# Performance work log

Hardware: AMD Instinct MI355X
Metric: run time of the kernel (lower is better)

## Reference

```python
"""One inference step of a 2-layer hybrid decoder trunk with Hymba-style parallel head groups.

Per layer (post-norm, DeepNorm residual scaling, adaLN conditioning):
  shift1, scale1, gate1, shift2, scale2, gate2 = split(silu(c) @ W_ada + b_ada)
  u = x * (1 + scale1) + shift1
  one combined input projection u @ W_in whose columns are split between
    - an mLSTM head group (4 heads x 128): q, k, v, output gate, exp input gate, sigmoid forget gate,
      chunkwise-parallel matrix memory with running-max stabiliser, headwise LayerNorm, output gate
    - a native-sparse-attention head group (8 query heads x 64, 2 KV heads per branch): compressed-block,
      selected-block top-k (gathered) and sliding-window (banded) branches, each with its own K/V columns,
      mixed by per-head sigmoid gates; T5 relative-position bias (one table for all layers) on every logit
  concat(mLSTM heads, NSA heads) @ W_out ;  x = LN(alpha * x + gate1 * mix)
  u2 = x * (1 + scale2) + shift2 ;  x = LN(alpha * x + gate2 * (relu(u2 @ W_up)^2 @ W_down))

Inputs: x_prompt (BATCH, SEQ, D_MODEL), x_sample (DEC_BATCH, DEC_SEQ, D_MODEL),
  cache_cmp_kv, cache_slc_kv: (DEPTH, N_PHYS, PAGE_SIZE, 2, KV_HEADS, NSA_HD) paged raw k/v rows (index 0 = k, 1 = v),
  cache_win_kv: (DEPTH, DEC_BATCH, min(WINDOW, PAST_LEN), 2, KV_HEADS, NSA_HD),
  state_mlstm_C: (DEPTH, DEC_BATCH, ML_HEADS, ML_HD, ML_HD), state_mlstm_n: (DEPTH, DEC_BATCH, ML_HEADS, ML_HD),
  state_mlstm_m: (DEPTH, DEC_BATCH, ML_HEADS), page_table: (DEC_BATCH, PAST_LEN // PAGE_SIZE) int32,
  c_prompt: (BATCH, D_MODEL), c_sample: (DEC_BATCH, D_MODEL), then the weights.
Returns (y_prompt (BATCH, SEQ, D_MODEL), y_sample (DEC_BATCH, DEC_SEQ, D_MODEL),
  cmp_rows_prompt (DEPTH, BATCH, SEQ, 2, KV_HEADS, NSA_HD), cmp_rows_sample (DEPTH, DEC_BATCH, DEC_SEQ, 2, KV_HEADS, NSA_HD),
  slc_rows_prompt, slc_rows_sample (same shapes as the cmp rows),
  win_prompt (DEPTH, BATCH, min(WINDOW, SEQ), 2, KV_HEADS, NSA_HD), win_sample (DEPTH, DEC_BATCH, min(WINDOW, PAST_LEN), 2, KV_HEADS, NSA_HD),
  C_prompt (DEPTH, BATCH, ML_HEADS, ML_HD, ML_HD), C_sample (DEPTH, DEC_BATCH, ML_HEADS, ML_HD, ML_HD),
  n_prompt (DEPTH, BATCH, ML_HEADS, ML_HD), n_sample (DEPTH, DEC_BATCH, ML_HEADS, ML_HD),
  m_prompt (DEPTH, BATCH, ML_HEADS), m_sample (DEPTH, DEC_BATCH, ML_HEADS)).
"""
import math
import jax, jax.numpy as jnp
from jax import lax
import numpy as np

D_MODEL = 1024
BATCH = 2
SEQ = 8192
DEPTH = 2
DEC_BATCH = 128
DEC_SEQ = 4
PAST_LEN = 2048
PAGE_SIZE = 128

MIX_W = D_MODEL
ML_W = MIX_W // 2
ML_HEADS = 4
ML_HD = ML_W // ML_HEADS
ML_CHUNK = 64
NSA_W = MIX_W - ML_W
NSA_HEADS = 8
NSA_HD = NSA_W // NSA_HEADS
KV_HEADS = 2
Q_PER_KV = NSA_HEADS // KV_HEADS
KV_W = KV_HEADS * NSA_HD
CMP_BLOCK = 32
CMP_STRIDE = 16
CMP_HIDDEN = 256
SEL_BLOCK = 64
N_SELECT = 16
WINDOW = 512
Q_BLOCK = 128
NUM_BUCKETS = 32
REL_MAX_DIST = 128
D_FF = 4 * D_MODEL
ALPHA = (2 * DEPTH) ** 0.25
BETA = (8 * DEPTH) ** -0.25
LN_EPS = 1e-5
NEG = -1e30
FORCE = 1e9
IN_SIZES = (ML_W, ML_W, ML_W, ML_W, ML_HEADS, ML_HEADS, NSA_W, KV_W, KV_W, KV_W, KV_W, KV_W, KV_W, 3 * NSA_HEADS)
N_IN = sum(IN_SIZES)


def layer_norm(x, g, b):
    xf = x.astype(jnp.float32)
    mu = xf.mean(-1, keepdims=True)
    var = jnp.square(xf - mu).mean(-1, keepdims=True)
    return ((xf - mu) * lax.rsqrt(var + LN_EPS) * g + b).astype(x.dtype)


def head_norm(h, g):
    mu = h.mean(-1, keepdims=True)
    var = jnp.square(h - mu).mean(-1, keepdims=True)
    return (h - mu) * lax.rsqrt(var + LN_EPS) * g.reshape(ML_HEADS, ML_HD).astype(jnp.float32)


def rel_bucket(dist):
    n = jnp.maximum(dist, 0)
    max_exact = NUM_BUCKETS // 2
    nf = jnp.maximum(n, 1).astype(jnp.float32)
    large = max_exact + (jnp.log(nf / max_exact) / math.log(REL_MAX_DIST / max_exact)
                         * (NUM_BUCKETS - max_exact)).astype(jnp.int32)
    large = jnp.minimum(large, NUM_BUCKETS - 1)
    return jnp.where(n < max_exact, n, large)


def masked_softmax(s, mask):
    return jax.nn.softmax(jnp.where(mask, s, NEG), axis=-1) * mask


def mlstm_chunk(carry, inputs):
    C, n, m0 = carry
    q, k, v, ig, lf = inputs
    T = q.shape[1]
    F = jnp.cumsum(lf, axis=1)
    m = F + jnp.maximum(m0[:, None], lax.cummax(ig - F, axis=1))
    causal = (jnp.arange(T)[:, None] >= jnp.arange(T)[None, :])[None, :, :, None]
    log_d = F[:, :, None] - F[:, None, :] + ig[:, None, :] - m[:, :, None]
    dmat = jnp.exp(jnp.where(causal, log_d, NEG))
    w = jnp.einsum('bthd,bshd->btsh', q, k) * dmat
    decay = jnp.exp(F + m0[:, None] - m)
    num = jnp.einsum('btsh,bshd->bthd', w, v) + jnp.einsum('bthk,bhkv->bthv', q, C) * decay[..., None]
    den = w.sum(axis=2) + jnp.einsum('bthk,bhk->bth', q, n) * decay
    h = num / jnp.maximum(jnp.abs(den), jnp.exp(-m))[..., None]
    m_end = m[:, -1]
    f_end = F[:, -1]
    w_end = jnp.exp(f_end[:, None] - F + ig - m_end[:, None])
    carry_decay = jnp.exp(f_end + m0 - m_end)
    C_new = carry_decay[..., None, None] * C + jnp.einsum('bth,bthk,bthv->bhkv', w_end, k, v)
    n_new = carry_decay[..., None] * n + jnp.einsum('bth,bthk->bhk', w_end, k)
    return (C_new, n_new, m_end), h


def mlstm_prompt(q, k, v, ig, lf):
    B, S = q.shape[0], q.shape[1]
    nc = S // ML_CHUNK
    chunks = tuple(a.reshape(B, nc, ML_CHUNK, *a.shape[2:]).swapaxes(0, 1) for a in (q, k, v, ig, lf))
    carry0 = (jnp.zeros((B, ML_HEADS, ML_HD, ML_HD), jnp.float32),
              jnp.zeros((B, ML_HEADS, ML_HD), jnp.float32),
              jnp.zeros((B, ML_HEADS), jnp.float32))
    carry, h = lax.scan(mlstm_chunk, carry0, chunks)
    return h.swapaxes(0, 1).reshape(B, S, ML_HEADS, ML_HD), carry


def mlstm_sample(q, k, v, ig, lf, C, n, m):
    carry = (C.astype(jnp.float32), n.astype(jnp.float32), m.astype(jnp.float32))
    carry, h = mlstm_chunk(carry, (q, k, v, ig, lf))
    return h, carry


def compress_kv(kv, pe, w1, w2):
    L = kv.shape[1]
    n_cmp = (L - CMP_BLOCK) // CMP_STRIDE + 1
    idx = (jnp.arange(n_cmp) * CMP_STRIDE)[:, None] + jnp.arange(CMP_BLOCK)[None, :]
    blocks = kv[:, idx] + pe.transpose(1, 0, 2)[:, :, None, :]
    w1r = w1.reshape(2, CMP_BLOCK, NSA_HD, CMP_HIDDEN)
    hid = jax.nn.gelu(jnp.einsum('bncsgd,scdh->bnsgh', blocks, w1r))
    return jnp.einsum('bnsgh,shd->bnsgd', hid, w2)


def nsa_attend(q, qpos, kc, vc, ks, vs, kw, vw, wpos, gates, rel_bias):
    B, T = q.shape[0], q.shape[1]
    scale = NSA_HD ** -0.5
    tbl = rel_bias.reshape(NUM_BUCKETS, KV_HEADS, Q_PER_KV)
    n_cmp = kc.shape[1]
    c_start = jnp.arange(n_cmp) * CMP_STRIDE
    dist_c = qpos[:, None] - (c_start + CMP_BLOCK - 1)[None, :]
    bias_c = tbl[rel_bucket(dist_c)].transpose(0, 2, 3, 1)[None]
    s_c = jnp.einsum('btgrd,bngd->btgrn', q, kc).astype(jnp.float32) * scale + bias_c
    p_c = masked_softmax(s_c, (dist_c >= 0)[None, :, None, None, :])
    o_c = jnp.einsum('btgrn,bngd->btgrd', p_c.astype(vc.dtype), vc)
    n_sel = ks.shape[1] // SEL_BLOCK
    s_start = jnp.arange(n_sel) * SEL_BLOCK
    cover = ((c_start[:, None] < s_start[None, :] + SEL_BLOCK)
             & (c_start[:, None] + CMP_BLOCK > s_start[None, :])).astype(jnp.float32)
    imp = jnp.einsum('btgrn,nj->btgj', p_c, cover)
    cur = qpos // SEL_BLOCK
    jb = jnp.arange(n_sel)
    forced = (jb[None] == 0) | (jb[None] == cur[:, None]) | (jb[None] == cur[:, None] - 1)
    future = s_start[None, :] > qpos[:, None]
    score = jnp.where(forced[None, :, None, :], FORCE, jnp.where(future[None, :, None, :], -FORCE, imp))
    n_top = min(N_SELECT, n_sel)
    _, top = lax.top_k(score, n_top)
    pos = (top[..., None] * SEL_BLOCK + jnp.arange(SEL_BLOCK)).reshape(B, T, KV_HEADS, n_top * SEL_BLOCK)
    bi = jnp.arange(B)[:, None, None, None]
    gi = jnp.arange(KV_HEADS)[None, None, :, None]
    k_sel = ks[bi, pos, gi]
    v_sel = vs[bi, pos, gi]
    dist_s = qpos[None, :, None, None] - pos
    bias_s = tbl.transpose(1, 0, 2)[gi, rel_bucket(dist_s)]
    s_s = jnp.einsum('btgrd,btgkd->btgrk', q, k_sel).astype(jnp.float32) * scale + jnp.swapaxes(bias_s, -1, -2)
    p_s = masked_softmax(s_s, (dist_s >= 0)[:, :, :, None, :])
    o_s = jnp.einsum('btgrk,btgkd->btgrd', p_s.astype(v_sel.dtype), v_sel)
    dist_w = qpos[:, None] - wpos[None, :]
    valid_w = ((dist_w >= 0) & (dist_w < WINDOW) & (wpos[None, :] >= 0))[None, :, None, None, :]
    bias_w = tbl[rel_bucket(dist_w)].transpose(0, 2, 3, 1)[None]
    s_w = jnp.einsum('btgrd,bwgd->btgrw', q, kw).astype(jnp.float32) * scale + bias_w
    p_w = masked_softmax(s_w, valid_w)
    o_w = jnp.einsum('btgrw,bwgd->btgrd', p_w.astype(vw.dtype), vw)
    return gates[..., 0:1] * o_c + gates[..., 1:2] * o_s + gates[..., 2:3] * o_w


def nsa_prompt(q, kv_c, kv_s, kv_w, gates, pe, w1, w2, rel_bias):
    B, S = q.shape[0], q.shape[1]
    ckv = compress_kv(kv_c, pe, w1, w2)
    kwp = jnp.pad(kv_w, ((0, 0), (WINDOW, 0), (0, 0), (0, 0), (0, 0)))

    def query_block(blk):
        t0 = blk * Q_BLOCK
        qpos = t0 + jnp.arange(Q_BLOCK)
        kw = lax.dynamic_slice_in_dim(kwp, t0, WINDOW + Q_BLOCK, axis=1)
        wpos = t0 - WINDOW + jnp.arange(WINDOW + Q_BLOCK)
        return nsa_attend(lax.dynamic_slice_in_dim(q, t0, Q_BLOCK, axis=1), qpos,
                          ckv[:, :, 0], ckv[:, :, 1], kv_s[:, :, 0], kv_s[:, :, 1],
                          kw[:, :, 0], kw[:, :, 1], wpos,
                          lax.dynamic_slice_in_dim(gates, t0, Q_BLOCK, axis=1), rel_bias)

    o = lax.map(query_block, jnp.arange(S // Q_BLOCK))
    o = jnp.moveaxis(o, 0, 1).reshape(B, S, KV_HEADS, Q_PER_KV, NSA_HD)
    win = min(WINDOW, S)
    return o, (kv_c, kv_s, kv_w[:, S - win:])


def gather_pages(pool, page_table):
    rows = pool[page_table]
    return rows.reshape(page_table.shape[0], page_table.shape[1] * PAGE_SIZE, *pool.shape[2:])


def nsa_sample(q, kv_c, kv_s, kv_w, gates, pool_c, pool_s, win_buf, page_table, pe, w1, w2, rel_bias):
    T = q.shape[1]
    past = page_table.shape[1] * PAGE_SIZE
    full_c = jnp.concatenate([gather_pages(pool_c, page_table), kv_c], axis=1)
    ckv = compress_kv(full_c, pe, w1, w2)
    full_s = jnp.concatenate([gather_pages(pool_s, page_table), kv_s], axis=1)
    pad = -full_s.shape[1] % SEL_BLOCK
    full_s = jnp.pad(full_s, ((0, 0), (0, pad), (0, 0), (0, 0), (0, 0)))
    kw_all = jnp.concatenate([win_buf, kv_w], axis=1)
    wb = win_buf.shape[1]
    wpos = past - wb + jnp.arange(wb + T)
    qpos = past + jnp.arange(T)
    o = nsa_attend(q, qpos, ckv[:, :, 0], ckv[:, :, 1], full_s[:, :, 0], full_s[:, :, 1],
                   kw_all[:, :, 0], kw_all[:, :, 1], wpos, gates, rel_bias)
    return o, (kv_c, kv_s, kw_all[:, -wb:])


def trunk_layer(x, c, w_ada, b_ada, w_in, b_gate, ml_norm_g, w_out, ln_g, ln_b, w_up, w_down, mlstm_fn, nsa_fn):
    B, T = x.shape[0], x.shape[1]
    f32 = jnp.float32
    sh1, sc1, g1, sh2, sc2, g2 = jnp.split((jax.nn.silu(c) @ w_ada + b_ada)[:, None, :], 6, axis=-1)
    u = x * (1 + sc1) + sh1
    split_idx = np.cumsum(IN_SIZES)[:-1].tolist()
    mq, mk, mv, mo, mi, mf, nq, ck, cv, sk, sv, wk, wv, ng = jnp.split(u @ w_in, split_idx, axis=-1)
    heads = (B, T, ML_HEADS, ML_HD)
    q = mq.reshape(heads).astype(f32)
    k = mk.reshape(heads).astype(f32) * ML_HD ** -0.5
    v = mv.reshape(heads).astype(f32)
    ig = (mi + b_gate[:ML_HEADS]).astype(f32)
    lf = jax.nn.log_sigmoid((mf + b_gate[ML_HEADS:]).astype(f32))
    h_ml, ml_state = mlstm_fn(q, k, v, ig, lf)

    def kv_pair(a, b):
        return jnp.stack([a.reshape(B, T, KV_HEADS, NSA_HD), b.reshape(B, T, KV_HEADS, NSA_HD)], axis=2)

    nsa_q = nq.reshape(B, T, KV_HEADS, Q_PER_KV, NSA_HD)
    gates = jax.nn.sigmoid(ng).reshape(B, T, KV_HEADS, Q_PER_KV, 3)
    o_nsa, nsa_state = nsa_fn(nsa_q, kv_pair(ck, cv), kv_pair(sk, sv), kv_pair(wk, wv), gates)
    h_ml = (head_norm(h_ml, ml_norm_g) * jax.nn.sigmoid(mo.reshape(heads).astype(f32))).reshape(B, T, ML_W)
    mixed = jnp.concatenate([h_ml.astype(x.dtype), o_nsa.reshape(B, T, NSA_W).astype(x.dtype)], axis=-1) @ w_out
    x = layer_norm(ALPHA * x + g1 * mixed, ln_g[0], ln_b[0])
    u2 = x * (1 + sc2) + sh2
    ff = jnp.square(jax.nn.relu(u2 @ w_up)) @ w_down
    x = layer_norm(ALPHA * x + g2 * ff, ln_g[1], ln_b[1])
    return x, ml_state, nsa_state


def setup_inputs(seed: int = 0) -> dict:
    key = jax.random.key(seed)
    k = jax.random.split(key, 28)
    nrm = jax.random.normal
    f32 = jnp.float32
    D = D_MODEL
    n_pages = PAST_LEN // PAGE_SIZE
    n_used = DEC_BATCH * n_pages
    n_phys = (5 * n_used + 3) // 4
    win_len = min(WINDOW, PAST_LEN)
    page_table = jax.random.permutation(k[8], n_phys)[:n_used].reshape(DEC_BATCH, n_pages).astype(jnp.int32)
    gate_off = jnp.concatenate([jnp.zeros((2 * D,), f32), jnp.ones((D,), f32),
                                jnp.zeros((2 * D,), f32), jnp.ones((D,), f32)])
    forget_bias = jnp.linspace(3.0, 6.0, ML_HEADS, dtype=f32)
    return {
        'x_prompt': nrm(k[0], (BATCH, SEQ, D), f32),
        'x_sample': nrm(k[1], (DEC_BATCH, DEC_SEQ, D), f32),
        'cache_cmp_kv': nrm(k[2], (DEPTH, n_phys, PAGE_SIZE, 2, KV_HEADS, NSA_HD), f32),
        'cache_slc_kv': nrm(k[3], (DEPTH, n_phys, PAGE_SIZE, 2, KV_HEADS, NSA_HD), f32),
        'cache_win_kv': nrm(k[4], (DEPTH, DEC_BATCH, win_len, 2, KV_HEADS, NSA_HD), f32),
        'state_mlstm_C': 0.3 * nrm(k[5], (DEPTH, DEC_BATCH, ML_HEADS, ML_HD, ML_HD), f32),
        'state_mlstm_n': 0.3 * nrm(k[6], (DEPTH, DEC_BATCH, ML_HEADS, ML_HD), f32),
        'state_mlstm_m': jax.random.uniform(k[7], (DEPTH, DEC_BATCH, ML_HEADS), f32, 0.0, 3.0),
        'page_table': page_table,
        'c_prompt': nrm(k[9], (BATCH, D), f32),
        'c_sample': nrm(k[10], (DEC_BATCH, D), f32),
        'w_ada': 0.2 * D ** -0.5 * nrm(k[11], (DEPTH, D, 6 * D), f32),
        'b_ada': gate_off + 0.02 * nrm(k[12], (DEPTH, 6 * D), f32),
        'w_in': D ** -0.5 * nrm(k[13], (DEPTH, D, N_IN), f32),
        'b_gate': jnp.concatenate([0.1 * nrm(k[14], (DEPTH, ML_HEADS), f32),
                                   forget_bias + 0.1 * nrm(k[15], (DEPTH, ML_HEADS), f32)], axis=1),
        'ml_norm_g': 1.0 + 0.02 * nrm(k[16], (DEPTH, ML_W), f32),
        'cmp_pe': 0.1 * nrm(k[17], (DEPTH, 2, CMP_BLOCK, NSA_HD), f32),
        'cmp_w1': (CMP_BLOCK * NSA_HD) ** -0.5 * nrm(k[18], (DEPTH, 2, CMP_BLOCK * NSA_HD, CMP_HIDDEN), f32),
        'cmp_w2': CMP_HIDDEN ** -0.5 * nrm(k[19], (DEPTH, 2, CMP_HIDDEN, NSA_HD), f32),
        'rel_bias': 0.2 * nrm(k[20], (NUM_BUCKETS, NSA_HEADS), f32),
        'w_out': BETA * MIX_W ** -0.5 * nrm(k[21], (DEPTH, MIX_W, D), f32),
        'ln_g': 1.0 + 0.02 * nrm(k[22], (DEPTH, 2, D), f32),
        'ln_b': 0.02 * nrm(k[23], (DEPTH, 2, D), f32),
        'w_up': D ** -0.5 * nrm(k[24], (DEPTH, D, D_FF), f32),
        'w_down': BETA * D_FF ** -0.5 * nrm(k[25], (DEPTH, D_FF, D), f32),
    }


def reference(x_prompt, x_sample, cache_cmp_kv, cache_slc_kv, cache_win_kv, state_mlstm_C, state_mlstm_n,
              state_mlstm_m, page_table, c_prompt, c_sample, w_ada, b_ada, w_in, b_gate, ml_norm_g, cmp_pe,
              cmp_w1, cmp_w2, rel_bias, w_out, ln_g, ln_b, w_up, w_down):
    xp, xs = x_prompt, x_sample
    cmp_p, cmp_s, slc_p, slc_s, win_p, win_s = [], [], [], [], [], []
    C_p, C_s, n_p, n_s, m_p, m_s = [], [], [], [], [], []
    for l in range(DEPTH):
        lw = (w_ada[l], b_ada[l], w_in[l], b_gate[l], ml_norm_g[l], w_out[l], ln_g[l], ln_b[l], w_up[l], w_down[l])
        cmp_l = (cmp_pe[l], cmp_w1[l], cmp_w2[l])
        xp, mlp_state, nsp_state = trunk_layer(
            xp, c_prompt, *lw, mlstm_prompt,
            lambda *a: nsa_prompt(*a, *cmp_l, rel_bias))
        ml_s = lambda *a: mlstm_sample(*a, state_mlstm_C[l], state_mlstm_n[l], state_mlstm_m[l])
        nsa_s = lambda *a: nsa_sample(*a, cache_cmp_kv[l], cache_slc_kv[l], cache_win_kv[l], page_table,
                                      *cmp_l, rel_bias)
        xs, mls_state, nss_state = trunk_layer(xs, c_sample, *lw, ml_s, nsa_s)
        cmp_p.append(nsp_state[0]); slc_p.append(nsp_state[1]); win_p.append(nsp_state[2])
        cmp_s.append(nss_state[0]); slc_s.append(nss_state[1]); win_s.append(nss_state[2])
        C_p.append(mlp_state[0]); n_p.append(mlp_state[1]); m_p.append(mlp_state[2])
        C_s.append(mls_state[0]); n_s.append(mls_state[1]); m_s.append(mls_state[2])
    return (xp, xs,
            jnp.stack(cmp_p), jnp.stack(cmp_s),
            jnp.stack(slc_p), jnp.stack(slc_s),
            jnp.stack(win_p), jnp.stack(win_s),
            jnp.stack(C_p), jnp.stack(C_s),
            jnp.stack(n_p), jnp.stack(n_s),
            jnp.stack(m_p), jnp.stack(m_s))
```

## Files before the change

kernel.hip:

```cpp
#include <hip/hip_runtime.h>
#include <cstdio>
#include <cstdint>
namespace pg8 {
#define PG8_LAS __attribute__((address_space(3)))
typedef unsigned short bf16_t;
typedef short bf16x8 __attribute__((ext_vector_type(8)));
typedef float f32x4 __attribute__((ext_vector_type(4)));
typedef unsigned u32x4 __attribute__((ext_vector_type(4)));
constexpr int BM = 256, BK = 64, HALF = 128, HTB = HALF * BK * 2  , STAGE_BYTES = 8 * HTB, NXCD = 8, WGM = 8;

__host__ __device__ __forceinline__ int lds_byte(int r, int c) { const int st = (r >> 4) * 2 + (c >> 5), rr = r & 15, cc = c & 31, ob = rr * 64 + cc * 2; return st * 1024 + (ob ^ (((ob >> 9) & 1) << 5)); }
__host__ __device__ __forceinline__ void stage_rc(int b, int& R, int& C) { const int st = b / 1024, sb = b % 1024, swz = sb ^ (((sb >> 9) & 1) << 5); R = (st >> 1) * 16 + swz / 64; C = (st & 1) * 32 + (swz % 64) / 2; }
__host__ __device__ __forceinline__ int perm32(int rho) { const int n = rho >> 4, i = rho & 15; return 8 * (i >> 2) + 4 * n + (i & 3); }

struct Unit { int pm, pn; };
struct Gemm { const bf16_t* A; const bf16_t* Bt; int K, lda, ldb; };

struct StaticOrder {
    int nM, nN, nwg, G, c;
    __host__ __device__ void init(int M, int N, int G_, int c_) { nM = M / BM; nN = N / BM; nwg = nM * nN; G = G_; c = c_; }
    __host__ __device__ bool next(int i, Unit& u) const {
        const long L = (long)i * G + c; if (L >= nwg) return false;
        int wgid = (int)L; { const int q = nwg / NXCD, r = nwg % NXCD, xcd = wgid % NXCD, off = wgid / NXCD; wgid = (xcd < r ? xcd * (q + 1) : r * (q + 1) + (xcd - r) * q) + off; }
        const int nig = WGM * nN, gid = wgid / nig, fm = gid * WGM, gsz = (nM - fm) < WGM ? (nM - fm) : WGM;
        u.pm = fm + ((wgid % nig) % gsz); u.pn = (wgid % nig) / gsz; return true;
    }
    __device__ __forceinline__ void a_ready(const Unit&) const {}
    __device__ __forceinline__ void done(const Unit&) const {}
};

template <class Epi, class Sched, bool ALIGN_EPI = false, bool SP2 = false>
__device__ __forceinline__ void gemm_phase(PG8_LAS unsigned char* lds, const Gemm g, const Sched& S, const Epi& E, const int tid) {
    const int wid = __builtin_amdgcn_readfirstlane(tid >> 6), lane = tid & 63, wr = wid >> 2, wc = wid & 3, fr = lane & 15, fq = lane >> 4;
    const int K = g.K, nt = K / BK;
    unsigned voffA[2], voffB[2];
#pragma unroll
    for (int i = 0; i < 2; ++i) { int R, C; stage_rc(tid * 16 + i * 8192, R, C); const int Rb = Epi::PERM ? ((R & ~31) + perm32(R & 31)) : R;
        voffA[i] = (unsigned)(R * g.lda + C) * 2u; voffB[i] = (unsigned)(Rb * g.ldb + C) * 2u; }
    const size_t kstep = (size_t)(BK * 2);
    const size_t hstepA = (size_t)HALF * g.lda * 2, hstepB = (size_t)HALF * g.ldb * 2;
    const size_t tstepA = 2 * hstepA, tstepB = 2 * hstepB;
    const unsigned ldsw = (unsigned)wid * 1024u;
    const int aoff = lds_byte(wr * 64 + fr, fq * 8), boff = lds_byte(wc * 32 + fr, fq * 8);
#define PG8_SA(b, h) (((b) * 2 + (h)) * HTB)
#define PG8_SB(b, h) ((4 + (b) * 2 + (h)) * HTB)
#define PG8_STAGE(bufoff, gbase, voff) do { _Pragma("unroll") for (int _i = 0; _i < 2; ++_i) \
        __builtin_amdgcn_global_load_lds((const unsigned*)((const char*)(gbase) + (voff)[_i]), (PG8_LAS unsigned*)(lds + (bufoff) + ldsw + _i * 8192), 16, 0, 0); } while (0)
#define PG8_LDA(dst, b, h) do { _Pragma("unroll") for (int m = 0; m < 4; ++m) _Pragma("unroll") for (int k = 0; k < 2; ++k) dst[m][k] = *(const PG8_LAS bf16x8*)(lds + PG8_SA(b, h) + aoff + m * 2048 + k * 1024); } while (0)
#define PG8_LDB(dst, b, h) do { _Pragma("unroll") for (int n = 0; n < 2; ++n) _Pragma("unroll") for (int k = 0; k < 2; ++k) dst[n][k] = *(const PG8_LAS bf16x8*)(lds + PG8_SB(b, h) + boff + n * 2048 + k * 1024); } while (0)
#define PG8_MMA(ai, bj, At, Bt) do { __builtin_amdgcn_s_setprio(1); _Pragma("unroll") for (int m = 0; m < 4; ++m) _Pragma("unroll") for (int n = 0; n < 2; ++n) _Pragma("unroll") for (int k = 0; k < 2; ++k) \
        acc[ai][bj][m][n] = __builtin_amdgcn_mfma_f32_16x16x32_bf16(Bt[n][k], At[m][k], acc[ai][bj][m][n], 0, 0, 0); __builtin_amdgcn_s_setprio(0); } while (0)
#define PG8_WAIT_V(n) asm volatile("s_waitcnt vmcnt(" #n ")" ::: "memory")
#define PG8_WAIT_L(n) asm volatile("s_waitcnt lgkmcnt(" #n ")" ::: "memory")
#define PG8_BAR __builtin_amdgcn_s_barrier()
#define PG8_SCHED __builtin_amdgcn_sched_barrier(0)
    Unit cur, nxt; int ui = 0;
    if (!S.next(0, cur)) return;
    f32x4 acc[2][2][4][2];
#pragma unroll
    for (int a = 0; a < 2; ++a)
#pragma unroll
        for (int b = 0; b < 2; ++b)
#pragma unroll
            for (int m = 0; m < 4; ++m)
#pragma unroll
                for (int n = 0; n < 2; ++n) acc[a][b][m][n] = (f32x4){0.f, 0.f, 0.f, 0.f};
    bf16x8 At[4][2], B0[2][2], B1[2][2];
    const char* cA = (const char*)g.A + (size_t)cur.pm * tstepA; const char* cB = (const char*)g.Bt + (size_t)cur.pn * tstepB;
    S.a_ready(cur);
    if constexpr (SP2) {
        PG8_STAGE(PG8_SB(0, 0), cB, voffB); PG8_STAGE(PG8_SB(0, 1), cB + hstepB, voffB); PG8_STAGE(PG8_SA(0, 0), cA, voffA); PG8_STAGE(PG8_SA(0, 1), cA + hstepA, voffA);
        if (wr == 1) PG8_BAR;
        PG8_WAIT_V(2); PG8_BAR;
        PG8_STAGE(PG8_SB(1, 0), cB + kstep, voffB); PG8_STAGE(PG8_SA(1, 0), cA + kstep, voffA); PG8_STAGE(PG8_SB(1, 1), cB + hstepB + kstep, voffB);
        PG8_WAIT_V(6); PG8_BAR;
    } else {
        PG8_STAGE(PG8_SB(0, 0), cB, voffB); PG8_STAGE(PG8_SA(0, 0), cA, voffA); PG8_STAGE(PG8_SB(0, 1), cB + hstepB, voffB); PG8_STAGE(PG8_SA(0, 1), cA + hstepA, voffA);
        if (wr == 1) PG8_BAR;
        PG8_WAIT_V(4); PG8_BAR;
        PG8_STAGE(PG8_SB(1, 0), cB + kstep, voffB); PG8_STAGE(PG8_SA(1, 0), cA + kstep, voffA); PG8_STAGE(PG8_SB(1, 1), cB + hstepB + kstep, voffB);
        PG8_WAIT_V(6); PG8_BAR;
    }
    for (;;) {
        const bool has_next = S.next(ui + 1, nxt);
        const char* nA = has_next ? (const char*)g.A + (size_t)nxt.pm * tstepA : cA; const char* nB = has_next ? (const char*)g.Bt + (size_t)nxt.pn * tstepB : cB;
        for (int t = 0; t < nt; t += 2) {
            const bool last = (t == nt - 2);
            const char* a1 = cA + (size_t)(t + 1) * kstep;
            const char* a2 = last ? nA : cA + (size_t)(t + 2) * kstep; const char* b2 = last ? nB : cB + (size_t)(t + 2) * kstep;
            const char* a3 = a2 + kstep; const char* b3 = b2 + kstep;
            if (last && has_next) S.a_ready(nxt);
            if constexpr (SP2) {
            PG8_LDB(B0, 0, 0); PG8_LDB(B1, 0, 1); PG8_SCHED; PG8_LDA(At, 0, 0); PG8_STAGE(PG8_SA(1, 1), a1 + hstepA, voffA);
            PG8_WAIT_V(8); PG8_WAIT_L(0); PG8_BAR; PG8_MMA(0, 0, At, B0); PG8_MMA(0, 1, At, B1); PG8_BAR; PG8_SCHED;
            PG8_LDA(At, 0, 1); PG8_STAGE(PG8_SB(0, 0), b2, voffB); PG8_STAGE(PG8_SB(0, 1), b2 + hstepB, voffB); PG8_STAGE(PG8_SA(0, 0), a2, voffA);
            PG8_WAIT_V(8); PG8_WAIT_L(0); PG8_BAR; PG8_MMA(1, 0, At, B0); PG8_MMA(1, 1, At, B1); PG8_BAR; PG8_SCHED;
            PG8_LDB(B0, 1, 0); PG8_LDB(B1, 1, 1); PG8_SCHED; PG8_LDA(At, 1, 0); PG8_STAGE(PG8_SA(0, 1), a2 + hstepA, voffA);
            PG8_WAIT_V(8); PG8_WAIT_L(0); PG8_BAR; PG8_MMA(0, 0, At, B0); PG8_MMA(0, 1, At, B1); PG8_BAR; PG8_SCHED;
            PG8_LDA(At, 1, 1); PG8_STAGE(PG8_SB(1, 0), b3, voffB); PG8_STAGE(PG8_SB(1, 1), b3 + hstepB, voffB); PG8_STAGE(PG8_SA(1, 0), a3, voffA);
            PG8_WAIT_V(8); PG8_WAIT_L(0); PG8_BAR; PG8_MMA(1, 0, At, B0); PG8_MMA(1, 1, At, B1); PG8_BAR; PG8_SCHED;
            } else {
            PG8_LDB(B0, 0, 0); PG8_SCHED; PG8_LDA(At, 0, 0); PG8_STAGE(PG8_SA(1, 1), a1 + hstepA, voffA);
            PG8_WAIT_L(8); PG8_BAR; PG8_WAIT_L(0); PG8_MMA(0, 0, At, B0); PG8_BAR; PG8_SCHED;
            PG8_LDB(B1, 0, 1); PG8_STAGE(PG8_SB(0, 0), b2, voffB);
            PG8_BAR; PG8_WAIT_L(0); PG8_MMA(0, 1, At, B1); PG8_BAR;
            PG8_LDA(At, 0, 1); PG8_STAGE(PG8_SA(0, 0), a2, voffA);
            PG8_BAR; PG8_WAIT_L(0); PG8_MMA(1, 0, At, B0); PG8_BAR; PG8_SCHED;
            PG8_STAGE(PG8_SB(0, 1), b2 + hstepB, voffB);
            PG8_WAIT_V(6); PG8_BAR; PG8_MMA(1, 1, At, B1); PG8_BAR;
            PG8_LDB(B0, 1, 0); PG8_SCHED; PG8_LDA(At, 1, 0); PG8_STAGE(PG8_SA(0, 1), a2 + hstepA, voffA);
            PG8_WAIT_L(8); PG8_BAR; PG8_WAIT_L(0); PG8_MMA(0, 0, At, B0); PG8_BAR; PG8_SCHED;
            PG8_LDB(B1, 1, 1); PG8_STAGE(PG8_SB(1, 0), b3, voffB);
            PG8_BAR; PG8_WAIT_L(0); PG8_MMA(0, 1, At, B1); PG8_BAR;
            PG8_LDA(At, 1, 1); PG8_STAGE(PG8_SA(1, 0), a3, voffA);
            PG8_BAR; PG8_WAIT_L(0); PG8_MMA(1, 0, At, B0); PG8_BAR; PG8_SCHED;
            PG8_STAGE(PG8_SB(1, 1), b3 + hstepB, voffB);
            PG8_WAIT_V(6); PG8_BAR; PG8_MMA(1, 1, At, B1); PG8_BAR;
            }
        }
        if constexpr (ALIGN_EPI) { if (wr == 0) PG8_BAR; }
        if constexpr (!Epi::AFTER_DRAIN) { E(acc, cur, wr, wc, fr, fq); S.done(cur); }
        if (!has_next) break;
#pragma unroll
        for (int a = 0; a < 2; ++a)
#pragma unroll
            for (int b = 0; b < 2; ++b)
#pragma unroll
                for (int m = 0; m < 4; ++m)
#pragma unroll
                    for (int n = 0; n < 2; ++n) acc[a][b][m][n] = (f32x4){0.f, 0.f, 0.f, 0.f};
        cur = nxt; cA = nA; cB = nB; ++ui;
        if constexpr (ALIGN_EPI) { if (wr == 1) PG8_BAR; }
    }
    PG8_WAIT_V(0);
    if constexpr (!ALIGN_EPI) { if (wr == 0) PG8_BAR; }
    PG8_BAR;
    if constexpr (Epi::AFTER_DRAIN) { E.fused(acc, cur, wr, wc, fr, fq, lds, wid, lane); S.done(cur); }
#undef PG8_SA
#undef PG8_SB
#undef PG8_STAGE
#undef PG8_LDA
#undef PG8_LDB
#undef PG8_MMA
#undef PG8_WAIT_V
#undef PG8_WAIT_L
#undef PG8_BAR
#undef PG8_SCHED
}
}

constexpr int D = 1024, BATCH = 2, SEQ = 8192, DEPTH = 2, DB = 128, DS = 4, PAST = 2048, PAGE = 128, NPG = 16, NPHYS = 2560;
constexpr int MP = BATCH * SEQ, MS = DB * DS, M = MP + MS;
constexpr int NINP = 3584, FF = 4096, NCOND = BATCH + DB;
constexpr int NH = 4, HD = 128;
constexpr int LCH = 256, NCH = SEQ / LCH, NUNIT = BATCH * NH * NCH;
constexpr int NCB = 17408;
constexpr int XCP = NCB * 16;
constexpr float ALPHA = 1.4142135623730951f;
constexpr float LN_EPS = 1e-5f;
constexpr size_t O_YP = 0, O_YS = O_YP + (size_t)MP * D, O_CMPP = O_YS + (size_t)MS * D, O_CMPS = O_CMPP + (size_t)DEPTH * MP * 256, O_SLCP = O_CMPS + (size_t)DEPTH * MS * 256,
                 O_SLCS = O_SLCP + (size_t)DEPTH * MP * 256, O_WINP = O_SLCS + (size_t)DEPTH * MS * 256, O_WINS = O_WINP + (size_t)DEPTH * BATCH * 512 * 256,
                 O_CP = O_WINS + (size_t)DEPTH * DB * 512 * 256, O_CS = O_CP + (size_t)DEPTH * BATCH * NH * HD * HD, O_NP = O_CS + (size_t)DEPTH * DB * NH * HD * HD,
                 O_NS = O_NP + (size_t)DEPTH * BATCH * NH * HD, O_MP = O_NS + (size_t)DEPTH * DB * NH * HD, O_MS = O_MP + (size_t)DEPTH * BATCH * NH, O_END = O_MS + (size_t)DEPTH * DB * NH;

constexpr size_t al1m(size_t x) { return (x + 0xFFFFFull) & ~(size_t)0xFFFFFull; }
constexpr size_t WS_CTL = 0, CTL_ZERO_BYTES = 1u << 20;
constexpr size_t WS_WIN  = CTL_ZERO_BYTES;
constexpr size_t WS_WOUT = WS_WIN  + al1m((size_t)DEPTH * NINP * D * 2);
constexpr size_t WS_WUP  = WS_WOUT + al1m((size_t)DEPTH * D * D * 2);
constexpr size_t WS_WDN  = WS_WUP  + al1m((size_t)DEPTH * FF * D * 2);
constexpr size_t WS_W1   = WS_WDN  + al1m((size_t)DEPTH * D * FF * 2);
constexpr size_t WS_ADA  = WS_W1   + al1m((size_t)DEPTH * 2 * 256 * 2048 * 2);
constexpr size_t WS_B1   = WS_ADA  + al1m((size_t)DEPTH * NCOND * 6144 * 4);
constexpr size_t WS_BT   = WS_B1   + al1m(4096);
constexpr size_t WS_X    = WS_BT   + al1m(8 * 132 * 4);
constexpr size_t WS_Z    = WS_X    + al1m((size_t)M * D * 4);
constexpr size_t WS_U    = WS_Z    + al1m((size_t)M * D * 4);
constexpr size_t WS_QKVO = WS_U    + al1m((size_t)M * D * 2);
constexpr size_t WS_NQ   = WS_QKVO + al1m((size_t)M * 2048 * 2);
constexpr size_t WS_GATE = WS_NQ   + al1m((size_t)M * 512 * 2);
constexpr size_t WS_KVR  = WS_GATE + al1m((size_t)M * 32 * 4);
constexpr size_t WS_XC   = WS_KVR  + al1m((size_t)3 * M * 256 * 4);
constexpr size_t WS_HID  = WS_XC   + al1m((size_t)DEPTH * 4 * XCP * 64 * 2 + 4096);
constexpr size_t WS_CKV  = WS_HID  + al1m((size_t)DEPTH * 4 * NCB * 256 * 2);
constexpr size_t WS_KS   = WS_CKV  + al1m((size_t)DEPTH * 4 * NCB * 64 * 4);
constexpr size_t WS_VTS  = WS_KS   + al1m((size_t)DEPTH * 2 * (MP + DB * 2112) * 64 * 2 + 65536);
constexpr size_t WS_KW   = WS_VTS  + al1m((size_t)DEPTH * 2 * (MP + DB * 2112) * 64 * 2 + 65536);
constexpr size_t WS_VTW  = WS_KW   + al1m((size_t)DEPTH * 2 * (MP + DB * 528 + 64) * 64 * 2 + 65536);
constexpr size_t WS_KC   = WS_VTW  + al1m((size_t)DEPTH * 2 * (MP + DB * 528 + 64) * 64 * 2 + 65536);
constexpr size_t WS_VCT  = WS_KC   + al1m((size_t)DEPTH * 2 * NCB * 64 * 2 + 65536);
constexpr size_t WS_W2T  = WS_VCT  + al1m((size_t)DEPTH * 2 * NCB * 64 * 2 + 65536);
constexpr size_t WS_MIX  = WS_W2T  + al1m(65536);
constexpr size_t WS_H    = WS_MIX  + al1m((size_t)M * D * 2);
constexpr size_t WS_DCT  = WS_H    + al1m((size_t)M * FF * 2);
constexpr size_t WS_DN   = WS_DCT  + al1m((size_t)NUNIT * HD * HD * 4);
constexpr size_t WS_CHS  = WS_DN   + al1m((size_t)NUNIT * HD * 4);
constexpr size_t WS_CTP  = WS_CHS  + al1m((size_t)NUNIT * 4 * 4);
constexpr size_t WS_NPV  = WS_CTP  + al1m((size_t)NUNIT * HD * HD * 2);
constexpr size_t WS_WSC  = WS_NPV  + al1m((size_t)NUNIT * HD * 4);
constexpr size_t WS_HRAW = WS_WSC  + al1m((size_t)NUNIT * LCH * LCH * 4);
constexpr size_t WS_END  = WS_HRAW + al1m((size_t)NUNIT * LCH * HD * 4);

constexpr int CW_BAR = 4096;

constexpr int RING_BYTES = 131072, LDSCTL_OFF = RING_BYTES, MISC_OFF = LDSCTL_OFF + 320, LDS_BYTES = 147456;
constexpr int NWAVES = 8, NTHR = NWAVES * 64;

#define GAS __attribute__((address_space(1)))
#define LAS __attribute__((address_space(3)))
typedef unsigned short bf16;
typedef unsigned v4u __attribute__((ext_vector_type(4)));
typedef unsigned v2u __attribute__((ext_vector_type(2)));
typedef float f32x4 __attribute__((ext_vector_type(4)));
typedef float f32x2 __attribute__((ext_vector_type(2)));

__device__ __forceinline__ unsigned f2bf(float f) { unsigned u = __builtin_bit_cast(unsigned, f); return (u + 0x7fffu + ((u >> 16) & 1u)) >> 16; }
__device__ __forceinline__ unsigned pk2(float lo, float hi) { return f2bf(lo) | (f2bf(hi) << 16); }
__device__ __forceinline__ float bflo(unsigned u) { return __builtin_bit_cast(float, u << 16); }
__device__ __forceinline__ float bfhi(unsigned u) { return __builtin_bit_cast(float, u & 0xffff0000u); }
__device__ __forceinline__ float bf2f(bf16 h) { return __builtin_bit_cast(float, (unsigned)h << 16); }
__device__ __forceinline__ float sigmoidf_(float x) { return 1.f / (1.f + __expf(-x)); }
__device__ __forceinline__ float wave_sum(float v) {
#pragma unroll
    for (int o = 1; o < 64; o <<= 1) v += __shfl_xor(v, o);
    return v;
}
__device__ __forceinline__ float wave_max(float v) {
#pragma unroll
    for (int o = 1; o < 64; o <<= 1) v = fmaxf(v, __shfl_xor(v, o));
    return v;
}

#define XB_TMO      128
#define XB_XCNT(j)  (256  + 64 * (j))
#define XB_XSUB(j)  (1280 + 64 * (j))
#define XB_XGEN(j)  (2304 + 64 * (j))
#define XB_TOP      3328
#define XB_TOPGEN   3392
#define XCD_BAR_WORDS 3456
#define XB_SPIN_CAP (1u << 18)

__device__ __forceinline__ unsigned xb_ld(unsigned* p)              { return __hip_atomic_load(p, __ATOMIC_RELAXED, __HIP_MEMORY_SCOPE_AGENT); }
__device__ __forceinline__ unsigned xb_add(unsigned* p, unsigned v) { return __hip_atomic_fetch_add(p, v, __ATOMIC_RELAXED, __HIP_MEMORY_SCOPE_AGENT); }
__device__ __forceinline__ unsigned xb_xcc_id() { return (unsigned)__builtin_amdgcn_s_getreg((3 << 11) | 20) & 0xFu; }
#define XB_SPIN(cond, bar) do { unsigned _sp = 0; while (cond) { __builtin_amdgcn_s_sleep(1); \
    if ((++_sp & 255u) == 0u) { if (xb_ld(&(bar)[XB_TMO])) break; if (_sp > XB_SPIN_CAP) { atomicAdd(&(bar)[XB_TMO], 1u); break; } } } } while (0)

struct XcdBarrier {
    unsigned* bar; unsigned x;
    volatile LAS unsigned* st;
};

__device__ __forceinline__ XcdBarrier xcd_barrier_post(unsigned* bar, volatile LAS unsigned* st) {
    XcdBarrier b; b.bar = bar; b.x = xb_xcc_id(); b.st = st;
    if (threadIdx.x == 0) (void)xb_add(&bar[XB_XCNT(b.x)], 1u);
    return b;
}
__device__ __forceinline__ void xcd_barrier_complete(unsigned* bar, unsigned x, unsigned& nloc, unsigned& nx) {
    const unsigned G = gridDim.x * gridDim.y * gridDim.z;
    unsigned sum, cnt, mine, sp = 0u;
    for (;;) {
        sum = 0u; cnt = 0u; mine = 0u;
#pragma unroll
        for (unsigned j = 0; j < 16; ++j) { const unsigned c = xb_ld(&bar[XB_XCNT(j)]); sum += c; cnt += (c > 0u) ? 1u : 0u; mine = (j == x) ? c : mine; }
        if (sum == G) break;
        __builtin_amdgcn_s_sleep(1);
        if ((++sp & 255u) == 0u) { if (xb_ld(&bar[XB_TMO])) break; if (sp > XB_SPIN_CAP) { atomicAdd(&bar[XB_TMO], 1u); break; } }
    }
    nloc = mine > 0u ? mine : 1u; nx = cnt > 0u ? cnt : 1u;
}

__device__ __forceinline__ void xcd_barrier(const XcdBarrier& b) {
    asm volatile("s_waitcnt vmcnt(0)" ::: "memory");
    __syncthreads();
    if (threadIdx.x == 0) {
        unsigned* bar = b.bar;
        __builtin_amdgcn_s_waitcnt(0);
        unsigned nloc = b.st[0], nx = b.st[1];
        if (nloc == 0u) { xcd_barrier_complete(bar, b.x, nloc, nx); b.st[0] = nloc; b.st[1] = nx; }
        const unsigned old = xb_add(&bar[XB_XSUB(b.x)], 1u);
        const unsigned gen = old / nloc;
        if (old + 1u == (gen + 1u) * nloc) {
            __builtin_amdgcn_fence(__ATOMIC_RELEASE, "agent");
            asm volatile("s_waitcnt vmcnt(0)" ::: "memory");
            const unsigned og = xb_add(&bar[XB_TOP], 1u);
            const unsigned tg = og / nx;
            if (og + 1u == (tg + 1u) * nx) xb_add(&bar[XB_TOPGEN], 1u);
            else XB_SPIN(xb_ld(&bar[XB_TOPGEN]) == tg, bar);
            __builtin_amdgcn_fence(__ATOMIC_ACQUIRE, "agent");
            xb_add(&bar[XB_XGEN(b.x)], 1u);
            asm volatile("s_waitcnt vmcnt(0)" ::: "memory");
        } else {
            XB_SPIN(xb_ld(&bar[XB_XGEN(b.x)]) == gen, bar);
            __builtin_amdgcn_fence(__ATOMIC_ACQUIRE, "agent");
            asm volatile("s_waitcnt vmcnt(0)" ::: "memory");
        }
    }
    __syncthreads();
}

struct Args {
    const float* x_prompt; const float* x_sample; const float* cache_cmp; const float* cache_slc; const float* cache_win;
    const float* st_C; const float* st_n; const float* st_m; const int* page_table; const float* c_prompt; const float* c_sample;
    const float* w_ada; const float* b_ada; const float* w_in; const float* b_gate; const float* ml_norm_g; const float* cmp_pe;
    const float* cmp_w1; const float* cmp_w2; const float* rel_bias; const float* w_out; const float* ln_g; const float* ln_b;
    const float* w_up; const float* w_down;
    float* out; unsigned char* ws; int ph_lo, ph_hi;
};
static_assert(sizeof(Args) == 27 * 8 + 8, "Args has no padding");
typedef const __attribute__((address_space(4))) Args CArgs;

__device__ __forceinline__ int cond_of_row(int r) { return r < MP ? (r >> 13) : BATCH + ((r - MP) >> 2); }

struct EpiInProj {
    static constexpr bool PERM = true, AFTER_DRAIN = false;
    bf16* QKVO; bf16* NQ; float* GATE; float* KVR; bf16* XC; float* out; int l;
    __device__ __forceinline__ void operator()(const f32x4 (&acc)[2][2][4][2], const pg8::Unit& u, int wr, int wc, int fr, int fq) const {
        const int row0 = u.pm * 256 + wr * 64 + fr, pn = u.pn, col8 = wc * 32 + 8 * fq;
#pragma unroll
        for (int ai = 0; ai < 2; ++ai)
#pragma unroll
            for (int m = 0; m < 4; ++m) {
                const int r = row0 + ai * 128 + m * 16;
#pragma unroll
                for (int bj = 0; bj < 2; ++bj) {
                    const f32x4 v0 = acc[ai][bj][m][0], v1 = acc[ai][bj][m][1];
                    const int cc = bj * 128 + col8;
                    if (pn < 10) {
                        v4u w; w.x = pk2(v0[0], v0[1]); w.y = pk2(v0[2], v0[3]); w.z = pk2(v1[0], v1[1]); w.w = pk2(v1[2], v1[3]);
                        if (pn < 8) *(v4u*)(QKVO + (size_t)r * 2048 + pn * 256 + cc) = w;
                        else        *(v4u*)(NQ + (size_t)r * 512 + (pn - 8) * 256 + cc) = w;
                    } else if (pn < 13) {
                        const int kind = pn - 10;
                        float* kr = KVR + ((size_t)kind * M + r) * 256 + cc;
                        *(f32x4*)kr = v0; *(f32x4*)(kr + 4) = v1;
                        float* o = nullptr;
                        if (r < MP) {
                            if (kind < 2) o = out + (kind == 0 ? O_CMPP : O_SLCP) + ((size_t)l * MP + r) * 256 + cc;
                            else { const int t = r & (SEQ - 1); if (t >= SEQ - 512) o = out + O_WINP + (((size_t)l * BATCH + (r >> 13)) * 512 + (t - (SEQ - 512))) * 256 + cc; }
                        } else {
                            const int rs = r - MP;
                            if (kind < 2) o = out + (kind == 0 ? O_CMPS : O_SLCS) + ((size_t)l * MS + rs) * 256 + cc;
                            else o = out + O_WINS + (((size_t)l * DB + (rs >> 2)) * 512 + 508 + (rs & 3)) * 256 + cc;
                        }
                        if (o) { *(f32x4*)o = v0; *(f32x4*)(o + 4) = v1; }
                        if (kind == 0 && r < MP) {
                            v4u w; w.x = pk2(v0[0], v0[1]); w.y = pk2(v0[2], v0[3]); w.z = pk2(v1[0], v1[1]); w.w = pk2(v1[2], v1[3]);
                            *(v4u*)(XC + ((size_t)(bj * 2 + (wc >> 1)) * XCP + r) * 64 + (wc & 1) * 32 + 8 * fq) = w;
                        }
                    } else {
                        if (bj == 0 && wc == 0) { float* gp = GATE + (size_t)r * 32 + 8 * fq; *(f32x4*)gp = v0; *(f32x4*)(gp + 4) = v1; }
                    }
                }
            }
    }
};

struct EpiResid {
    static constexpr bool PERM = true, AFTER_DRAIN = false;
    const float* xa; const float* xb; const float* gate; float* Z;
    __device__ __forceinline__ void operator()(const f32x4 (&acc)[2][2][4][2], const pg8::Unit& u, int wr, int wc, int fr, int fq) const {
        const int row0 = u.pm * 256 + wr * 64 + fr, col0 = u.pn * 256 + wc * 32 + 8 * fq;
#pragma unroll
        for (int ai = 0; ai < 2; ++ai)
#pragma unroll
            for (int m = 0; m < 4; ++m) {
                const int r = row0 + ai * 128 + m * 16;
                const float* xr = (r < MP ? xa + (size_t)r * D : xb + (size_t)(r - MP) * D) + col0;
                const float* gr = gate + (size_t)cond_of_row(r) * 6144 + col0;
                float* zr = Z + (size_t)r * D + col0;
#pragma unroll
                for (int bj = 0; bj < 2; ++bj) {
                    const f32x4 x0 = *(const f32x4*)(xr + bj * 128), x1 = *(const f32x4*)(xr + bj * 128 + 4);
                    const f32x4 g0 = *(const f32x4*)(gr + bj * 128), g1 = *(const f32x4*)(gr + bj * 128 + 4);
                    *(f32x4*)(zr + bj * 128) = x0 * ALPHA + g0 * acc[ai][bj][m][0];
                    *(f32x4*)(zr + bj * 128 + 4) = x1 * ALPHA + g1 * acc[ai][bj][m][1];
                }
            }
    }
};

struct EpiRelu2 {
    static constexpr bool PERM = true, AFTER_DRAIN = false;
    bf16* H;
    __device__ __forceinline__ void operator()(const f32x4 (&acc)[2][2][4][2], const pg8::Unit& u, int wr, int wc, int fr, int fq) const {
        const int row0 = u.pm * 256 + wr * 64 + fr, col0 = u.pn * 256 + wc * 32 + 8 * fq;
#pragma unroll
        for (int ai = 0; ai < 2; ++ai)
#pragma unroll
            for (int m = 0; m < 4; ++m) {
                bf16* hr = H + (size_t)(row0 + ai * 128 + m * 16) * FF + col0;
#pragma unroll
                for (int bj = 0; bj < 2; ++bj) {
                    f32x4 a = acc[ai][bj][m][0], b = acc[ai][bj][m][1];
#pragma unroll
                    for (int i = 0; i < 4; ++i) { a[i] = fmaxf(a[i], 0.f); a[i] *= a[i]; b[i] = fmaxf(b[i], 0.f); b[i] *= b[i]; }
                    v4u w; w.x = pk2(a[0], a[1]); w.y = pk2(a[2], a[3]); w.z = pk2(b[0], b[1]); w.w = pk2(b[2], b[3]);
                    *(v4u*)(hr + bj * 128) = w;
                }
            }
    }
};

__device__ __forceinline__ float gelu_tanh(float x) {
    const float y = 0.7978845608028654f * (x + 0.044715f * x * x * x);
    const float t = 1.f - 2.f / (__expf(2.f * y) + 1.f);
    return 0.5f * x * (1.f + t);
}
struct EpiCmpHid {
    static constexpr bool PERM = true, AFTER_DRAIN = false;
    bf16* HID; const float* B1;
    __device__ __forceinline__ void operator()(const f32x4 (&acc)[2][2][4][2], const pg8::Unit& u, int wr, int wc, int fr, int fq) const {
        const int row0 = u.pm * 256 + wr * 64 + fr, col0 = wc * 32 + 8 * fq;
        const float* bp = B1 + u.pn * 256 + col0;
        f32x4 bv[2][2];
#pragma unroll
        for (int bj = 0; bj < 2; ++bj) { bv[bj][0] = *(const f32x4*)(bp + bj * 128); bv[bj][1] = *(const f32x4*)(bp + bj * 128 + 4); }
#pragma unroll
        for (int ai = 0; ai < 2; ++ai)
#pragma unroll
            for (int m = 0; m < 4; ++m) {
                bf16* hr = HID + (size_t)(row0 + ai * 128 + m * 16) * 256 + col0;
#pragma unroll
                for (int bj = 0; bj < 2; ++bj) {
                    f32x4 a = acc[ai][bj][m][0] + bv[bj][0], b = acc[ai][bj][m][1] + bv[bj][1];
#pragma unroll
                    for (int i = 0; i < 4; ++i) { a[i] = gelu_tanh(a[i]); b[i] = gelu_tanh(b[i]); }
                    v4u w; w.x = pk2(a[0], a[1]); w.y = pk2(a[2], a[3]); w.z = pk2(b[0], b[1]); w.w = pk2(b[2], b[3]);
                    *(v4u*)(hr + bj * 128) = w;
                }
            }
    }
};

struct CmpOrder {
    int G, c, l0, nl, t0, ntile;
    __device__ __forceinline__ bool next(int i, pg8::Unit& u) const {
        const int L = i * G + c; if (L >= nl * 4 * ntile) return false;
        const int blk = L / ntile, tile = L % ntile, l = l0 + (blk >> 2), sg = blk & 3;
        u.pm = (l * 4 + sg) * 68 + t0 + tile; u.pn = l * 2 + (sg >> 1); return true;
    }
    __device__ __forceinline__ void a_ready(const pg8::Unit&) const {}
    __device__ __forceinline__ void done(const pg8::Unit&) const {}
};

typedef short sg_bf16x8 __attribute__((ext_vector_type(8)));
template <class Epi>
__device__ __forceinline__ void small_gemm(const bf16* A, size_t strideA, int lda, const bf16* Bt, size_t strideB, int ldb, int K, int nbatch, int Mrows, int N, const Epi& E, LAS unsigned char* lds, int tid) {
    const int lane = tid & 63, wave = tid >> 6, fr = lane & 15, fq = lane >> 4;
    const int ntn = N / 64, ntm = Mrows / 32, ntask = nbatch * ntm * ntn, kw = K / 8;
    LAS f32x4* red = (LAS f32x4*)lds;
    for (int task = blockIdx.x; task < ntask; task += gridDim.x) {
        const int batch = task / (ntm * ntn), tr = task % (ntm * ntn), tm = tr / ntn, tn = tr % ntn;
        const bf16* ap = A + (size_t)batch * strideA + (size_t)(tm * 32 + fr) * lda + wave * kw + 8 * fq;
        const bf16* bp = Bt + (size_t)E.bsel(batch) * strideB + (size_t)(tn * 64 + fr) * ldb + wave * kw + 8 * fq;
        f32x4 acc[2][4];
#pragma unroll
        for (int i = 0; i < 2; ++i)
#pragma unroll
            for (int j = 0; j < 4; ++j) acc[i][j] = (f32x4){0.f, 0.f, 0.f, 0.f};
#pragma unroll 4
        for (int k = 0; k < kw; k += 32) {
            sg_bf16x8 af[2], bf[4];
#pragma unroll
            for (int i = 0; i < 2; ++i) af[i] = *(const sg_bf16x8*)(ap + (size_t)i * 16 * lda + k);
#pragma unroll
            for (int j = 0; j < 4; ++j) bf[j] = *(const sg_bf16x8*)(bp + (size_t)j * 16 * ldb + k);
#pragma unroll
            for (int i = 0; i < 2; ++i)
#pragma unroll
                for (int j = 0; j < 4; ++j) acc[i][j] = __builtin_amdgcn_mfma_f32_16x16x32_bf16(bf[j], af[i], acc[i][j], 0, 0, 0);
        }
        __syncthreads();
#pragma unroll
        for (int i = 0; i < 2; ++i)
#pragma unroll
            for (int j = 0; j < 4; ++j) red[(wave * 8 + i * 4 + j) * 64 + lane] = acc[i][j];
        __syncthreads();
        f32x4 sum = red[wave * 64 + lane];
#pragma unroll
        for (int w = 1; w < 8; ++w) sum = sum + red[(w * 8 + wave) * 64 + lane];
        E(batch, tm * 32 + (wave >> 2) * 16 + fr, tn * 64 + (wave & 3) * 16 + 4 * fq, sum);
    }
}
struct SgResid {
    const float* xb; const float* gate; float* Z;
    __device__ __forceinline__ int bsel(int) const { return 0; }
    __device__ __forceinline__ void operator()(int, int rl, int c, const f32x4& acc) const {
        const int r = MP + rl;
        const f32x4 x = *(const f32x4*)(xb + (size_t)rl * D + c), gg = *(const f32x4*)(gate + (size_t)cond_of_row(r) * 6144 + c);
        *(f32x4*)(Z + (size_t)r * D + c) = x * ALPHA + gg * acc;
    }
};
struct SgRelu2 {
    bf16* H;
    __device__ __forceinline__ int bsel(int) const { return 0; }
    __device__ __forceinline__ void operator()(int, int rl, int c, const f32x4& acc) const {
        f32x4 a = acc;
#pragma unroll
        for (int i = 0; i < 4; ++i) { a[i] = fmaxf(a[i], 0.f); a[i] *= a[i]; }
        v2u w; w.x = pk2(a[0], a[1]); w.y = pk2(a[2], a[3]);
        *(v2u*)(H + (size_t)(MP + rl) * FF + c) = w;
    }
};
struct SgCmpHid {
    bf16* HIDl; const float* B1l;
    __device__ __forceinline__ int bsel(int img) const { return img >> 1; }
    __device__ __forceinline__ void operator()(int img, int R, int c, const f32x4& acc) const {
        const f32x4 bb = *(const f32x4*)(B1l + (img >> 1) * 256 + c);
        f32x4 a = acc + bb;
#pragma unroll
        for (int i = 0; i < 4; ++i) a[i] = gelu_tanh(a[i]);
        v2u w; w.x = pk2(a[0], a[1]); w.y = pk2(a[2], a[3]);
        *(v2u*)(HIDl + ((size_t)img * NCB + R) * 256 + c) = w;
    }
};

#define LDS_WAIT() asm volatile("s_waitcnt lgkmcnt(0)" ::: "memory")
#define VM_WAIT() asm volatile("s_waitcnt vmcnt(0)" ::: "memory")

template <class CM>
__device__ __forceinline__ void transpose_item(const float* W, int ldw, int K, bf16* WT, LAS float* scr, int item, int nblk, int lane, const CM& cm) {
    const int kb = item / nblk, nb = item % nblk, k0 = 64 * kb, n0 = 32 * nb;
    const int sc = cm.col(n0 + (lane & 31)); const float scl = cm.scl(n0 + (lane & 31));
#pragma unroll 8
    for (int i = 0; i < 32; ++i) { const int kk = 2 * i + (lane >> 5); scr[kk * 33 + (lane & 31)] = sc >= 0 ? W[(size_t)(k0 + kk) * ldw + sc] * scl : 0.f; }
    LDS_WAIT();
    const int c = lane & 7;
#pragma unroll
    for (int j = 0; j < 4; ++j) { const int n = (lane >> 3) + 8 * j; const LAS float* s = scr + (8 * c) * 33 + n;
        v4u o; o.x = pk2(s[0 * 33], s[1 * 33]); o.y = pk2(s[2 * 33], s[3 * 33]); o.z = pk2(s[4 * 33], s[5 * 33]); o.w = pk2(s[6 * 33], s[7 * 33]);
        *(v4u*)(WT + (size_t)(n0 + n) * K + k0 + 8 * c) = o; }
    LDS_WAIT();
}
struct CmId { __device__ __forceinline__ int col(int n) const { return n; } __device__ __forceinline__ float scl(int) const { return 1.f; } };
struct CmIn {
    __device__ __forceinline__ int col(int n) const { return n < 2048 ? n : (n < 3328 ? n + 8 : (n < 3336 ? n - 1280 : (n < 3360 ? n : -1))); }
    __device__ __forceinline__ float scl(int n) const { return (n >= 512 && n < 1024) ? 0.08838834764831845f : ((n >= 2048 && n < 2560) ? 0.18033688011112042f : 1.f); }
};

__device__ __forceinline__ int rel_bucket_dev(int n) {
    if (n < 16) return n;
    const float nf = (float)n;
    int large = 16 + (int)(__logf(nf / 16.f) / 2.0794415416798357f * 16.f);
    return large < 31 ? large : 31;
}

__device__ __forceinline__ void phase_p0a(CArgs& A, LAS unsigned char* lds, int gw, int NGW, int lane, int wave) {
    unsigned char* ws = A.ws;
    LAS float* scr = (LAS float*)(lds + wave * 16384);
    constexpr int I_IN = 16 * 112, I_OUT = 16 * 32, I_UP = 16 * 128, I_DN = 64 * 32, I_W1 = 32 * 8;
    constexpr int I_L = I_IN + I_OUT + I_UP + I_DN + 2 * I_W1;
    for (int it = gw; it < DEPTH * I_L; it += NGW) {
        const int l = it / I_L; int r = it % I_L;
        if (r < I_IN) { transpose_item(A.w_in + (size_t)l * D * 3360, 3360, D, (bf16*)(ws + WS_WIN) + (size_t)l * NINP * D, scr, r, 112, lane, CmIn{}); continue; } r -= I_IN;
        if (r < I_OUT) { transpose_item(A.w_out + (size_t)l * D * D, D, D, (bf16*)(ws + WS_WOUT) + (size_t)l * D * D, scr, r, 32, lane, CmId{}); continue; } r -= I_OUT;
        if (r < I_UP) { transpose_item(A.w_up + (size_t)l * D * FF, FF, D, (bf16*)(ws + WS_WUP) + (size_t)l * FF * D, scr, r, 128, lane, CmId{}); continue; } r -= I_UP;
        if (r < I_DN) { transpose_item(A.w_down + (size_t)l * FF * D, D, FF, (bf16*)(ws + WS_WDN) + (size_t)l * D * FF, scr, r, 32, lane, CmId{}); continue; } r -= I_DN;
        const int s = r / I_W1; r %= I_W1;
        transpose_item(A.cmp_w1 + (size_t)(l * 2 + s) * 2048 * 256, 256, 2048, (bf16*)(ws + WS_W1) + (size_t)(l * 2 + s) * 256 * 2048, scr, r, 8, lane, CmId{});
    }
    for (int it = gw; it < DEPTH * DB * NPG * 2; it += NGW) {
        const int half = it & 1, pg = (it >> 1) & 15, seq = (it >> 5) & 127, l = it >> 12;
        const int phys = A.page_table[seq * NPG + pg];
        const float* src = A.cache_cmp + (((size_t)l * NPHYS + phys) * PAGE + half * 64) * 256 + 4 * lane;
        const int cc = 4 * lane, s = cc >> 7, g = (cc >> 6) & 1, d = cc & 63;
        bf16* dst = (bf16*)(ws + WS_XC) + ((size_t)((l * 2 + s) * 2 + g) * XCP + MP + seq * PAST + pg * PAGE + half * 64) * 64 + d;
#pragma unroll 16
        for (int sl = 0; sl < 64; ++sl) { const f32x4 v = *(const f32x4*)(src + (size_t)sl * 256); v2u w; w.x = pk2(v[0], v[1]); w.y = pk2(v[2], v[3]); *(v2u*)(dst + (size_t)sl * 64) = w; }
    }
    for (int it = gw; it < DEPTH * DB * 8; it += NGW) {
        const int ch = it & 7, ls = it >> 3;
        const float* src = A.cache_win + ((size_t)ls * 512 + 4 + ch * 64) * 256 + 4 * lane;
        float* dst = A.out + O_WINS + ((size_t)ls * 512 + ch * 64) * 256 + 4 * lane;
        const int n = ch == 7 ? 60 : 64;
#pragma unroll 12
        for (int i = 0; i < n; ++i) *(f32x4*)(dst + (size_t)i * 256) = *(const f32x4*)(src + (size_t)i * 256);
    }
    for (int it = gw; it < 8; it += NGW) {
        float* BT = (float*)(ws + WS_BT) + it * 132;
        for (int dd = lane; dd < 132; dd += 64) BT[dd] = dd <= 128 ? A.rel_bias[rel_bucket_dev(dd) * 8 + it] * 1.4426950408889634f : -INFINITY;
    }
    for (int it = gw; it < DEPTH * 2 * 4 * 16; it += NGW) {
        const int kp = it & 15, hq = (it >> 4) & 3, ls = it >> 6, h = hq * 64 + lane;
        const float* pe = A.cmp_pe + (size_t)ls * 2048 + kp * 128; const float* w1 = A.cmp_w1 + ((size_t)ls * 2048 + kp * 128) * 256 + h;
        float acc = 0.f;
#pragma unroll 16
        for (int k = 0; k < 128; ++k) acc += pe[k] * w1[(size_t)k * 256];
        ((float*)(ws + WS_B1))[2048 + (ls * 16 + kp) * 256 + h] = acc;
    }
    for (int it = gw; it < DEPTH * 2 * 64; it += NGW) {
        const int d = it & 63, ls = it >> 6;
        for (int h = lane; h < 256; h += 64) ((bf16*)(ws + WS_W2T))[((size_t)ls * 64 + d) * 256 + h] = (bf16)f2bf(A.cmp_w2[((size_t)ls * 256 + h) * 64 + d]);
    }
}

__device__ __forceinline__ void b1_reduce(CArgs& A, int tid) {
    for (int i = blockIdx.x * NTHR + tid; i < DEPTH * 2 * 256; i += gridDim.x * NTHR) { const float* p = (const float*)(A.ws + WS_B1) + 2048 + (i >> 8) * 16 * 256 + (i & 255);
        float acc = 0.f;
#pragma unroll
        for (int kp = 0; kp < 16; ++kp) acc += p[kp * 256];
        ((float*)(A.ws + WS_B1))[i] = acc; }
}
__device__ __forceinline__ void phase_ada(CArgs& A, LAS unsigned char* lds, int tid) {
    LAS float* a = (LAS float*)lds;
    for (int task = blockIdx.x; task < DEPTH * 12 * 10; task += gridDim.x) {
        const int rb = task % 10, cb = (task / 10) % 12, l = task / 120;
        __syncthreads();
        for (int i = tid; i < 13 * 1024; i += NTHR) { const int row = rb * 13 + i / 1024, k = i & 1023;
            const float c = row < BATCH ? A.c_prompt[row * D + k] : A.c_sample[(row - BATCH) * D + k]; a[i] = c / (1.f + __expf(-c)); }
        __syncthreads();
        const int j = cb * 512 + tid;
        const float* w = A.w_ada + (size_t)l * D * 6144 + j;
        float acc[13];
#pragma unroll
        for (int r = 0; r < 13; ++r) acc[r] = 0.f;
        for (int k = 0; k < D; k += 4) { const float w0 = w[(size_t)k * 6144], w1 = w[(size_t)(k + 1) * 6144], w2 = w[(size_t)(k + 2) * 6144], w3 = w[(size_t)(k + 3) * 6144];
#pragma unroll
            for (int r = 0; r < 13; ++r) { const f32x4 a4 = *(const LAS f32x4*)(a + r * 1024 + k); acc[r] += (a4[0] * w0 + a4[1] * w1) + (a4[2] * w2 + a4[3] * w3); } }
        const float bb = A.b_ada[l * 6144 + j];
        float* o = (float*)(A.ws + WS_ADA) + ((size_t)l * NCOND + rb * 13) * 6144 + j;
#pragma unroll
        for (int r = 0; r < 13; ++r) o[(size_t)r * 6144] = acc[r] + bb;
    }
}

__device__ __forceinline__ void mod_row(const float* xrow, const float* sh, const float* sc, bf16* urow, int lane) {
#pragma unroll
    for (int j = 0; j < 4; ++j) { const int c = 4 * lane + 256 * j;
        const f32x4 x = *(const f32x4*)(xrow + c), a = *(const f32x4*)(sh + c), b = *(const f32x4*)(sc + c);
        v2u w; w.x = pk2(x[0] * (1.f + b[0]) + a[0], x[1] * (1.f + b[1]) + a[1]); w.y = pk2(x[2] * (1.f + b[2]) + a[2], x[3] * (1.f + b[3]) + a[3]);
        *(v2u*)(urow + c) = w; }
}
__device__ __forceinline__ void ln_row(const float* zrow, const float* g, const float* b, float* xout, const float* sh, const float* sc, bf16* urow, int lane) {
    f32x4 v[4]; float s = 0.f;
#pragma unroll
    for (int j = 0; j < 4; ++j) { v[j] = *(const f32x4*)(zrow + 4 * lane + 256 * j); s += (v[j][0] + v[j][1]) + (v[j][2] + v[j][3]); }
    const float mean = wave_sum(s) * (1.f / D); float s2 = 0.f;
#pragma unroll
    for (int j = 0; j < 4; ++j) { v[j] = v[j] - mean; s2 += (v[j][0] * v[j][0] + v[j][1] * v[j][1]) + (v[j][2] * v[j][2] + v[j][3] * v[j][3]); }
    const float rstd = 1.f / sqrtf(wave_sum(s2) * (1.f / D) + LN_EPS);
#pragma unroll
    for (int j = 0; j < 4; ++j) { const int c = 4 * lane + 256 * j;
        const f32x4 gg = *(const f32x4*)(g + c), bb = *(const f32x4*)(b + c);
        const f32x4 x = v[j] * rstd * gg + bb;
        *(f32x4*)(xout + c) = x;
        if (urow) { const f32x4 a = *(const f32x4*)(sh + c), q = *(const f32x4*)(sc + c);
            v2u w; w.x = pk2(x[0] * (1.f + q[0]) + a[0], x[1] * (1.f + q[1]) + a[1]); w.y = pk2(x[2] * (1.f + q[2]) + a[2], x[3] * (1.f + q[3]) + a[3]);
            *(v2u*)(urow + c) = w; } }
}

__device__ __forceinline__ float scan_sum256(float v, LAS float* buf, int tid) {
    const int lane = tid & 63, w = tid >> 6;
#pragma unroll
    for (int o = 1; o < 64; o <<= 1) { const float y = __shfl_up(v, o); if (lane >= o) v += y; }
    __syncthreads();
    if (lane == 63) buf[w] = v;
    __syncthreads();
    float add = 0.f;
#pragma unroll
    for (int i = 0; i < 3; ++i) if (i < w) add += buf[i];
    return v + add;
}
__device__ __forceinline__ float scan_max256(float v, LAS float* buf, int tid) {
    const int lane = tid & 63, w = tid >> 6;
#pragma unroll
    for (int o = 1; o < 64; o <<= 1) { const float y = __shfl_up(v, o); if (lane >= o) v = fmaxf(v, y); }
    __syncthreads();
    if (lane == 63) buf[w] = v;
    __syncthreads();
#pragma unroll
    for (int i = 0; i < 3; ++i) if (i < w) v = fmaxf(v, buf[i]);
    return v;
}
__device__ __forceinline__ void ml_gates(CArgs& A, int l, int r, int h, float& ig, float& lf) {
    const float* G = (const float*)(A.ws + WS_GATE) + (size_t)r * 32;
    ig = G[h] + A.b_gate[l * 8 + h];
    const float fr = G[4 + h] + A.b_gate[l * 8 + 4 + h];
    lf = fminf(fr, 0.f) - log1pf(__expf(-fabsf(fr)));
}

__device__ __forceinline__ void phase_m2(CArgs& A, int l, LAS unsigned char* lds, int tid) {
    LAS float* buf = (LAS float*)lds;
    LAS float* wl = (LAS float*)(lds + 1024);
    const bf16* QKVO = (const bf16*)(A.ws + WS_QKVO);
    for (int unit = blockIdx.x; unit < NUNIT; unit += gridDim.x) {
        const int b = unit >> 7, h = (unit >> 5) & 3, c = unit & 31, r0 = b * SEQ + c * LCH;
        float ig = 0.f, lf = 0.f;
        if (tid < 256) ml_gates(A, l, r0 + tid, h, ig, lf);
        const float F = scan_sum256(lf, buf, tid);
        __syncthreads();
        if (tid == 255) buf[16] = F;
        __syncthreads();
        const float Fend = buf[16];
        const float gl = tid < 256 ? Fend - F + ig : -3.0e38f;
        float mw = wave_max(gl);
        if ((tid & 63) == 0) buf[20 + (tid >> 6)] = mw;
        __syncthreads();
        const float mloc = fmaxf(fmaxf(buf[20], buf[21]), fmaxf(buf[22], buf[23]));
        if (tid < 256) wl[tid] = __expf(gl - mloc);
        if (tid == 0) { float* ch = (float*)(A.ws + WS_CHS) + unit * 4; ch[0] = Fend; ch[1] = mloc; }
        __syncthreads();
        const int k = tid & 127, vq = tid >> 7;
        float acc[32]; float accn = 0.f;
#pragma unroll
        for (int i = 0; i < 32; ++i) acc[i] = 0.f;
        const bf16* kp = QKVO + (size_t)r0 * 2048 + 512 + h * HD + k;
        const bf16* vp = QKVO + (size_t)r0 * 2048 + 1024 + h * HD + 32 * vq;
        for (int s = 0; s < LCH; ++s) {
            const float wk = wl[s] * bf2f(kp[(size_t)s * 2048]);
            accn += wk;
            const v4u* v4 = (const v4u*)(vp + (size_t)s * 2048);
#pragma unroll
            for (int q = 0; q < 4; ++q) { const v4u vv = v4[q];
                acc[8 * q + 0] += wk * bflo(vv.x); acc[8 * q + 1] += wk * bfhi(vv.x); acc[8 * q + 2] += wk * bflo(vv.y); acc[8 * q + 3] += wk * bfhi(vv.y);
                acc[8 * q + 4] += wk * bflo(vv.z); acc[8 * q + 5] += wk * bfhi(vv.z); acc[8 * q + 6] += wk * bflo(vv.w); acc[8 * q + 7] += wk * bfhi(vv.w); }
        }
        float* dct = (float*)(A.ws + WS_DCT) + ((size_t)unit * HD + 32 * vq) * HD + k;
#pragma unroll
        for (int i = 0; i < 32; ++i) dct[(size_t)i * HD] = acc[i];
        if (vq == 0) ((float*)(A.ws + WS_DN))[unit * HD + k] = accn;
        __syncthreads();
    }
}

__device__ __forceinline__ void phase_m3(CArgs& A, int l, int tid) {
    for (int task = blockIdx.x; task < BATCH * NH * 33; task += gridDim.x) {
        const int bh = task / 33, part = task % 33;
        const bool isn = part == 32; if (isn && tid >= HD) continue;
        const int e = isn ? tid : part * 512 + tid;
        const float* chs = (const float*)(A.ws + WS_CHS) + (size_t)bh * NCH * 4;
        float st = 0.f, m0 = 0.f;
        for (int c = 0; c < NCH; ++c) {
            const int unit = bh * NCH + c;
            const float Fend = chs[c * 4], mloc = chs[c * 4 + 1];
            float dv;
            if (isn) { ((float*)(A.ws + WS_NPV))[unit * HD + e] = st; dv = ((const float*)(A.ws + WS_DN))[unit * HD + e]; if (tid == 0) ((float*)(A.ws + WS_CHS))[unit * 4 + 2] = m0; }
            else { ((bf16*)(A.ws + WS_CTP))[(size_t)unit * HD * HD + e] = (bf16)f2bf(st); dv = ((const float*)(A.ws + WS_DCT))[(size_t)unit * HD * HD + e]; }
            const float mend = fmaxf(m0 + Fend, mloc);
            st = __expf(m0 + Fend - mend) * st + __expf(mloc - mend) * dv;
            m0 = mend;
        }
        if (isn) { A.out[O_NP + ((size_t)l * BATCH * NH + bh) * HD + e] = st; if (tid == 0) A.out[O_MP + l * BATCH * NH + bh] = m0; }
        else { const int v = e >> 7, k = e & 127; A.out[O_CP + (((size_t)l * BATCH * NH + bh) * HD + k) * HD + v] = st; }
    }
}

__device__ __forceinline__ void phase_m4(CArgs& A, int l, LAS unsigned char* lds, int tid) {
    LAS float* buf = (LAS float*)lds;
    LAS float* sa = (LAS float*)(lds + 1024);
    LAS float* smx = sa + 256;
    LAS float* sdec = smx + 256;
    LAS float* sem = sdec + 256;
    LAS bf16* sv = (LAS bf16*)(lds + 8192);
    const bf16* QKVO = (const bf16*)(A.ws + WS_QKVO);
    const int lane = tid & 63, wave = tid >> 6;
    for (int unit = blockIdx.x; unit < NUNIT; unit += gridDim.x) {
        const int b = unit >> 7, h = (unit >> 5) & 3, c = unit & 31, r0 = b * SEQ + c * LCH;
        float ig = 0.f, lf = 0.f;
        if (tid < 256) ml_gates(A, l, r0 + tid, h, ig, lf);
        const float F = scan_sum256(lf, buf, tid);
        const float a = tid < 256 ? ig - F : -3.0e38f;
        const float cm = scan_max256(a, buf, tid);
        const float m0 = ((const float*)(A.ws + WS_CHS))[unit * 4 + 2];
        if (tid < 256) { const float mx = fmaxf(m0, cm); sa[tid] = a; smx[tid] = mx; sdec[tid] = __expf(m0 - mx); sem[tid] = __expf(-(F + mx)); }
        for (int i = tid; i < LCH * HD / 8; i += NTHR) { const int s = i >> 4, q = i & 15;
            *(LAS v4u*)(sv + s * HD + 8 * q) = *(const v4u*)(QKVO + (size_t)(r0 + s) * 2048 + 1024 + h * HD + 8 * q); }
        __syncthreads();
        float* W = (float*)(A.ws + WS_WSC) + (size_t)unit * LCH * LCH;
        for (int idx = tid; idx < LCH * LCH; idx += NTHR) {
            const int t = idx >> 8, s = idx & 255; float w = 0.f;
            if (s <= t) {
                const v4u* qp = (const v4u*)(QKVO + (size_t)(r0 + t) * 2048 + h * HD); const v4u* kp = (const v4u*)(QKVO + (size_t)(r0 + s) * 2048 + 512 + h * HD);
                float d = 0.f;
#pragma unroll 4
                for (int q = 0; q < 16; ++q) { const v4u x = qp[q], y = kp[q];
                    d += bflo(x.x) * bflo(y.x) + bfhi(x.x) * bfhi(y.x) + bflo(x.y) * bflo(y.y) + bfhi(x.y) * bfhi(y.y)
                       + bflo(x.z) * bflo(y.z) + bfhi(x.z) * bfhi(y.z) + bflo(x.w) * bflo(y.w) + bfhi(x.w) * bfhi(y.w); }
                w = d * __expf(sa[s] - smx[t]);
            }
            W[idx] = w;
        }
        __syncthreads();
        {
            const int v = tid & 127, tq = tid >> 7;
            const bf16* ctp = (const bf16*)(A.ws + WS_CTP) + ((size_t)unit * HD + v) * HD;
            const float* npv = (const float*)(A.ws + WS_NPV) + unit * HD;
            float* hraw = (float*)(A.ws + WS_HRAW) + (size_t)unit * LCH * HD;
            for (int i = 0; i < 64; ++i) {
                const int t = 4 * i + tq;
                float num = 0.f, den = 0.f;
                const float* wr = W + (size_t)t * LCH;
                for (int s = 0; s <= t; s += 4) { const f32x4 w4 = *(const f32x4*)(wr + s);
                    num += w4[0] * bf2f(sv[(s + 0) * HD + v]) + w4[1] * bf2f(sv[(s + 1) * HD + v]) + w4[2] * bf2f(sv[(s + 2) * HD + v]) + w4[3] * bf2f(sv[(s + 3) * HD + v]);
                    den += (w4[0] + w4[1]) + (w4[2] + w4[3]); }
                float qc = 0.f, qn = 0.f;
                const v4u* qp = (const v4u*)(QKVO + (size_t)(r0 + t) * 2048 + h * HD);
#pragma unroll 4
                for (int q = 0; q < 16; ++q) { const v4u x = qp[q], y = *(const v4u*)(ctp + 8 * q); const f32x4 n0 = *(const f32x4*)(npv + 8 * q), n1 = *(const f32x4*)(npv + 8 * q + 4);
                    qc += bflo(x.x) * bflo(y.x) + bfhi(x.x) * bfhi(y.x) + bflo(x.y) * bflo(y.y) + bfhi(x.y) * bfhi(y.y)
                        + bflo(x.z) * bflo(y.z) + bfhi(x.z) * bfhi(y.z) + bflo(x.w) * bflo(y.w) + bfhi(x.w) * bfhi(y.w);
                    qn += bflo(x.x) * n0[0] + bfhi(x.x) * n0[1] + bflo(x.y) * n0[2] + bfhi(x.y) * n0[3] + bflo(x.z) * n1[0] + bfhi(x.z) * n1[1] + bflo(x.w) * n1[2] + bfhi(x.w) * n1[3]; }
                const float dec = sdec[t];
                const float numt = num + dec * qc, dent = den + dec * qn;
                hraw[(size_t)t * HD + v] = numt / fmaxf(fabsf(dent), sem[t]);
            }
        }
        __syncthreads();
        {
            const float* hraw = (const float*)(A.ws + WS_HRAW) + (size_t)unit * LCH * HD;
            const float g0 = A.ml_norm_g[l * 512 + h * HD + lane], g1 = A.ml_norm_g[l * 512 + h * HD + 64 + lane];
            for (int t = wave; t < LCH; t += NWAVES) {
                const float x0 = hraw[(size_t)t * HD + lane], x1 = hraw[(size_t)t * HD + 64 + lane];
                const float mu = wave_sum(x0 + x1) * (1.f / HD);
                const float d0 = x0 - mu, d1 = x1 - mu;
                const float rstd = 1.f / sqrtf(wave_sum(d0 * d0 + d1 * d1) * (1.f / HD) + LN_EPS);
                const bf16* op = QKVO + (size_t)(r0 + t) * 2048 + 1536 + h * HD;
                bf16* mp = (bf16*)(A.ws + WS_MIX) + (size_t)(r0 + t) * D + h * HD;
                mp[lane] = (bf16)f2bf(d0 * rstd * g0 * sigmoidf_(bf2f(op[lane])));
                mp[64 + lane] = (bf16)f2bf(d1 * rstd * g1 * sigmoidf_(bf2f(op[64 + lane])));
            }
        }
        __syncthreads();
    }
}

__device__ __forceinline__ void phase_mls(CArgs& A, int l, LAS unsigned char* lds, int tid) {
    LAS float* sq = (LAS float*)lds;
    LAS float* sc = sq + 1536;
    LAS float* sw = sc + 64;
    LAS float* part = sw + 16;
    LAS float* red = part + 2048;
    const bf16* QKVO = (const bf16*)(A.ws + WS_QKVO);
    for (int task = blockIdx.x; task < DB * NH; task += gridDim.x) {
        const int seq = task >> 2, h = task & 3, r0 = MP + seq * DS, sidx = (l * DB + seq) * NH + h;
        __syncthreads();
        for (int i = tid; i < 1536; i += NTHR) { const int which = i >> 9, t = (i >> 7) & 3, d = i & 127; sq[i] = bf2f(QKVO[(size_t)(r0 + t) * 2048 + which * 512 + h * HD + d]); }
        const float m0 = A.st_m[sidx];
        if (tid == 0) {
            float F = 0.f, cmx = -3.0e38f, Fs[4], igs[4], mlast = 0.f;
#pragma unroll
            for (int t = 0; t < 4; ++t) { float ig, lf; ml_gates(A, l, r0 + t, h, ig, lf); F += lf; Fs[t] = F; igs[t] = ig; const float a = ig - F; cmx = fmaxf(cmx, a); const float mx = fmaxf(m0, cmx);
                sc[8 + t] = a; sc[12 + t] = mx; sc[16 + t] = __expf(m0 - mx); sc[20 + t] = __expf(-(F + mx)); mlast = F + mx; }
#pragma unroll
            for (int t = 0; t < 4; ++t) sc[24 + t] = __expf(Fs[3] - Fs[t] + igs[t] - mlast);
            sc[28] = __expf(Fs[3] + m0 - mlast); sc[29] = mlast;
        }
        __syncthreads();
        if (tid < 16) { const int t = tid >> 2, s = tid & 3; float w = 0.f;
            if (s <= t) { float d = 0.f; for (int k = 0; k < HD; ++k) d += sq[t * HD + k] * sq[512 + s * HD + k]; w = d * __expf(sc[8 + s] - sc[12 + t]); }
            sw[tid] = w; }
        else if (tid < 20) { const int t = tid - 16; const float* n0 = A.st_n + (size_t)sidx * HD; float d = 0.f; for (int k = 0; k < HD; ++k) d += sq[t * HD + k] * n0[k]; sc[32 + t] = d; }
        __syncthreads();
        {
            const int v = tid & 127, kq = tid >> 7;
            const float* C0 = A.st_C + (size_t)sidx * HD * HD; float* Co = A.out + O_CS + (size_t)sidx * HD * HD;
            const float cd = sc[28];
            float wv[4]; float qc[4] = {0.f, 0.f, 0.f, 0.f};
#pragma unroll
            for (int t = 0; t < 4; ++t) wv[t] = sc[24 + t] * sq[1024 + t * HD + v];
            for (int kk = 0; kk < 32; ++kk) { const int k = kq * 32 + kk; const float c0 = C0[(size_t)k * HD + v];
                float cn = cd * c0;
#pragma unroll
                for (int t = 0; t < 4; ++t) { qc[t] += sq[t * HD + k] * c0; cn += wv[t] * sq[512 + t * HD + k]; }
                Co[(size_t)k * HD + v] = cn; }
#pragma unroll
            for (int t = 0; t < 4; ++t) part[(kq * 4 + t) * HD + v] = qc[t];
        }
        __syncthreads();
        float hv[4] = {0.f, 0.f, 0.f, 0.f};
        if (tid < HD) {
            const int v = tid;
#pragma unroll
            for (int t = 0; t < 4; ++t) { const float qct = part[(0 * 4 + t) * HD + v] + part[(1 * 4 + t) * HD + v] + part[(2 * 4 + t) * HD + v] + part[(3 * 4 + t) * HD + v];
                float num = sc[16 + t] * qct, den = sc[16 + t] * sc[32 + t];
#pragma unroll
                for (int s = 0; s < 4; ++s) { num += sw[t * 4 + s] * sq[1024 + s * HD + v]; den += sw[t * 4 + s]; }
                hv[t] = num / fmaxf(fabsf(den), sc[20 + t]); }
        }
#pragma unroll
        for (int t = 0; t < 4; ++t) { const float s1 = wave_sum(hv[t]); if ((tid & 63) == 0 && tid < HD) red[t * 2 + (tid >> 6)] = s1; }
        __syncthreads();
        float dv[4];
#pragma unroll
        for (int t = 0; t < 4; ++t) { dv[t] = hv[t] - (red[t * 2] + red[t * 2 + 1]) * (1.f / HD); const float s2 = wave_sum(dv[t] * dv[t]); if ((tid & 63) == 0 && tid < HD) red[8 + t * 2 + (tid >> 6)] = s2; }
        __syncthreads();
        if (tid < HD) {
            const int v = tid; const float gn = A.ml_norm_g[l * 512 + h * HD + v];
#pragma unroll
            for (int t = 0; t < 4; ++t) { const float rstd = 1.f / sqrtf((red[8 + t * 2] + red[8 + t * 2 + 1]) * (1.f / HD) + LN_EPS);
                const float og = bf2f(QKVO[(size_t)(r0 + t) * 2048 + 1536 + h * HD + v]);
                ((bf16*)(A.ws + WS_MIX))[(size_t)(r0 + t) * D + h * HD + v] = (bf16)f2bf(dv[t] * rstd * gn * sigmoidf_(og)); }
        } else if (tid < 2 * HD) {
            const int k = tid - HD; float nn = sc[28] * A.st_n[(size_t)sidx * HD + k];
#pragma unroll
            for (int t = 0; t < 4; ++t) nn += sc[24 + t] * sq[512 + t * HD + k];
            A.out[O_NS + (size_t)sidx * HD + k] = nn;
        }
        if (tid == 0) A.out[O_MS + sidx] = sc[29];
    }
}

typedef short bf16x8c __attribute__((ext_vector_type(8)));
__device__ __forceinline__ void phase_cmp2(CArgs& A, int l0, int nl, int r_lo, int nrows, int gw, int NGW, int lane) {
    const int fr = lane & 15, fq = lane >> 4, ntile = nrows / 16;
    for (int task = gw; task < nl * 4 * ntile; task += NGW) {
        const int img = task / ntile, tr = task % ntile, l = l0 + (img >> 2), sg = img & 3, s = sg >> 1, g = sg & 1, R0 = r_lo + tr * 16;
        const bf16* hp = (const bf16*)(A.ws + WS_HID) + ((size_t)(l * 4 + sg) * NCB + R0 + fr) * 256 + 8 * fq;
        const bf16* wp = (const bf16*)(A.ws + WS_W2T) + ((size_t)(l * 2 + s) * 64 + fr) * 256 + 8 * fq;
        f32x4 acc[4];
#pragma unroll
        for (int dt = 0; dt < 4; ++dt) acc[dt] = (f32x4){0.f, 0.f, 0.f, 0.f};
#pragma unroll
        for (int ks = 0; ks < 8; ++ks) {
            const bf16x8c hf = *(const bf16x8c*)(hp + 32 * ks);
#pragma unroll
            for (int dt = 0; dt < 4; ++dt) { const bf16x8c wf = *(const bf16x8c*)(wp + (size_t)dt * 16 * 256 + 32 * ks);
                acc[dt] = s == 0 ? __builtin_amdgcn_mfma_f32_16x16x32_bf16(wf, hf, acc[dt], 0, 0, 0) : __builtin_amdgcn_mfma_f32_16x16x32_bf16(hf, wf, acc[dt], 0, 0, 0); }
        }
        if (s == 0) {
            bf16* o = (bf16*)(A.ws + WS_KC) + ((size_t)(l * 2 + g) * NCB + R0 + fr) * 64 + 4 * fq;
#pragma unroll
            for (int dt = 0; dt < 4; ++dt) { v2u w; w.x = pk2(acc[dt][0], acc[dt][1]); w.y = pk2(acc[dt][2], acc[dt][3]); *(v2u*)(o + 16 * dt) = w; }
        } else {
            bf16* o = (bf16*)(A.ws + WS_VCT) + ((size_t)(l * 2 + g) * 64 + fr) * NCB + R0 + 4 * fq;
#pragma unroll
            for (int dt = 0; dt < 4; ++dt) { v2u w; w.x = pk2(acc[dt][0], acc[dt][1]); w.y = pk2(acc[dt][2], acc[dt][3]); *(v2u*)(o + (size_t)dt * 16 * NCB) = w; }
        }
    }
}

__device__ __forceinline__ void topk_sel(float imp0, float imp1, int cur, int lane, unsigned long long& s0, unsigned long long& s1) {
    const int nforced = cur == 0 ? 1 : (cur == 1 ? 2 : 3), need = 16 - nforced, ncand = cur - 2 > 0 ? cur - 2 : 0;
    const unsigned k0 = (lane >= 1 && lane <= cur - 2) ? __builtin_bit_cast(unsigned, imp0) + 1u : 0u;
    const unsigned k1 = (lane + 64 <= cur - 2) ? __builtin_bit_cast(unsigned, imp1) + 1u : 0u;
    unsigned long long c0, c1;
    if (ncand <= need) { c0 = __ballot(k0 != 0u); c1 = __ballot(k1 != 0u); }
    else {
        unsigned T = 0u;
        for (int bit = 31; bit >= 0; --bit) { const unsigned cand = T | (1u << bit);
            const int cnt = __popcll(__ballot(k0 >= cand)) + __popcll(__ballot(k1 >= cand)); if (cnt >= need) T = cand; }
        const unsigned long long g0 = __ballot(k0 > T), g1 = __ballot(k1 > T); unsigned long long e0 = __ballot(k0 == T), e1 = __ballot(k1 == T);
        int rem = need - __popcll(g0) - __popcll(g1);
        unsigned long long t0 = 0ull, t1 = 0ull;
        while (rem > 0 && e0) { const unsigned long long lb = e0 & (~e0 + 1ull); t0 |= lb; e0 ^= lb; --rem; }
        while (rem > 0 && e1) { const unsigned long long lb = e1 & (~e1 + 1ull); t1 |= lb; e1 ^= lb; --rem; }
        c0 = g0 | t0; c1 = g1 | t1;
    }
    unsigned long long f0 = 1ull, f1 = 0ull;
    if (cur < 64) f0 |= 1ull << cur; else f1 |= 1ull << (cur - 64);
    if (cur >= 1) { if (cur - 1 < 64) f0 |= 1ull << (cur - 1); else f1 |= 1ull << (cur - 65); }
    s0 = c0 | f0; s1 = c1 | f1;
}


typedef short bf16x8 __attribute__((ext_vector_type(8)));
#define MFMA16(a, b, c) __builtin_amdgcn_mfma_f32_16x16x32_bf16((a), (b), (c), 0, 0, 0)
constexpr int TOTS = MP + DB * 2112, TOTW = MP + DB * 528, TOTWP = TOTW + 64;
constexpr size_t KS_L = (size_t)2 * TOTS * 64, KW_L = (size_t)2 * TOTWP * 64, KC_L = (size_t)2 * NCB * 64;

template <int NP>
__device__ __forceinline__ void kv_tile(const float* src, bf16* Kimg, size_t kgs, bf16* Vt, size_t vgs, size_t vpitch, size_t gp0, LAS bf16* scr, int lane) {
    const int cc = 4 * lane, s = cc >> 7, g = (cc >> 6) & 1, d = cc & 63;
#pragma unroll 16
    for (int sl = 0; sl < NP; ++sl) {
        const f32x4 v = *(const f32x4*)(src + (size_t)sl * 256 + cc);
        v2u w; w.x = pk2(v[0], v[1]); w.y = pk2(v[2], v[3]);
        if (s == 0) *(v2u*)(Kimg + (size_t)g * kgs + (gp0 + sl) * 64 + d) = w;
        else *(LAS v2u*)(scr + sl * 128 + (cc - 128)) = w;
    }
    LDS_WAIT();
#pragma unroll
    for (int g2 = 0; g2 < 2; ++g2) {
        const int gd = lane + 64 * g2;
        bf16* dst = Vt + (size_t)g2 * vgs + (size_t)lane * vpitch + gp0;
#pragma unroll
        for (int oc = 0; oc < NP / 8; ++oc) {
            const LAS bf16* p = scr + (8 * oc) * 128 + gd;
            v4u o; o.x = (unsigned)p[0] | ((unsigned)p[128] << 16); o.y = (unsigned)p[256] | ((unsigned)p[384] << 16); o.z = (unsigned)p[512] | ((unsigned)p[640] << 16); o.w = (unsigned)p[768] | ((unsigned)p[896] << 16);
            *(v4u*)(dst + 8 * oc) = o;
        }
    }
    LDS_WAIT();
}
#define kv_tile64 kv_tile<64>

__device__ __forceinline__ void prep_cache_images(CArgs& A, LAS unsigned char* lds, int gw, int NGW, int lane, int wave) {
    LAS bf16* scr = (LAS bf16*)(lds + wave * 16384);
    bf16* KS = (bf16*)(A.ws + WS_KS); bf16* VTS = (bf16*)(A.ws + WS_VTS); bf16* KW = (bf16*)(A.ws + WS_KW); bf16* VTW = (bf16*)(A.ws + WS_VTW);
    for (int it = gw; it < DEPTH * DB * 32; it += NGW) {
        const int ti = it & 31, seq = (it >> 5) & 127, l = it >> 12;
        const int phys = A.page_table[seq * NPG + (ti >> 1)];
        const float* src = A.cache_slc + (((size_t)l * NPHYS + phys) * PAGE + (ti & 1) * 64) * 256;
        kv_tile64(src, KS + l * KS_L, (size_t)TOTS * 64, VTS + l * KS_L, (size_t)64 * TOTS, TOTS, (size_t)MP + seq * 2112 + ti * 64, scr, lane);
    }
    for (int it = gw; it < DEPTH * DB * 8; it += NGW) {
        const int ti = it & 7, ls = it >> 3, seq = ls & 127, l = ls >> 7;
        const float* src = A.cache_win + ((size_t)ls * 512 + ti * 64) * 256;
        kv_tile64(src, KW + l * KW_L, (size_t)TOTWP * 64, VTW + l * KW_L, (size_t)64 * TOTWP, TOTWP, (size_t)MP + seq * 528 + ti * 64, scr, lane);
    }
}
__device__ __forceinline__ void prep_layer_images(CArgs& A, int l, LAS unsigned char* lds, int gw, int NGW, int lane, int wave) {
    LAS bf16* scr = (LAS bf16*)(lds + wave * 16384);
    bf16* KS = (bf16*)(A.ws + WS_KS) + l * KS_L; bf16* VTS = (bf16*)(A.ws + WS_VTS) + l * KS_L; bf16* KW = (bf16*)(A.ws + WS_KW) + l * KW_L; bf16* VTW = (bf16*)(A.ws + WS_VTW) + l * KW_L;
    const float* KVR = (const float*)(A.ws + WS_KVR);
    for (int it = gw; it < 2 * (MP / 16); it += NGW) {
        const int kind = it / (MP / 16), ti = it % (MP / 16);
        const float* src = KVR + ((size_t)(1 + kind) * M + ti * 16) * 256;
        if (kind == 0) kv_tile<16>(src, KS, (size_t)TOTS * 64, VTS, (size_t)64 * TOTS, TOTS, (size_t)ti * 16, scr, lane);
        else           kv_tile<16>(src, KW, (size_t)TOTWP * 64, VTW, (size_t)64 * TOTWP, TOTWP, (size_t)ti * 16, scr, lane);
    }
    for (int it = gw; it < 2 * DB; it += NGW) {
        const int kind = it / DB, seq = it % DB;
        const float* src = KVR + ((size_t)(1 + kind) * M + MP + seq * DS) * 256;
        bf16* Kimg = kind == 0 ? KS : KW; bf16* Vt = kind == 0 ? VTS : VTW;
        const size_t tot = kind == 0 ? TOTS : TOTWP, gp0 = kind == 0 ? (size_t)MP + seq * 2112 + PAST : (size_t)MP + seq * 528 + 512;
        const int cc = 4 * lane, s = cc >> 7, g = (cc >> 6) & 1, d = cc & 63;
#pragma unroll
        for (int t = 0; t < DS; ++t) {
            const f32x4 v = *(const f32x4*)(src + (size_t)t * 256 + cc);
            if (s == 0) { v2u w; w.x = pk2(v[0], v[1]); w.y = pk2(v[2], v[3]); *(v2u*)(Kimg + (size_t)g * tot * 64 + (gp0 + t) * 64 + d) = w; }
            else {
#pragma unroll
                for (int i = 0; i < 4; ++i) Vt[(size_t)g * 64 * tot + (size_t)(d + i) * tot + gp0 + t] = (bf16)f2bf(v[i]);
            }
        }
    }
}

struct KV { bf16x8 k[8]; v4u v[8]; };
__device__ __forceinline__ void k_load(KV& f, const bf16* Kb, int fr, int fq) {
#pragma unroll
    for (int t = 0; t < 4; ++t) { f.k[2 * t] = *(const bf16x8*)(Kb + (size_t)(16 * t + fr) * 64 + 8 * fq); f.k[2 * t + 1] = *(const bf16x8*)(Kb + (size_t)(16 * t + fr) * 64 + 32 + 8 * fq); }
}
__device__ __forceinline__ void v_load(KV& f, const bf16* Vb, size_t pitch, int fr, int fq) {
#pragma unroll
    for (int h = 0; h < 2; ++h)
#pragma unroll
        for (int dt = 0; dt < 4; ++dt) { const bf16* vp = Vb + (size_t)(16 * dt + fr) * pitch + 32 * h + 4 * fq;
            const v2u a = *(const v2u*)vp, b = *(const v2u*)(vp + 16); v4u w; w.x = a.x; w.y = a.y; w.z = b.x; w.w = b.y; f.v[4 * h + dt] = w; }
}
__device__ __forceinline__ void qk_frag(const KV& f, const bf16x8 (&q)[2], f32x4 (&st)[4]) {
#pragma unroll
    for (int t = 0; t < 4; ++t) { f32x4 z = {0.f, 0.f, 0.f, 0.f}; z = MFMA16(f.k[2 * t], q[0], z); st[t] = MFMA16(f.k[2 * t + 1], q[1], z); }
}
__device__ __forceinline__ void pv_frag(const KV& f, const f32x4 (&st)[4], f32x4 (&o)[4]) {
#pragma unroll
    for (int h = 0; h < 2; ++h) {
        v4u pw; pw.x = pk2(st[2 * h][0], st[2 * h][1]); pw.y = pk2(st[2 * h][2], st[2 * h][3]); pw.z = pk2(st[2 * h + 1][0], st[2 * h + 1][1]); pw.w = pk2(st[2 * h + 1][2], st[2 * h + 1][3]);
        const bf16x8 pf = __builtin_bit_cast(bf16x8, pw);
#pragma unroll
        for (int dt = 0; dt < 4; ++dt) o[dt] = MFMA16(__builtin_bit_cast(bf16x8, f.v[4 * h + dt]), pf, o[dt]);
    }
}
__device__ __forceinline__ float xfq_max(float v) { v = fmaxf(v, __shfl_xor(v, 16)); return fmaxf(v, __shfl_xor(v, 32)); }
__device__ __forceinline__ float xfq_sum(float v) { v += __shfl_xor(v, 16); return v + __shfl_xor(v, 32); }
__device__ __forceinline__ float quad_sum(float v) { v += __shfl_xor(v, 1); return v + __shfl_xor(v, 2); }

__device__ __forceinline__ void softmax_pv(const KV& f, f32x4 (&st)[4], f32x4 (&o)[4], float& m, float& ls) {
    float bm = -INFINITY;
#pragma unroll
    for (int t = 0; t < 4; ++t) bm = fmaxf(bm, fmaxf(fmaxf(st[t][0], st[t][1]), fmaxf(st[t][2], st[t][3])));
    bm = xfq_max(bm);
    const float mn = fmaxf(m, bm), sc = __builtin_amdgcn_exp2f(m - mn);
    m = mn; ls *= sc;
#pragma unroll
    for (int dt = 0; dt < 4; ++dt) o[dt] = o[dt] * sc;
#pragma unroll
    for (int t = 0; t < 4; ++t)
#pragma unroll
        for (int i = 0; i < 4; ++i) { const float p = __builtin_amdgcn_exp2f(st[t][i] - mn); st[t][i] = p; ls += p; }
    pv_frag(f, st, o);
}
template <class Br>
__device__ __forceinline__ void run_branch(Br& br, const bf16x8 (&q)[2], int fr, int fq, f32x4 (&o)[4], float& m, float& ls) {
    int j;
    if (!br.first(j)) return;
    KV cur; k_load(cur, br.kp(j), fr, fq); v_load(cur, br.vp(j), br.pitch, fr, fq);
    for (;;) {
        int jn = 0; const bool hn = br.next(jn);
        KV nxt;
        if (hn) { k_load(nxt, br.kp(jn), fr, fq); v_load(nxt, br.vp(jn), br.pitch, fr, fq); }
        f32x4 st[4]; qk_frag(cur, q, st);
        br.mask(st, j);
        softmax_pv(cur, st, o, m, ls);
        if (!hn) break;
        cur = nxt; j = jn;
    }
}
struct BrSel {
    const bf16* K; const bf16* V; size_t pitch; unsigned long long u0, u1, my0, my1; int cur, qpos, fq; const LAS float* bt; float farb;
    __device__ __forceinline__ bool pop(int& j) { if (u0) { j = __builtin_ctzll(u0); u0 &= u0 - 1ull; return true; } if (u1) { j = 64 + __builtin_ctzll(u1); u1 &= u1 - 1ull; return true; } return false; }
    __device__ __forceinline__ bool first(int& j) { return pop(j); }
    __device__ __forceinline__ bool next(int& j) { return pop(j); }
    __device__ __forceinline__ const bf16* kp(int j) const { return K + (size_t)j * 64 * 64; }
    __device__ __forceinline__ const bf16* vp(int j) const { return V + (size_t)j * 64; }
    __device__ __forceinline__ void mask(f32x4 (&st)[4], int j) const {
        const bool mine = j < 64 ? ((my0 >> j) & 1ull) != 0ull : ((my1 >> (j - 64)) & 1ull) != 0ull;
        if (j >= cur - 2) {
#pragma unroll
            for (int t = 0; t < 4; ++t)
#pragma unroll
                for (int i = 0; i < 4; ++i) { const int dist = qpos - (64 * j + 16 * t + 4 * fq + i); st[t][i] = st[t][i] + bt[(!mine || dist < 0) ? 129 : (dist > 128 ? 128 : dist)]; }
        } else {
#pragma unroll
            for (int t = 0; t < 4; ++t)
#pragma unroll
                for (int i = 0; i < 4; ++i) st[t][i] = mine ? st[t][i] + farb : -INFINITY;
        }
    }
};
struct BrWin {
    const bf16* K; const bf16* V; size_t pitch; int jb, cur, qpos, fq; const LAS float* bt;
    __device__ __forceinline__ bool first(int& j) { j = jb; return jb <= cur; }
    __device__ __forceinline__ bool next(int& j) { ++jb; j = jb; return jb <= cur; }
    __device__ __forceinline__ const bf16* kp(int j) const { return K + (long)j * 64 * 64; }
    __device__ __forceinline__ const bf16* vp(int j) const { return V + (long)j * 64; }
    __device__ __forceinline__ void mask(f32x4 (&st)[4], int j) const {
#pragma unroll
        for (int t = 0; t < 4; ++t)
#pragma unroll
            for (int i = 0; i < 4; ++i) { const int dist = qpos - (64 * j + 16 * t + 4 * fq + i); st[t][i] = st[t][i] + bt[(unsigned)dist >= 512u ? 129 : (dist > 128 ? 128 : dist)]; }
    }
};

__device__ __forceinline__ void nsa_tile(CArgs& A, int l, bool smp, int bs, int g, int tq, LAS float* wl, const LAS float* BT, int lane) {
    asm volatile("" : "+v"(lane));
    const int fr = lane & 15, fq = lane >> 4, tl = fr >> 2, rr = fr & 3;
    const int qpos0 = smp ? PAST : 4 * tq, row0 = smp ? MP + bs * DS : bs * SEQ + qpos0;
    const int qpos = qpos0 + tl, cur = qpos0 >> 6, h = g * 4 + rr;
    const size_t sbase = smp ? (size_t)MP + bs * 2112 : (size_t)bs * SEQ;
    const long wbase = smp ? (long)MP + bs * 528 - (PAST - 512) : (long)bs * SEQ;
    const size_t cbase = smp ? (size_t)1024 + bs * 128 : (size_t)bs * 512;
    const bf16* KS = (const bf16*)(A.ws + WS_KS) + l * KS_L + (size_t)g * TOTS * 64; const bf16* VTS = (const bf16*)(A.ws + WS_VTS) + l * KS_L + (size_t)g * 64 * TOTS;
    const bf16* KW = (const bf16*)(A.ws + WS_KW) + l * KW_L + (size_t)g * TOTWP * 64; const bf16* VTW = (const bf16*)(A.ws + WS_VTW) + l * KW_L + (size_t)g * 64 * TOTWP;
    const bf16* KC = (const bf16*)(A.ws + WS_KC) + l * KC_L + (size_t)g * NCB * 64 + cbase * 64; const bf16* VCT = (const bf16*)(A.ws + WS_VCT) + l * KC_L + (size_t)g * 64 * NCB + cbase;
    const LAS float* bt = BT + h * 132;
    const float farb = bt[128];
    bf16x8 q[2];
    {   const bf16* qp = (const bf16*)(A.ws + WS_NQ) + (size_t)(row0 + tl) * 512 + g * 256 + rr * 64 + 8 * fq;
        q[0] = *(const bf16x8*)qp; q[1] = *(const bf16x8*)(qp + 32); }
    const float* gt = (const float*)(A.ws + WS_GATE) + (size_t)(row0 + tl) * 32 + 8 + h * 3;
    const float gc = sigmoidf_(gt[0]), gs = sigmoidf_(gt[1]), gwn = sigmoidf_(gt[2]);
    f32x4 out[4];
#pragma unroll
    for (int dt = 0; dt < 4; ++dt) out[dt] = (f32x4){0.f, 0.f, 0.f, 0.f};
    LAS float* impA = wl;
    LAS float* impB = wl + 544;
    for (int i = lane; i < 1088; i += 64) wl[i] = 0.f;
    LDS_WAIT();

    {
        const int ncv_max = qpos0 + 3 >= 31 ? ((qpos0 + 3 - 31) >> 4) + 1 : 0, nb64 = (ncv_max + 63) >> 6;
        float m = -1.0e30f, ls = 0.f;
        {
            for (int ib = 0; ib < nb64; ++ib) {
                KV cur; k_load(cur, KC + (size_t)ib * 64 * 64, fr, fq);
                f32x4 st[4]; qk_frag(cur, q, st);
                float bm = -INFINITY;
#pragma unroll
                for (int t = 0; t < 4; ++t)
#pragma unroll
                    for (int i = 0; i < 4; ++i) { const int n = 64 * ib + 16 * t + 4 * fq + i; const int dist = qpos - 16 * n - 31;
                        const float s = st[t][i] + bt[dist < 0 ? 129 : (dist > 128 ? 128 : dist)]; st[t][i] = s; bm = fmaxf(bm, s); }
                bm = xfq_max(bm);
                const float mn = fmaxf(m, bm); ls *= __builtin_amdgcn_exp2f(m - mn); m = mn;
#pragma unroll
                for (int t = 0; t < 4; ++t)
#pragma unroll
                    for (int i = 0; i < 4; ++i) ls += __builtin_amdgcn_exp2f(st[t][i] - mn);
            }
        }
        ls = xfq_sum(ls);
        const float inv = ls > 0.f ? 1.f / ls : 0.f;
        f32x4 o[4];
#pragma unroll
        for (int dt = 0; dt < 4; ++dt) o[dt] = (f32x4){0.f, 0.f, 0.f, 0.f};
        {
            for (int ib = 0; ib < nb64; ++ib) {
                KV cur; k_load(cur, KC + (size_t)ib * 64 * 64, fr, fq); v_load(cur, VCT + ib * 64, NCB, fr, fq);
                f32x4 st[4]; qk_frag(cur, q, st);
#pragma unroll
                for (int t = 0; t < 4; ++t) {
#pragma unroll
                    for (int i = 0; i < 4; ++i) { const int n = 64 * ib + 16 * t + 4 * fq + i; const int dist = qpos - 16 * n - 31;
                        st[t][i] = __builtin_amdgcn_exp2f(st[t][i] + bt[dist < 0 ? 129 : (dist > 128 ? 128 : dist)] - m) * inv; }
                    const float s4 = quad_sum((st[t][0] + st[t][1]) + (st[t][2] + st[t][3])), s3 = quad_sum(st[t][3]);
                    const int j0 = 16 * ib + 4 * t + fq;
                    if (rr == 0) { impA[tl * 136 + j0] = s4; impB[tl * 136 + j0 + 1] = s3; }
                }
                pv_frag(cur, st, o);
            }
        }
#pragma unroll
        for (int dt = 0; dt < 4; ++dt) out[dt] = out[dt] + o[dt] * gc;
    }
    LDS_WAIT();
    unsigned long long s0[4], s1[4];
#pragma unroll
    for (int t = 0; t < 4; ++t) topk_sel(impA[t * 136 + lane] + impB[t * 136 + lane], impA[t * 136 + 64 + lane] + impB[t * 136 + 64 + lane], cur, lane, s0[t], s1[t]);
    {
        float m = -1.0e30f, ls = 0.f; f32x4 o[4];
#pragma unroll
        for (int dt = 0; dt < 4; ++dt) o[dt] = (f32x4){0.f, 0.f, 0.f, 0.f};
        BrSel br{KS + sbase * 64, VTS + sbase, (size_t)TOTS, (s0[0] | s0[1]) | (s0[2] | s0[3]), (s1[0] | s1[1]) | (s1[2] | s1[3]),
                 tl == 0 ? s0[0] : (tl == 1 ? s0[1] : (tl == 2 ? s0[2] : s0[3])), tl == 0 ? s1[0] : (tl == 1 ? s1[1] : (tl == 2 ? s1[2] : s1[3])), cur, qpos, fq, bt, farb};
        run_branch(br, q, fr, fq, o, m, ls);
        ls = xfq_sum(ls);
        const float w = ls > 0.f ? gs / ls : 0.f;
#pragma unroll
        for (int dt = 0; dt < 4; ++dt) out[dt] = out[dt] + o[dt] * w;
    }
    {
        float m = -1.0e30f, ls = 0.f; f32x4 o[4];
#pragma unroll
        for (int dt = 0; dt < 4; ++dt) o[dt] = (f32x4){0.f, 0.f, 0.f, 0.f};
        const int lo_blk = smp ? (PAST - 512) >> 6 : 0; int jb = (qpos0 - 511) >> 6; if (jb < lo_blk) jb = lo_blk;
        BrWin br{KW + wbase * 64, VTW + wbase, (size_t)TOTWP, jb, cur, qpos, fq, bt};
        run_branch(br, q, fr, fq, o, m, ls);
        ls = xfq_sum(ls);
        const float w = ls > 0.f ? gwn / ls : 0.f;
#pragma unroll
        for (int dt = 0; dt < 4; ++dt) out[dt] = out[dt] + o[dt] * w;
    }
    bf16* mp = (bf16*)(A.ws + WS_MIX) + (size_t)(row0 + tl) * D + 512 + h * 64 + 4 * fq;
#pragma unroll
    for (int dt = 0; dt < 4; ++dt) { v2u w; w.x = pk2(out[dt][0], out[dt][1]); w.y = pk2(out[dt][2], out[dt][3]); *(v2u*)(mp + 16 * dt) = w; }
}
__device__ __forceinline__ void phase_nsa(CArgs& A, int l, LAS float* wl, const LAS float* BT, int lane, int wave) {
    const int G = gridDim.x, bx = blockIdx.x;
    const bool xmap = (G & 7) == 0;
    const int x = bx & 7, nw = (G >> 3) * NWAVES, ww = (bx >> 3) * NWAVES + wave;
    const int gwv = bx * NWAVES + wave, ngw = G * NWAVES;
    for (int it = 0;; ++it) {
        bool smp; int bs, g, tq;
        if (xmap) {
            const int np = ww < 512 ? 2 * ((512 - ww + nw - 1) / nw) : 0;
            if (it < np) { const int i = ww + nw * (it >> 1), tq2 = (it & 1) ? 1023 - i : i; smp = false; bs = x >> 2; g = (x >> 1) & 1; tq = 2 * tq2 + (x & 1); }
            else { const int t = ww * 8 + x + 8 * nw * (it - np); if (t >= 2 * DB) break; smp = true; bs = t >> 1; g = t & 1; tq = 0; }
        } else {
            const int t = gwv + ngw * it; if (t >= 4 * 2048 + 2 * DB) break;
            if (t < 4 * 2048) { smp = false; bs = t >> 12; g = (t >> 11) & 1; tq = t & 2047; } else { smp = true; bs = (t - 4 * 2048) >> 1; g = t & 1; tq = 0; }
        }
        nsa_tile(A, l, smp, bs, g, tq, wl, BT, lane);
    }
}

__device__ __forceinline__ void phase_m2x(CArgs& A, int l, LAS unsigned char* lds, int tid) {
    LAS float* buf = (LAS float*)lds;
    LAS float* wl = (LAS float*)(lds + 1024);
    LAS float* red = (LAS float*)(lds + 2048);
    LAS bf16* kt = (LAS bf16*)(lds + 8192);
    LAS bf16* vt = (LAS bf16*)(lds + 8192 + 34816);
    const bf16* QKVO = (const bf16*)(A.ws + WS_QKVO);
    const int lane = tid & 63, wave = tid >> 6, fr = lane & 15, fq = lane >> 4;
    for (int unit = blockIdx.x; unit < NUNIT; unit += gridDim.x) {
        const int b = unit >> 7, h = (unit >> 5) & 3, c = unit & 31, r0 = b * SEQ + c * LCH;
        float ig = 0.f, lf = 0.f;
        if (tid < 256) ml_gates(A, l, r0 + tid, h, ig, lf);
        const float F = scan_sum256(lf, buf, tid);
        __syncthreads();
        if (tid == 255) buf[16] = F;
        __syncthreads();
        const float Fend = buf[16];
        const float gl = tid < 256 ? Fend - F + ig : -3.0e38f;
        const float mw = wave_max(gl);
        if (lane == 0) buf[20 + wave] = mw;
        __syncthreads();
        const float mloc = fmaxf(fmaxf(buf[20], buf[21]), fmaxf(buf[22], buf[23]));
        if (tid < 256) wl[tid] = __expf(gl - mloc);
        if (tid == 0) { float* ch = (float*)(A.ws + WS_CHS) + unit * 4; ch[0] = Fend; ch[1] = mloc; }
        f32x4 acc[8];
#pragma unroll
        for (int kt_ = 0; kt_ < 8; ++kt_) acc[kt_] = (f32x4){0.f, 0.f, 0.f, 0.f};
        float dnp = 0.f;
        for (int half = 0; half < 2; ++half) {
            __syncthreads();
            for (int i = tid; i < 4096; i += NTHR) { const int which = i >> 11, oc = (i >> 7) & 15, s = i & 127;
                const v4u x = *(const v4u*)(QKVO + (size_t)(r0 + 128 * half + s) * 2048 + (which ? 1024 : 512) + h * HD + 8 * oc);
                LAS bf16* dst = (which ? vt : kt) + (8 * oc) * 136 + s;
                dst[0] = (bf16)x.x; dst[136] = (bf16)(x.x >> 16); dst[272] = (bf16)x.y; dst[408] = (bf16)(x.y >> 16); dst[544] = (bf16)x.z; dst[680] = (bf16)(x.z >> 16); dst[816] = (bf16)x.w; dst[952] = (bf16)(x.w >> 16); }
            __syncthreads();
#pragma unroll
            for (int ks = 0; ks < 4; ++ks) {
                const int s0 = 32 * ks + 8 * fq;
                const v4u xv = *(const LAS v4u*)(vt + (16 * wave + fr) * 136 + s0);
                const f32x4 w0 = *(const LAS f32x4*)(wl + 128 * half + s0), w1 = *(const LAS f32x4*)(wl + 128 * half + s0 + 4);
                v4u av; av.x = pk2(bflo(xv.x) * w0[0], bfhi(xv.x) * w0[1]); av.y = pk2(bflo(xv.y) * w0[2], bfhi(xv.y) * w0[3]); av.z = pk2(bflo(xv.z) * w1[0], bfhi(xv.z) * w1[1]); av.w = pk2(bflo(xv.w) * w1[2], bfhi(xv.w) * w1[3]);
                const bf16x8 af = __builtin_bit_cast(bf16x8, av);
#pragma unroll
                for (int kt_ = 0; kt_ < 8; ++kt_) { const bf16x8 bfr = *(const LAS bf16x8*)(kt + (16 * kt_ + fr) * 136 + s0); acc[kt_] = MFMA16(af, bfr, acc[kt_]); }
            }
            {   const int k = tid & 127, q = tid >> 7;
#pragma unroll
                for (int e = 0; e < 4; ++e) { const v4u x = *(const LAS v4u*)(kt + k * 136 + 32 * q + 8 * e); const LAS float* w = wl + 128 * half + 32 * q + 8 * e;
                    dnp += bflo(x.x) * w[0] + bfhi(x.x) * w[1] + bflo(x.y) * w[2] + bfhi(x.y) * w[3] + bflo(x.z) * w[4] + bfhi(x.z) * w[5] + bflo(x.w) * w[6] + bfhi(x.w) * w[7]; } }
        }
        float* dct = (float*)(A.ws + WS_DCT) + ((size_t)unit * HD + 16 * wave + 4 * fq) * HD + fr;
#pragma unroll
        for (int kt_ = 0; kt_ < 8; ++kt_)
#pragma unroll
            for (int i = 0; i < 4; ++i) dct[(size_t)i * HD + 16 * kt_] = acc[kt_][i];
        red[(tid >> 7) * 128 + (tid & 127)] = dnp;
        __syncthreads();
        if (tid < HD) ((float*)(A.ws + WS_DN))[unit * HD + tid] = (red[tid] + red[128 + tid]) + (red[256 + tid] + red[384 + tid]);
        __syncthreads();
    }
}

__device__ __forceinline__ void phase_m4x(CArgs& A, int l, LAS unsigned char* lds, int tid) {
    LAS float* buf = (LAS float*)lds;
    LAS float* sa = (LAS float*)(lds + 1024);
    LAS float* smx = sa + 256;
    LAS float* sdec = smx + 256;
    LAS float* sem = sdec + 256;
    LAS bf16* vt = (LAS bf16*)(lds + 8192);
    const bf16* QKVO = (const bf16*)(A.ws + WS_QKVO);
    const int lane = tid & 63, wave = tid >> 6, fr = lane & 15, fq = lane >> 4;
    for (int unit = blockIdx.x; unit < NUNIT; unit += gridDim.x) {
        const int b = unit >> 7, h = (unit >> 5) & 3, c = unit & 31, r0 = b * SEQ + c * LCH;
        float ig = 0.f, lf = 0.f;
        if (tid < 256) ml_gates(A, l, r0 + tid, h, ig, lf);
        const float F = scan_sum256(lf, buf, tid);
        const float a = tid < 256 ? ig - F : -3.0e38f;
        const float cm = scan_max256(a, buf, tid);
        const float m0 = ((const float*)(A.ws + WS_CHS))[unit * 4 + 2];
        if (tid < 256) { const float mx = fmaxf(m0, cm); sa[tid] = a; smx[tid] = mx; sdec[tid] = __expf(m0 - mx); sem[tid] = __expf(-(F + mx)); }
        for (int i = tid; i < 4096; i += NTHR) { const int oc = i >> 8, s = i & 255;
            const v4u x = *(const v4u*)(QKVO + (size_t)(r0 + s) * 2048 + 1024 + h * HD + 8 * oc);
            LAS bf16* dst = vt + (8 * oc) * 264 + s;
            dst[0] = (bf16)x.x; dst[264] = (bf16)(x.x >> 16); dst[528] = (bf16)x.y; dst[792] = (bf16)(x.y >> 16); dst[1056] = (bf16)x.z; dst[1320] = (bf16)(x.z >> 16); dst[1584] = (bf16)x.w; dst[1848] = (bf16)(x.w >> 16); }
        __syncthreads();
        const bf16* ctp = (const bf16*)(A.ws + WS_CTP) + (size_t)unit * HD * HD;
        const float* npv = (const float*)(A.ws + WS_NPV) + unit * HD;
        for (int pass = 0; pass < 2; ++pass) {
            const int sub = pass == 0 ? wave : 15 - wave, t0 = 16 * sub, t = t0 + fr;
            const float mxt = smx[t], dect = sdec[t], emt = sem[t];
            bf16x8 qf[4];
#pragma unroll
            for (int kk = 0; kk < 4; ++kk) qf[kk] = *(const bf16x8*)(QKVO + (size_t)(r0 + t) * 2048 + h * HD + 32 * kk + 8 * fq);
            f32x4 ah[8], ac[8];
#pragma unroll
            for (int v = 0; v < 8; ++v) { ah[v] = (f32x4){0.f, 0.f, 0.f, 0.f}; ac[v] = (f32x4){0.f, 0.f, 0.f, 0.f}; }
            float den = 0.f;
            const int nblk = (t0 + 47) >> 5;
            for (int ib = 0; ib < nblk; ++ib) {
                const int s0 = 32 * ib;
                f32x4 st[2];
#pragma unroll
                for (int j = 0; j < 2; ++j) {
                    f32x4 z = {0.f, 0.f, 0.f, 0.f};
                    const bf16* kp = QKVO + (size_t)(r0 + s0 + 16 * j + fr) * 2048 + 512 + h * HD + 8 * fq;
#pragma unroll
                    for (int kk = 0; kk < 4; ++kk) z = MFMA16(*(const bf16x8*)(kp + 32 * kk), qf[kk], z);
                    const f32x4 a4 = *(const LAS f32x4*)(sa + s0 + 16 * j + 4 * fq);
#pragma unroll
                    for (int i = 0; i < 4; ++i) { const float w = (s0 + 16 * j + 4 * fq + i <= t) ? z[i] * __expf(a4[i] - mxt) : 0.f; z[i] = w; den += w; }
                    st[j] = z;
                }
                v4u pw; pw.x = pk2(st[0][0], st[0][1]); pw.y = pk2(st[0][2], st[0][3]); pw.z = pk2(st[1][0], st[1][1]); pw.w = pk2(st[1][2], st[1][3]);
                const bf16x8 pf = __builtin_bit_cast(bf16x8, pw);
#pragma unroll
                for (int v = 0; v < 8; ++v) { const LAS bf16* vp = vt + (16 * v + fr) * 264 + s0 + 4 * fq;
                    const v2u x = *(const LAS v2u*)vp, y = *(const LAS v2u*)(vp + 16);
                    v4u vw; vw.x = x.x; vw.y = x.y; vw.z = y.x; vw.w = y.y;
                    ah[v] = MFMA16(__builtin_bit_cast(bf16x8, vw), pf, ah[v]); }
            }
            float qn = 0.f;
#pragma unroll
            for (int kk = 0; kk < 4; ++kk) {
                const v4u qx = __builtin_bit_cast(v4u, qf[kk]); const f32x4 n0 = *(const f32x4*)(npv + 32 * kk + 8 * fq), n1 = *(const f32x4*)(npv + 32 * kk + 8 * fq + 4);
                qn += bflo(qx.x) * n0[0] + bfhi(qx.x) * n0[1] + bflo(qx.y) * n0[2] + bfhi(qx.y) * n0[3] + bflo(qx.z) * n1[0] + bfhi(qx.z) * n1[1] + bflo(qx.w) * n1[2] + bfhi(qx.w) * n1[3];
#pragma unroll
                for (int v = 0; v < 8; ++v) ac[v] = MFMA16(*(const bf16x8*)(ctp + (size_t)(16 * v + fr) * HD + 32 * kk + 8 * fq), qf[kk], ac[v]);
            }
            const float dent = xfq_sum(den) + dect * xfq_sum(qn);
            const float rden = 1.f / fmaxf(fabsf(dent), emt);
            float s1 = 0.f;
#pragma unroll
            for (int v = 0; v < 8; ++v) { ah[v] = (ah[v] + ac[v] * dect) * rden; s1 += (ah[v][0] + ah[v][1]) + (ah[v][2] + ah[v][3]); }
            const float mu = xfq_sum(s1) * (1.f / HD);
            float s2 = 0.f;
#pragma unroll
            for (int v = 0; v < 8; ++v) { ah[v] = ah[v] - mu; s2 += (ah[v][0] * ah[v][0] + ah[v][1] * ah[v][1]) + (ah[v][2] * ah[v][2] + ah[v][3] * ah[v][3]); }
            const float rstd = 1.f / sqrtf(xfq_sum(s2) * (1.f / HD) + LN_EPS);
            const bf16* op = QKVO + (size_t)(r0 + t) * 2048 + 1536 + h * HD + 4 * fq;
            bf16* mp = (bf16*)(A.ws + WS_MIX) + (size_t)(r0 + t) * D + h * HD + 4 * fq;
            const float* gp = A.ml_norm_g + l * 512 + h * HD + 4 * fq;
#pragma unroll
            for (int v = 0; v < 8; ++v) { const v2u og = *(const v2u*)(op + 16 * v); const f32x4 gn = *(const f32x4*)(gp + 16 * v);
                v2u w; w.x = pk2(ah[v][0] * rstd * gn[0] * sigmoidf_(bflo(og.x)), ah[v][1] * rstd * gn[1] * sigmoidf_(bfhi(og.x)));
                w.y = pk2(ah[v][2] * rstd * gn[2] * sigmoidf_(bflo(og.y)), ah[v][3] * rstd * gn[3] * sigmoidf_(bfhi(og.y)));
                *(v2u*)(mp + 16 * v) = w; }
        }
        __syncthreads();
    }
}

constexpr int SKP = 72;
constexpr int NG_KB = 0, NG_IMP = 2 * 4 * 64 * SKP * 2, NG_BT = NG_IMP + NWAVES * 1088 * 4, NG_MSK = NG_BT + 8 * 132 * 4, NG_TASK = NG_MSK + NWAVES * 16, NG_JL = NG_TASK + 16, NG_END = NG_JL + 136 * 4;
static_assert(NG_END <= RING_BYTES, "NSA LDS map");
constexpr int CW_NSAQ = 8192;

__device__ __forceinline__ v4u stage_issue(const bf16* src, unsigned pitch, int tid) { const unsigned off = (unsigned)(tid >> 3) * pitch + (unsigned)(tid & 7) * 8u; return *(const v4u*)(src + off); }
__device__ __forceinline__ void stage_commit(LAS bf16* buf, const v4u& r, int tid) { *(LAS v4u*)(buf + (tid >> 3) * SKP + (tid & 7) * 8) = r; }
__device__ __forceinline__ void qk_lds(const LAS bf16* kb, const bf16x8 (&q)[2], int fr, int fq, f32x4 (&st)[4]) {
#pragma unroll
    for (int t = 0; t < 4; ++t) { const LAS bf16* p = kb + (16 * t + fr) * SKP + 8 * fq;
        f32x4 z = {0.f, 0.f, 0.f, 0.f}; z = MFMA16(*(const LAS bf16x8*)p, q[0], z); st[t] = MFMA16(*(const LAS bf16x8*)(p + 32), q[1], z); }
}
__device__ __forceinline__ void pv_lds(const LAS bf16* vb, int fr, int fq, const f32x4 (&st)[4], f32x4 (&o)[4]) {
#pragma unroll
    for (int h = 0; h < 2; ++h) {
        v4u pw; pw.x = pk2(st[2 * h][0], st[2 * h][1]); pw.y = pk2(st[2 * h][2], st[2 * h][3]); pw.z = pk2(st[2 * h + 1][0], st[2 * h + 1][1]); pw.w = pk2(st[2 * h + 1][2], st[2 * h + 1][3]);
        const bf16x8 pf = __builtin_bit_cast(bf16x8, pw);
#pragma unroll
        for (int dt = 0; dt < 4; ++dt) { const LAS bf16* p = vb + (16 * dt + fr) * SKP + 32 * h + 4 * fq;
            const v2u a = *(const LAS v2u*)p, b = *(const LAS v2u*)(p + 16); v4u w; w.x = a.x; w.y = a.y; w.z = b.x; w.w = b.y;
            o[dt] = MFMA16(__builtin_bit_cast(bf16x8, w), pf, o[dt]); }
    }
}
__device__ __forceinline__ void softmax_pv_lds(const LAS bf16* vb, int fr, int fq, f32x4 (&st)[4], float c, f32x4 (&o)[4], float& m, float& ls) {
    float bm = fmaxf(fmaxf(st[0][0], st[0][1]), fmaxf(st[0][2], st[0][3]));
#pragma unroll
    for (int t = 1; t < 4; ++t) bm = fmaxf(bm, fmaxf(fmaxf(st[t][0], st[t][1]), fmaxf(st[t][2], st[t][3])));
    bm = xfq_max(bm + c);
    if (__any(bm > m)) {
        const float mn = fmaxf(m, bm), sc = __builtin_amdgcn_exp2f(m - mn);
        m = mn; ls *= sc;
#pragma unroll
        for (int dt = 0; dt < 4; ++dt) o[dt] = o[dt] * sc;
    }
    const float d = c - m;
#pragma unroll
    for (int t = 0; t < 4; ++t)
#pragma unroll
        for (int i = 0; i < 4; ++i) { const float p = __builtin_amdgcn_exp2f(st[t][i] + d); st[t][i] = p; ls += p; }
    pv_lds(vb, fr, fq, st, o);
}

template <bool HASK, bool HASV, class Addr, class Body>
__device__ __forceinline__ void staged_sweep2(int n, const Addr& ad, Body& body, LAS bf16* sbuf, int tid) {
    if (n <= 0) return;
    constexpr int BLK = 64 * SKP, SET = 4 * BLK;
    {   v4u k0, k1, v0, v1;
        if (HASK) { k0 = ad.k(0, tid); if (1 < n) k1 = ad.k(1, tid); }
        if (HASV) { v0 = ad.v(0, tid); if (1 < n) v1 = ad.v(1, tid); }
        if (HASK) { stage_commit(sbuf, k0, tid); if (1 < n) stage_commit(sbuf + BLK, k1, tid); }
        if (HASV) { stage_commit(sbuf + 2 * BLK, v0, tid); if (1 < n) stage_commit(sbuf + 3 * BLK, v1, tid); } }
    __syncthreads();
    const int nstep = (n + 1) >> 1;
    for (int s = 0; s < nstep; ++s) {
        const int i0 = 2 * s, i2 = i0 + 2, i3 = i0 + 3;
        v4u k0, k1, v0, v1;
        if (i2 < n) { if (HASK) k0 = ad.k(i2, tid); if (HASV) v0 = ad.v(i2, tid); }
        if (i3 < n) { if (HASK) k1 = ad.k(i3, tid); if (HASV) v1 = ad.v(i3, tid); }
        LAS bf16* cur = sbuf + (s & 1) * SET; LAS bf16* nxt = sbuf + ((s & 1) ^ 1) * SET;
        body(i0, cur, cur + 2 * BLK);
        if (i0 + 1 < n) body(i0 + 1, cur + BLK, cur + 3 * BLK);
        if (i2 < n) { if (HASK) stage_commit(nxt, k0, tid); if (HASV) stage_commit(nxt + 2 * BLK, v0, tid); }
        if (i3 < n) { if (HASK) stage_commit(nxt + BLK, k1, tid); if (HASV) stage_commit(nxt + 3 * BLK, v1, tid); }
        __syncthreads();
    }
}
struct AdLin {
    const bf16* K; const bf16* V; unsigned vpitch;
    __device__ __forceinline__ v4u k(int i, int tid) const { return stage_issue(K + (size_t)i * 64 * 64, 64, tid); }
    __device__ __forceinline__ v4u v(int i, int tid) const { return stage_issue(V + (size_t)i * 64, vpitch, tid); }
};
struct AdList {
    const bf16* K; const bf16* V; unsigned vpitch; const LAS int* jl;
    __device__ __forceinline__ v4u k(int i, int tid) const { const int j = __builtin_amdgcn_readfirstlane(jl[i]); return stage_issue(K + (size_t)j * 64 * 64, 64, tid); }
    __device__ __forceinline__ v4u v(int i, int tid) const { const int j = __builtin_amdgcn_readfirstlane(jl[i]); return stage_issue(V + (size_t)j * 64, vpitch, tid); }
};
struct TileCtx { int fr, fq, qposA, qposB, qpos0, cur; const LAS float* bt; float farb; };
struct KF { bf16x8 k[8]; };
struct VF { v4u v[8]; };
__device__ __forceinline__ void kf_load(KF& f, const LAS bf16* kb, int fr, int fq) {
#pragma unroll
    for (int t = 0; t < 4; ++t) { const LAS bf16* p = kb + (16 * t + fr) * SKP + 8 * fq; f.k[2 * t] = *(const LAS bf16x8*)p; f.k[2 * t + 1] = *(const LAS bf16x8*)(p + 32); }
}
__device__ __forceinline__ void vf_load(VF& f, const LAS bf16* vb, int fr, int fq) {
#pragma unroll
    for (int h = 0; h < 2; ++h)
#pragma unroll
        for (int dt = 0; dt < 4; ++dt) { const LAS bf16* p = vb + (16 * dt + fr) * SKP + 32 * h + 4 * fq;
            const v2u a = *(const LAS v2u*)p, b = *(const LAS v2u*)(p + 16); v4u w; w.x = a.x; w.y = a.y; w.z = b.x; w.w = b.y; f.v[4 * h + dt] = w; }
}
__device__ __forceinline__ void qk2(const KF& f, const bf16x8 (&qa)[2], const bf16x8 (&qb)[2], f32x4 (&sa)[4], f32x4 (&sb)[4]) {
#pragma unroll
    for (int t = 0; t < 4; ++t) { const f32x4 z = {0.f, 0.f, 0.f, 0.f};
        sa[t] = MFMA16(f.k[2 * t + 1], qa[1], MFMA16(f.k[2 * t], qa[0], z)); sb[t] = MFMA16(f.k[2 * t + 1], qb[1], MFMA16(f.k[2 * t], qb[0], z)); }
}
__device__ __forceinline__ void pv2(const VF& f, const f32x4 (&sa)[4], const f32x4 (&sb)[4], f32x4 (&oa)[4], f32x4 (&ob)[4]) {
#pragma unroll
    for (int h = 0; h < 2; ++h) {
        v4u pa, pb;
        pa.x = pk2(sa[2 * h][0], sa[2 * h][1]); pa.y = pk2(sa[2 * h][2], sa[2 * h][3]); pa.z = pk2(sa[2 * h + 1][0], sa[2 * h + 1][1]); pa.w = pk2(sa[2 * h + 1][2], sa[2 * h + 1][3]);
        pb.x = pk2(sb[2 * h][0], sb[2 * h][1]); pb.y = pk2(sb[2 * h][2], sb[2 * h][3]); pb.z = pk2(sb[2 * h + 1][0], sb[2 * h + 1][1]); pb.w = pk2(sb[2 * h + 1][2], sb[2 * h + 1][3]);
        const bf16x8 fa = __builtin_bit_cast(bf16x8, pa), fb = __builtin_bit_cast(bf16x8, pb);
#pragma unroll
        for (int dt = 0; dt < 4; ++dt) { const bf16x8 vv = __builtin_bit_cast(bf16x8, f.v[4 * h + dt]); oa[dt] = MFMA16(vv, fa, oa[dt]); ob[dt] = MFMA16(vv, fb, ob[dt]); }
    }
}
__device__ __forceinline__ float max16(const f32x4 (&st)[4]) {
    float bm = fmaxf(fmaxf(st[0][0], st[0][1]), fmaxf(st[0][2], st[0][3]));
#pragma unroll
    for (int t = 1; t < 4; ++t) bm = fmaxf(bm, fmaxf(fmaxf(st[t][0], st[t][1]), fmaxf(st[t][2], st[t][3])));
    return bm;
}
__device__ __forceinline__ void softmax_pv2(const LAS bf16* vb, int fr, int fq, f32x4 (&sa)[4], f32x4 (&sb)[4], float ca, float cb, f32x4 (&oa)[4], f32x4 (&ob)[4], float (&m)[2], float (&ls)[2]) {
    float ba = max16(sa) + ca, bb = max16(sb) + cb;
    ba = fmaxf(ba, __shfl_xor(ba, 16)); bb = fmaxf(bb, __shfl_xor(bb, 16)); ba = fmaxf(ba, __shfl_xor(ba, 32)); bb = fmaxf(bb, __shfl_xor(bb, 32));
    const float ma = fmaxf(m[0], ba), mb = fmaxf(m[1], bb), xa = __builtin_amdgcn_exp2f(m[0] - ma), xb = __builtin_amdgcn_exp2f(m[1] - mb);
    m[0] = ma; m[1] = mb; ls[0] *= xa; ls[1] *= xb;
#pragma unroll
    for (int dt = 0; dt < 4; ++dt) { oa[dt] = oa[dt] * xa; ob[dt] = ob[dt] * xb; }
    const float da = ca - ma, db = cb - mb;
#pragma unroll
    for (int t = 0; t < 4; ++t)
#pragma unroll
        for (int i = 0; i < 4; ++i) { const float pa = __builtin_amdgcn_exp2f(sa[t][i] + da), pb = __builtin_amdgcn_exp2f(sb[t][i] + db); sa[t][i] = pa; sb[t][i] = pb; ls[0] += pa; ls[1] += pb; }
    VF vf; vf_load(vf, vb, fr, fq);
    pv2(vf, sa, sb, oa, ob);
}
__device__ __forceinline__ void qk1(const KF& f, const bf16x8 (&q)[2], f32x4 (&st)[4]) {
#pragma unroll
    for (int t = 0; t < 4; ++t) { const f32x4 z = {0.f, 0.f, 0.f, 0.f}; st[t] = MFMA16(f.k[2 * t + 1], q[1], MFMA16(f.k[2 * t], q[0], z)); }
}
__device__ __forceinline__ void softmax_pv1(const LAS bf16* vb, int fr, int fq, f32x4 (&st)[4], float c, f32x4 (&o)[4], float& m, float& ls) {
    float bm = max16(st) + c;
    bm = fmaxf(bm, __shfl_xor(bm, 16)); bm = fmaxf(bm, __shfl_xor(bm, 32));
    const float mn = fmaxf(m, bm), x = __builtin_amdgcn_exp2f(m - mn);
    m = mn; ls *= x;
#pragma unroll
    for (int dt = 0; dt < 4; ++dt) o[dt] = o[dt] * x;
    const float d = c - mn;
#pragma unroll
    for (int t = 0; t < 4; ++t)
#pragma unroll
        for (int i = 0; i < 4; ++i) { const float p = __builtin_amdgcn_exp2f(st[t][i] + d); st[t][i] = p; ls += p; }
    pv_lds(vb, fr, fq, st, o);
}
struct BodyCmpStat2 {
    const bf16x8 (&qa)[2]; const bf16x8 (&qb)[2]; const TileCtx& c; float (&ml)[2]; float (&lsl)[2];
    __device__ __forceinline__ void operator()(int ib, const LAS bf16* kb, const LAS bf16*) {
        KF kf; kf_load(kf, kb, c.fr, c.fq);
        f32x4 sa[4], sb[4]; qk2(kf, qa, qb, sa, sb);
        if (c.qpos0 - 16 * (64 * ib + 63) - 31 >= 128) {
#pragma unroll
            for (int t = 0; t < 4; ++t) { sa[t] = sa[t] + c.farb; sb[t] = sb[t] + c.farb; }
        } else {
#pragma unroll
            for (int t = 0; t < 4; ++t)
#pragma unroll
                for (int i = 0; i < 4; ++i) { const int n = 64 * ib + 16 * t + 4 * c.fq + i; const int da = c.qposA - 16 * n - 31, db = c.qposB - 16 * n - 31;
                    sa[t][i] += c.bt[da < 0 ? 129 : (da > 128 ? 128 : da)]; sb[t][i] += c.bt[db < 0 ? 129 : (db > 128 ? 128 : db)]; }
        }
        const float ma = fmaxf(ml[0], max16(sa)), mb = fmaxf(ml[1], max16(sb));
        lsl[0] *= __builtin_amdgcn_exp2f(ml[0] - ma); lsl[1] *= __builtin_amdgcn_exp2f(ml[1] - mb); ml[0] = ma; ml[1] = mb;
#pragma unroll
        for (int t = 0; t < 4; ++t)
#pragma unroll
            for (int i = 0; i < 4; ++i) { lsl[0] += __builtin_amdgcn_exp2f(sa[t][i] - ma); lsl[1] += __builtin_amdgcn_exp2f(sb[t][i] - mb); }
    }
};
struct BodyCmpProb2 {
    const bf16x8 (&qa)[2]; const bf16x8 (&qb)[2]; const TileCtx& c; f32x4 (&oa)[4]; f32x4 (&ob)[4]; float m0, m1, inv0, inv1; LAS float* imp; int tl, rr;
    __device__ __forceinline__ void operator()(int ib, const LAS bf16* kb, const LAS bf16* vb) {
        KF kf; kf_load(kf, kb, c.fr, c.fq);
        f32x4 sa[4], sb[4]; qk2(kf, qa, qb, sa, sb);
        if (c.qpos0 - 16 * (64 * ib + 63) - 31 >= 128) {
            const float da = c.farb - m0, db = c.farb - m1;
#pragma unroll
            for (int t = 0; t < 4; ++t)
#pragma unroll
                for (int i = 0; i < 4; ++i) { sa[t][i] = __builtin_amdgcn_exp2f(sa[t][i] + da) * inv0; sb[t][i] = __builtin_amdgcn_exp2f(sb[t][i] + db) * inv1; }
        } else {
#pragma unroll
            for (int t = 0; t < 4; ++t)
#pragma unroll
                for (int i = 0; i < 4; ++i) { const int n = 64 * ib + 16 * t + 4 * c.fq + i; const int da = c.qposA - 16 * n - 31, db = c.qposB - 16 * n - 31;
                    sa[t][i] = __builtin_amdgcn_exp2f(sa[t][i] + c.bt[da < 0 ? 129 : (da > 128 ? 128 : da)] - m0) * inv0;
                    sb[t][i] = __builtin_amdgcn_exp2f(sb[t][i] + c.bt[db < 0 ? 129 : (db > 128 ? 128 : db)] - m1) * inv1; }
        }
#pragma unroll
        for (int t = 0; t < 4; ++t) {
            const float a4 = quad_sum((sa[t][0] + sa[t][1]) + (sa[t][2] + sa[t][3])), a3 = quad_sum(sa[t][3]), b4 = quad_sum((sb[t][0] + sb[t][1]) + (sb[t][2] + sb[t][3])), b3 = quad_sum(sb[t][3]);
            const int j0 = 16 * ib + 4 * t + c.fq;
            if (rr == 0) { LAS float* ip = imp + tl * 136 + j0;
                __hip_atomic_fetch_add(ip, a4, __ATOMIC_RELAXED, __HIP_MEMORY_SCOPE_WORKGROUP); __hip_atomic_fetch_add(ip + 1, a3, __ATOMIC_RELAXED, __HIP_MEMORY_SCOPE_WORKGROUP);
                __hip_atomic_fetch_add(ip + 4 * 136, b4, __ATOMIC_RELAXED, __HIP_MEMORY_SCOPE_WORKGROUP); __hip_atomic_fetch_add(ip + 4 * 136 + 1, b3, __ATOMIC_RELAXED, __HIP_MEMORY_SCOPE_WORKGROUP); }
        }
        VF vf; vf_load(vf, vb, c.fr, c.fq);
        pv2(vf, sa, sb, oa, ob);
    }
};
struct BodySel2 {
    const bf16x8 (&qa)[2]; const bf16x8 (&qb)[2]; const TileCtx& c; f32x4 (&oa)[4]; f32x4 (&ob)[4]; float (&m)[2]; float (&ls)[2]; const LAS int* jl;
    unsigned long long wu0a, wu1a, wu0b, wu1b, my0a, my1a, my0b, my1b;
    __device__ __forceinline__ void operator()(int i, const LAS bf16* kb, const LAS bf16* vb) {
        const int j = __builtin_amdgcn_readfirstlane(jl[i]);
        const bool hasa = j < 64 ? ((wu0a >> j) & 1ull) != 0ull : ((wu1a >> (j - 64)) & 1ull) != 0ull, hasb = j < 64 ? ((wu0b >> j) & 1ull) != 0ull : ((wu1b >> (j - 64)) & 1ull) != 0ull;
        if (!(hasa || hasb)) return;
        const bool minea = j < 64 ? ((my0a >> j) & 1ull) != 0ull : ((my1a >> (j - 64)) & 1ull) != 0ull, mineb = j < 64 ? ((my0b >> j) & 1ull) != 0ull : ((my1b >> (j - 64)) & 1ull) != 0ull;
        const bool near = j >= c.cur - 2;
        if (hasa && hasb) {
            KF kf; kf_load(kf, kb, c.fr, c.fq);
            f32x4 sa[4], sb[4]; qk2(kf, qa, qb, sa, sb);
            float ca = minea ? c.farb : -INFINITY, cb = mineb ? c.farb : -INFINITY;
            if (near) {
                ca = minea ? 0.f : -INFINITY; cb = mineb ? 0.f : -INFINITY;
#pragma unroll
                for (int t = 0; t < 4; ++t)
#pragma unroll
                    for (int e = 0; e < 4; ++e) { const int key = 64 * j + 16 * t + 4 * c.fq + e; const int da = c.qposA - key, db = c.qposB - key;
                        sa[t][e] += c.bt[da < 0 ? 129 : (da > 128 ? 128 : da)]; sb[t][e] += c.bt[db < 0 ? 129 : (db > 128 ? 128 : db)]; }
            }
            softmax_pv2(vb, c.fr, c.fq, sa, sb, ca, cb, oa, ob, m, ls);
        } else {
            const bool mine = hasa ? minea : mineb; const int qpos = hasa ? c.qposA : c.qposB;
            f32x4 st[4];
            if (hasa) qk_lds(kb, qa, c.fr, c.fq, st); else qk_lds(kb, qb, c.fr, c.fq, st);
            float cc = mine ? c.farb : -INFINITY;
            if (near) {
                cc = mine ? 0.f : -INFINITY;
#pragma unroll
                for (int t = 0; t < 4; ++t)
#pragma unroll
                    for (int e = 0; e < 4; ++e) { const int d1 = qpos - (64 * j + 16 * t + 4 * c.fq + e); st[t][e] += c.bt[d1 < 0 ? 129 : (d1 > 128 ? 128 : d1)]; }
            }
            if (hasa) softmax_pv1(vb, c.fr, c.fq, st, cc, oa, m[0], ls[0]); else softmax_pv1(vb, c.fr, c.fq, st, cc, ob, m[1], ls[1]);
        }
    }
};
struct BodyWin2 {
    const bf16x8 (&qa)[2]; const bf16x8 (&qb)[2]; const TileCtx& c; f32x4 (&oa)[4]; f32x4 (&ob)[4]; float (&m)[2]; float (&ls)[2]; int j0;
    __device__ __forceinline__ void operator()(int i, const LAS bf16* kb, const LAS bf16* vb) {
        const int j = j0 + i;
        if (c.qpos0 + 7 - 64 * j < 0 || c.qpos0 - (64 * j + 63) >= 512) return;
        KF kf; kf_load(kf, kb, c.fr, c.fq);
        f32x4 sa[4], sb[4]; qk2(kf, qa, qb, sa, sb);
        float ca = c.farb, cb = c.farb;
        const bool interior = (c.qpos0 + 7 - 64 * j < 512) && (c.qpos0 - (64 * j + 63) >= 128);
        if (!interior) {
            ca = 0.f; cb = 0.f;
#pragma unroll
            for (int t = 0; t < 4; ++t)
#pragma unroll
                for (int e = 0; e < 4; ++e) { const int key = 64 * j + 16 * t + 4 * c.fq + e; const int da = c.qposA - key, db = c.qposB - key;
                    sa[t][e] += c.bt[(unsigned)da >= 512u ? 129 : (da > 128 ? 128 : da)]; sb[t][e] += c.bt[(unsigned)db >= 512u ? 129 : (db > 128 ? 128 : db)]; }
        }
        softmax_pv2(vb, c.fr, c.fq, sa, sb, ca, cb, oa, ob, m, ls);
    }
};

__device__ __forceinline__ void nsa_group(CArgs& A, int l, int b, int g, int tg, LAS unsigned char* lds, int tid) {
    asm volatile("" : "+v"(tid));
    const int lane = tid & 63, wave = tid >> 6, fr = lane & 15, fq = lane >> 4, tl = fr >> 2, rr = fr & 3;
    LAS bf16* sbuf = (LAS bf16*)(lds + NG_KB);
    LAS float* imp = (LAS float*)(lds + NG_IMP) + wave * 1088; const LAS float* BT = (const LAS float*)(lds + NG_BT);
    LAS unsigned long long* msk = (LAS unsigned long long*)(lds + NG_MSK);
    LAS int* jl = (LAS int*)(lds + NG_JL);
    const int qpos0 = 64 * tg + 8 * wave, cur = tg, row0 = b * SEQ + qpos0, h = g * 4 + rr;
    const LAS float* bt = BT + h * 132;
    const TileCtx cx{fr, fq, qpos0 + tl, qpos0 + 4 + tl, qpos0, cur, bt, bt[128]};
    bf16x8 qa[2], qb[2];
    {   const bf16* qp = (const bf16*)(A.ws + WS_NQ) + (size_t)(row0 + tl) * 512 + g * 256 + rr * 64 + 8 * fq;
        qa[0] = *(const bf16x8*)qp; qa[1] = *(const bf16x8*)(qp + 32); qb[0] = *(const bf16x8*)(qp + 4 * 512); qb[1] = *(const bf16x8*)(qp + 4 * 512 + 32); }
    f32x4 outa[4], outb[4];
    for (int i = lane; i < 1088; i += 64) imp[i] = 0.f;

    {
        const int nb64 = (4 * tg + 3 + 63) >> 6;
        const AdLin ad{(const bf16*)(A.ws + WS_KC) + l * KC_L + (size_t)g * NCB * 64 + (size_t)b * 512 * 64, (const bf16*)(A.ws + WS_VCT) + l * KC_L + (size_t)g * 64 * NCB + (size_t)b * 512, (unsigned)NCB};
        float ml[2] = {-1.0e30f, -1.0e30f}, lsl[2] = {0.f, 0.f};
        { BodyCmpStat2 bd{qa, qb, cx, ml, lsl}; staged_sweep2<true, false>(nb64, ad, bd, sbuf, tid); }
        const float m0 = xfq_max(ml[0]), m1 = xfq_max(ml[1]);
        const float l0 = xfq_sum(lsl[0] * __builtin_amdgcn_exp2f(ml[0] - m0)), l1 = xfq_sum(lsl[1] * __builtin_amdgcn_exp2f(ml[1] - m1));
        f32x4 oa[4], ob[4];
#pragma unroll
        for (int dt = 0; dt < 4; ++dt) { oa[dt] = (f32x4){0.f, 0.f, 0.f, 0.f}; ob[dt] = (f32x4){0.f, 0.f, 0.f, 0.f}; }
        { BodyCmpProb2 bd{qa, qb, cx, oa, ob, m0, m1, l0 > 0.f ? 1.f / l0 : 0.f, l1 > 0.f ? 1.f / l1 : 0.f, imp, tl, rr}; staged_sweep2<true, true>(nb64, ad, bd, sbuf, tid); }
        const float* gt = (const float*)(A.ws + WS_GATE) + (size_t)(row0 + tl) * 32 + 8 + h * 3;
        const float ga = sigmoidf_(gt[0]), gb = sigmoidf_(gt[4 * 32]);
#pragma unroll
        for (int dt = 0; dt < 4; ++dt) { outa[dt] = oa[dt] * ga; outb[dt] = ob[dt] * gb; }
    }
    unsigned long long s0[8], s1[8];
#pragma unroll
    for (int t = 0; t < 8; ++t) topk_sel(imp[t * 136 + lane], imp[t * 136 + 64 + lane], cur, lane, s0[t], s1[t]);
    const unsigned long long wu0a = (s0[0] | s0[1]) | (s0[2] | s0[3]), wu1a = (s1[0] | s1[1]) | (s1[2] | s1[3]), wu0b = (s0[4] | s0[5]) | (s0[6] | s0[7]), wu1b = (s1[4] | s1[5]) | (s1[6] | s1[7]);
    const unsigned long long my0a = tl == 0 ? s0[0] : (tl == 1 ? s0[1] : (tl == 2 ? s0[2] : s0[3])), my1a = tl == 0 ? s1[0] : (tl == 1 ? s1[1] : (tl == 2 ? s1[2] : s1[3]));
    const unsigned long long my0b = tl == 0 ? s0[4] : (tl == 1 ? s0[5] : (tl == 2 ? s0[6] : s0[7])), my1b = tl == 0 ? s1[4] : (tl == 1 ? s1[5] : (tl == 2 ? s1[6] : s1[7]));
    if (lane == 0) { msk[2 * wave] = wu0a | wu0b; msk[2 * wave + 1] = wu1a | wu1b; }
    __syncthreads();
    unsigned long long gu0 = 0ull, gu1 = 0ull;
#pragma unroll
    for (int w = 0; w < NWAVES; ++w) { gu0 |= msk[2 * w]; gu1 |= msk[2 * w + 1]; }
    gu0 = __builtin_amdgcn_readfirstlane((unsigned)gu0) | ((unsigned long long)__builtin_amdgcn_readfirstlane((unsigned)(gu0 >> 32)) << 32);
    gu1 = __builtin_amdgcn_readfirstlane((unsigned)gu1) | ((unsigned long long)__builtin_amdgcn_readfirstlane((unsigned)(gu1 >> 32)) << 32);
    const int nsel0 = __popcll(gu0), nsel = nsel0 + __popcll(gu1);
    if (wave == 0) {
        const unsigned long long below = (1ull << lane) - 1ull;
        if ((gu0 >> lane) & 1ull) jl[__popcll(gu0 & below)] = lane;
        if ((gu1 >> lane) & 1ull) jl[nsel0 + __popcll(gu1 & below)] = 64 + lane;
    }
    __syncthreads();
    const float* gt = (const float*)(A.ws + WS_GATE) + (size_t)(row0 + tl) * 32 + 8 + h * 3;
    {
        float m[2] = {-1.0e30f, -1.0e30f}, ls[2] = {0.f, 0.f}; f32x4 oa[4], ob[4];
#pragma unroll
        for (int dt = 0; dt < 4; ++dt) { oa[dt] = (f32x4){0.f, 0.f, 0.f, 0.f}; ob[dt] = (f32x4){0.f, 0.f, 0.f, 0.f}; }
        const AdList ad{(const bf16*)(A.ws + WS_KS) + l * KS_L + (size_t)g * TOTS * 64 + (size_t)b * SEQ * 64, (const bf16*)(A.ws + WS_VTS) + l * KS_L + (size_t)g * 64 * TOTS + (size_t)b * SEQ, (unsigned)TOTS, jl};
        { BodySel2 bd{qa, qb, cx, oa, ob, m, ls, jl, wu0a, wu1a, wu0b, wu1b, my0a, my1a, my0b, my1b}; staged_sweep2<true, true>(nsel, ad, bd, sbuf, tid); }
        const float la = xfq_sum(ls[0]), lb = xfq_sum(ls[1]);
        const float wa = la > 0.f ? sigmoidf_(gt[1]) / la : 0.f, wb = lb > 0.f ? sigmoidf_(gt[4 * 32 + 1]) / lb : 0.f;
#pragma unroll
        for (int dt = 0; dt < 4; ++dt) { outa[dt] = outa[dt] + oa[dt] * wa; outb[dt] = outb[dt] + ob[dt] * wb; }
    }
    {
        float m[2] = {-1.0e30f, -1.0e30f}, ls[2] = {0.f, 0.f}; f32x4 oa[4], ob[4];
#pragma unroll
        for (int dt = 0; dt < 4; ++dt) { oa[dt] = (f32x4){0.f, 0.f, 0.f, 0.f}; ob[dt] = (f32x4){0.f, 0.f, 0.f, 0.f}; }
        int j0 = (64 * tg - 511) >> 6; if (j0 < 0) j0 = 0;
        const AdLin ad{(const bf16*)(A.ws + WS_KW) + l * KW_L + (size_t)g * TOTWP * 64 + ((size_t)b * SEQ + (size_t)j0 * 64) * 64, (const bf16*)(A.ws + WS_VTW) + l * KW_L + (size_t)g * 64 * TOTWP + (size_t)b * SEQ + (size_t)j0 * 64, (unsigned)TOTWP};
        { BodyWin2 bd{qa, qb, cx, oa, ob, m, ls, j0}; staged_sweep2<true, true>(cur - j0 + 1, ad, bd, sbuf, tid); }
        const float la = xfq_sum(ls[0]), lb = xfq_sum(ls[1]);
        const float wa = la > 0.f ? sigmoidf_(gt[2]) / la : 0.f, wb = lb > 0.f ? sigmoidf_(gt[4 * 32 + 2]) / lb : 0.f;
#pragma unroll
        for (int dt = 0; dt < 4; ++dt) { outa[dt] = outa[dt] + oa[dt] * wa; outb[dt] = outb[dt] + ob[dt] * wb; }
    }
    bf16* mp = (bf16*)(A.ws + WS_MIX) + (size_t)(row0 + tl) * D + 512 + h * 64 + 4 * fq;
#pragma unroll
    for (int dt = 0; dt < 4; ++dt) { v2u w; w.x = pk2(outa[dt][0], outa[dt][1]); w.y = pk2(outa[dt][2], outa[dt][3]); *(v2u*)(mp + 16 * dt) = w;
        v2u w2; w2.x = pk2(outb[dt][0], outb[dt][1]); w2.y = pk2(outb[dt][2], outb[dt][3]); *(v2u*)(mp + 4 * D + 16 * dt) = w2; }
}

__device__ __forceinline__ void phase_nsa2(CArgs& A, int l, int rep, LAS unsigned char* lds, int tid) {
    const int lane = tid & 63, wave = tid >> 6;
    LAS float* btl = (LAS float*)(lds + NG_BT);
    LAS int* tw = (LAS int*)(lds + NG_TASK);
    for (int i = tid; i < 8 * 132; i += NTHR) btl[i] = ((const float*)(A.ws + WS_BT))[i];
    unsigned* qh = (unsigned*)(A.ws + WS_CTL) + CW_NSAQ + (l * 2 + rep) * 5 * 64;
    const int own = (blockIdx.x & 7) >> 1;
    for (int qi = 0; qi < 5; ++qi) {
        const int qsel = qi == 0 ? 4 : (qi == 1 ? own : ((own + qi - 1) & 3));
        const int qlen = qsel == 4 ? 2 * DB / NWAVES : 128;
        for (;;) {
            __syncthreads();
            if (tid == 0) tw[0] = (int)__hip_atomic_fetch_add(qh + qsel * 64, 1u, __ATOMIC_RELAXED, __HIP_MEMORY_SCOPE_AGENT);
            __syncthreads();
            const int t = tw[0];
            if (t >= qlen) break;
            if (qsel < 4) nsa_group(A, l, qsel >> 1, qsel & 1, 127 - t, lds, tid);
            else { const int tt = t * NWAVES + wave; nsa_tile(A, l, true, tt >> 1, tt & 1, 0, (LAS float*)(lds + NG_IMP) + wave * 1088, btl, lane); }
        }
    }
}

constexpr int PH_PER_LAYER = 9, PH_L0 = 3, N_PHASES = PH_L0 + DEPTH * PH_PER_LAYER;
#ifndef REP_MASK
#define REP_MASK 0
#endif
__device__ __forceinline__ int rep_count(int b) { int n = (((REP_MASK) >> b) & 1) + 1; asm volatile("" : "+s"(n)); return n; }
#if REP_MASK
#define REPS(b) _Pragma("unroll 1") for (int rep_ = 0, nrep_ = rep_count(b); rep_ < nrep_; ++rep_)
#else
#define REPS(b) for (int rep_ = 0; rep_ < 1; ++rep_)
#endif
#ifndef MK_PER_PHASE
#define MK_PER_PHASE 0
#endif

__device__ __forceinline__ int fresh_tid(int wave_s) { int lane = __builtin_amdgcn_mbcnt_hi(~0u, __builtin_amdgcn_mbcnt_lo(~0u, 0u)); asm volatile("" : "+v"(lane)); return wave_s * 64 + lane; }
__device__ __forceinline__ CArgs* kargs() { unsigned long long p = (unsigned long long)__builtin_amdgcn_kernarg_segment_ptr(); asm volatile("" : "+s"(p)); return (CArgs*)p; }
#define A (*kargs())
#define IN(k) (lo <= (k) && (k) < hi)
#define SEAM(k) do { if (IN(k) && IN((k) + 1)) xcd_barrier(bar); } while (0)
template <int l>
__device__ __forceinline__ void layer_phases(LAS unsigned char* lds, const XcdBarrier& bar, int wave_s, int G, int NGW, int lo, int hi) {
    unsigned char* ws = A.ws;
    float* const ADA = (float*)(ws + WS_ADA);
    float* const X = (float*)(ws + WS_X);
    float* const Z = (float*)(ws + WS_Z);
    bf16* const U = (bf16*)(ws + WS_U);
        const int pb_ = PH_L0 + l * PH_PER_LAYER;
        const float* adal = ADA + (size_t)l * NCOND * 6144;
        const float* xa = l == 0 ? A.x_prompt : X; const float* xb = l == 0 ? A.x_sample : X + (size_t)MP * D;
        if (IN(pb_ + 0)) {
            const int tid = fresh_tid(wave_s), lane = tid & 63, wave = __builtin_amdgcn_readfirstlane(tid >> 6), gw = blockIdx.x * NWAVES + wave; (void)lane; (void)gw;
            {
                pg8::Gemm g{U, (const bf16*)(ws + WS_WIN) + (size_t)l * NINP * D, D, D, D};
                pg8::StaticOrder S; S.init(M, NINP, G, (int)blockIdx.x);
                EpiInProj E{(bf16*)(ws + WS_QKVO), (bf16*)(ws + WS_NQ), (float*)(ws + WS_GATE), (float*)(ws + WS_KVR), (bf16*)(ws + WS_XC) + (size_t)l * 4 * XCP * 64, A.out, l};
                REPS(8) pg8::gemm_phase<EpiInProj, pg8::StaticOrder, true, true>(lds, g, S, E, tid);
            }
            if (l == 0) {
                __syncthreads();
                pg8::Gemm g{(const bf16*)(ws + WS_XC), (const bf16*)(ws + WS_W1), 2048, 1024, 2048};
                CmpOrder S{G, (int)blockIdx.x, 0, DEPTH, 4, 64};
                EpiCmpHid E{(bf16*)(ws + WS_HID), (const float*)(ws + WS_B1)};
                REPS(14) pg8::gemm_phase<EpiCmpHid, CmpOrder, true, true>(lds, g, S, E, tid);
            }
        }
        SEAM(pb_ + 0);
        if (IN(pb_ + 1)) {
            const int tid = fresh_tid(wave_s), lane = tid & 63, wave = __builtin_amdgcn_readfirstlane(tid >> 6), gw = blockIdx.x * NWAVES + wave; (void)lane; (void)gw;
            {
                SgCmpHid E{(bf16*)(ws + WS_HID) + (size_t)l * 4 * NCB * 256, (const float*)(ws + WS_B1) + l * 2 * 256};
                REPS(12) small_gemm(((const bf16*)(ws + WS_XC)) + (size_t)l * 4 * XCP * 64, (size_t)XCP * 64, 1024, ((const bf16*)(ws + WS_W1)) + (size_t)l * 2 * 256 * 2048, (size_t)256 * 2048, 2048, 2048, 4, 1024, 256, E, lds, tid);
            }
            REPS(1) { phase_m2x(A, l, lds, tid);
            __syncthreads();
            prep_layer_images(A, l, lds, gw, NGW, lane, wave); __syncthreads(); }
            if (l == 0) phase_cmp2(A, 0, DEPTH, 1024, NCB - 1024, gw, NGW, lane);
        }
        SEAM(pb_ + 1);
        if (IN(pb_ + 2)) {
            const int tid = fresh_tid(wave_s), lane = tid & 63, wave = __builtin_amdgcn_readfirstlane(tid >> 6), gw = blockIdx.x * NWAVES + wave; (void)lane; (void)gw;
            REPS(2) phase_m3(A, l, tid);
            phase_cmp2(A, l, 1, 0, 1024, gw, NGW, lane);
        }
        SEAM(pb_ + 2);
        if (IN(pb_ + 3)) {
            const int tid = fresh_tid(wave_s), lane = tid & 63, wave = __builtin_amdgcn_readfirstlane(tid >> 6), gw = blockIdx.x * NWAVES + wave; (void)lane; (void)gw;
            REPS(3) { phase_m4x(A, l, lds, tid);
            __syncthreads(); }
            REPS(4) { phase_mls(A, l, lds, tid);
            __syncthreads(); }
            REPS(5) phase_nsa2(A, l, rep_, lds, tid);
        }
        SEAM(pb_ + 3);
        if (IN(pb_ + 4)) {
            const int tid = fresh_tid(wave_s), lane = tid & 63, wave = __builtin_amdgcn_readfirstlane(tid >> 6), gw = blockIdx.x * NWAVES + wave; (void)lane; (void)gw;
            pg8::Gemm g{(const bf16*)(ws + WS_MIX), (const bf16*)(ws + WS_WOUT) + (size_t)l * D * D, D, D, D};
            pg8::StaticOrder S; S.init(MP, D, G, (int)blockIdx.x);
            EpiResid E{xa, xb, adal + 2048, Z};
            REPS(9) pg8::gemm_phase<EpiResid, pg8::StaticOrder, true, true>(lds, g, S, E, tid);
            REPS(13) { SgResid E2{xb, adal + 2048, Z}; small_gemm(((const bf16*)(ws + WS_MIX)) + (size_t)MP * D, 0, D, (const bf16*)(ws + WS_WOUT) + (size_t)l * D * D, 0, D, D, 1, MS, D, E2, lds, tid); }
        }
        SEAM(pb_ + 4);
        if (IN(pb_ + 5)) {
            const int tid = fresh_tid(wave_s), lane = tid & 63, wave = __builtin_amdgcn_readfirstlane(tid >> 6), gw = blockIdx.x * NWAVES + wave; (void)lane; (void)gw;
            REPS(6) for (int r = gw; r < M; r += NGW) {
                const float* ad = adal + (size_t)cond_of_row(r) * 6144;
                ln_row(Z + (size_t)r * D, A.ln_g + (size_t)(l * 2 + 0) * D, A.ln_b + (size_t)(l * 2 + 0) * D, X + (size_t)r * D, ad + 3072, ad + 4096, U + (size_t)r * D, lane);
            }
        }
        SEAM(pb_ + 5);
        if (IN(pb_ + 6)) {
            const int tid = fresh_tid(wave_s), lane = tid & 63, wave = __builtin_amdgcn_readfirstlane(tid >> 6), gw = blockIdx.x * NWAVES + wave; (void)lane; (void)gw;
            pg8::Gemm g{U, (const bf16*)(ws + WS_WUP) + (size_t)l * FF * D, D, D, D};
            pg8::StaticOrder S; S.init(MP, FF, G, (int)blockIdx.x);
            EpiRelu2 E{(bf16*)(ws + WS_H)};
            REPS(10) pg8::gemm_phase<EpiRelu2, pg8::StaticOrder, true, true>(lds, g, S, E, tid);
            REPS(13) { SgRelu2 E2{(bf16*)(ws + WS_H)}; small_gemm(U + (size_t)MP * D, 0, D, (const bf16*)(ws + WS_WUP) + (size_t)l * FF * D, 0, D, D, 1, MS, FF, E2, lds, tid); }
        }
        SEAM(pb_ + 6);
        if (IN(pb_ + 7)) {
            const int tid = fresh_tid(wave_s), lane = tid & 63, wave = __builtin_amdgcn_readfirstlane(tid >> 6), gw = blockIdx.x * NWAVES + wave; (void)lane; (void)gw;
            pg8::Gemm g{(const bf16*)(ws + WS_H), (const bf16*)(ws + WS_WDN) + (size_t)l * D * FF, FF, FF, FF};
            pg8::StaticOrder S; S.init(MP, D, G, (int)blockIdx.x);
            EpiResid E{X, X + (size_t)MP * D, adal + 5120, Z};
            REPS(11) pg8::gemm_phase<EpiResid, pg8::StaticOrder, true, true>(lds, g, S, E, tid);
            REPS(13) { SgResid E2{X + (size_t)MP * D, adal + 5120, Z}; small_gemm(((const bf16*)(ws + WS_H)) + (size_t)MP * FF, 0, FF, (const bf16*)(ws + WS_WDN) + (size_t)l * D * FF, 0, FF, FF, 1, MS, D, E2, lds, tid); }
        }
        SEAM(pb_ + 7);
        if (IN(pb_ + 8)) {
            const int tid = fresh_tid(wave_s), lane = tid & 63, wave = __builtin_amdgcn_readfirstlane(tid >> 6), gw = blockIdx.x * NWAVES + wave; (void)lane; (void)gw;
            const bool last = l == DEPTH - 1;
            REPS(6) for (int r = gw; r < M; r += NGW) {
                const float* ad = adal + (size_t)NCOND * 6144 + (size_t)cond_of_row(r) * 6144;
                float* xo = last ? (r < MP ? A.out + O_YP + (size_t)r * D : A.out + O_YS + (size_t)(r - MP) * D) : X + (size_t)r * D;
                ln_row(Z + (size_t)r * D, A.ln_g + (size_t)(l * 2 + 1) * D, A.ln_b + (size_t)(l * 2 + 1) * D, xo, ad, ad + 1024, last ? (bf16*)nullptr : U + (size_t)r * D, lane);
            }
        }
        SEAM(pb_ + 8);
    }
__global__ void __launch_bounds__(NTHR, 2) fwd_kernel(Args A_unused) {
    extern __shared__ __attribute__((aligned(16))) unsigned char lds_raw[];
    LAS unsigned char* lds = (LAS unsigned char*)lds_raw;
    const int G = gridDim.x, NGW = G * NWAVES, wave_s = __builtin_amdgcn_readfirstlane(threadIdx.x >> 6);
    unsigned char* ws = A.ws;
    for (int u = threadIdx.x; u < (LDS_BYTES - LDSCTL_OFF) / 4; u += NTHR) ((LAS unsigned*)(lds + LDSCTL_OFF))[u] = 0u;
    __syncthreads();
    XcdBarrier bar; bar.bar = (unsigned*)(ws + WS_CTL) + CW_BAR; bar.x = 0; bar.st = nullptr;
    if (!MK_PER_PHASE) bar = xcd_barrier_post((unsigned*)(ws + WS_CTL) + CW_BAR, (volatile LAS unsigned*)(lds + MISC_OFF) + 8);
    const int lo = A.ph_lo, hi = A.ph_hi;

    float* const ADA = (float*)(ws + WS_ADA);
    float* const X = (float*)(ws + WS_X);
    float* const Z = (float*)(ws + WS_Z);
    bf16* const U = (bf16*)(ws + WS_U);

    if (IN(0)) { const int tid = fresh_tid(wave_s), lane = tid & 63, wave = __builtin_amdgcn_readfirstlane(tid >> 6), gw = blockIdx.x * NWAVES + wave;
        REPS(7) { phase_ada(A, lds, tid); } __syncthreads();
        REPS(0) { phase_p0a(A, lds, gw, NGW, lane, wave); prep_cache_images(A, lds, gw, NGW, lane, wave); } }
    SEAM(0);
    if (IN(2)) {
        const int tid = fresh_tid(wave_s), lane = tid & 63, wave = __builtin_amdgcn_readfirstlane(tid >> 6), gw = blockIdx.x * NWAVES + wave;
        b1_reduce(A, tid);
        for (int r = gw; r < M; r += NGW) {
            const float* ad = ADA + (size_t)cond_of_row(r) * 6144;
            mod_row(r < MP ? A.x_prompt + (size_t)r * D : A.x_sample + (size_t)(r - MP) * D, ad, ad + 1024, U + (size_t)r * D, lane);
        }
    }
    SEAM(2);

    layer_phases<0>(lds, bar, wave_s, G, NGW, lo, hi);
    layer_phases<1>(lds, bar, wave_s, G, NGW, lo, hi);
    static_assert(DEPTH == 2, "two layers");
#undef IN
#undef SEAM
#undef A
}

extern "C" void kernel_launch(void* const* d_in, const int* in_sizes, int n_in, void* d_out, int out_size, void* d_ws, size_t ws_size, hipStream_t stream) {
    static int grid = 0;
    if (grid == 0) {
        if (n_in != 25 || (size_t)out_size != O_END || ws_size < WS_END) { fprintf(stderr, "kernel_launch: unexpected shapes: n_in %d out %d (want %zu) ws %zu (want >= %zu)\n", n_in, out_size, (size_t)O_END, ws_size, (size_t)WS_END); grid = -1; return; }
        int dev = 0, cus = 0, per_cu = 0;
        if (hipGetDevice(&dev) != hipSuccess || hipDeviceGetAttribute(&cus, hipDeviceAttributeMultiprocessorCount, dev) != hipSuccess) { grid = -1; return; }
        if (hipFuncSetAttribute((const void*)fwd_kernel, hipFuncAttributeMaxDynamicSharedMemorySize, LDS_BYTES) != hipSuccess) { fprintf(stderr, "kernel_launch: hipFuncSetAttribute failed\n"); grid = -1; return; }
        if (hipOccupancyMaxActiveBlocksPerMultiprocessor(&per_cu, (const void*)fwd_kernel, NTHR, LDS_BYTES) != hipSuccess || per_cu < 1) fprintf(stderr, "kernel_launch: occupancy query reports %d blocks per CU\n", per_cu);
        (void)hipGetLastError();
        grid = cus;
    }
    if (grid < 0) return;
    (void)hipMemsetAsync((char*)d_ws + WS_CTL, 0, CTL_ZERO_BYTES, stream);
    Args a{};
    a.x_prompt = (const float*)d_in[0]; a.x_sample = (const float*)d_in[1]; a.cache_cmp = (const float*)d_in[2]; a.cache_slc = (const float*)d_in[3]; a.cache_win = (const float*)d_in[4];
    a.st_C = (const float*)d_in[5]; a.st_n = (const float*)d_in[6]; a.st_m = (const float*)d_in[7]; a.page_table = (const int*)d_in[8]; a.c_prompt = (const float*)d_in[9]; a.c_sample = (const float*)d_in[10];
    a.w_ada = (const float*)d_in[11]; a.b_ada = (const float*)d_in[12]; a.w_in = (const float*)d_in[13]; a.b_gate = (const float*)d_in[14]; a.ml_norm_g = (const float*)d_in[15]; a.cmp_pe = (const float*)d_in[16];
    a.cmp_w1 = (const float*)d_in[17]; a.cmp_w2 = (const float*)d_in[18]; a.rel_bias = (const float*)d_in[19]; a.w_out = (const float*)d_in[20]; a.ln_g = (const float*)d_in[21]; a.ln_b = (const float*)d_in[22];
    a.w_up = (const float*)d_in[23]; a.w_down = (const float*)d_in[24];
    a.out = (float*)d_out; a.ws = (unsigned char*)d_ws;
#if MK_PER_PHASE
    for (int ph = 0; ph < N_PHASES; ++ph) { a.ph_lo = ph; a.ph_hi = ph + 1; hipLaunchKernelGGL(fwd_kernel, dim3(grid), dim3(NTHR), LDS_BYTES, stream, a); }
#else
    a.ph_lo = 0; a.ph_hi = N_PHASES;
    hipLaunchKernelGGL(fwd_kernel, dim3(grid), dim3(NTHR), LDS_BYTES, stream, a);
#endif
    const hipError_t le = hipPeekAtLastError();
    if (le != hipSuccess) fprintf(stderr, "kernel_launch: launch failed: %s\n", hipGetErrorName(le));
}
```

Baseline: 3.352 ms.

## Store residual pre-LN in bf16, tile V-transpose images, widen weight transposes

Several independent changes land together. The pre-LayerNorm residual buffer Z becomes bf16 instead of fp32, halving its write and read traffic at some cost in precision. The transposed V images (compressed, selected and window) move from a full-length row pitch to 64x64 tiles so each V block is contiguous, and the window stride grows to 576 to keep sample blocks tile-aligned. The weight transpose uses vectorised f32x4 loads over 32x64 tiles, and the window-cache copy to the output is folded into the kv_tile pass to drop a separate sweep. A REP_MASK debug path is added but stays off by default.

```diff
diff --git a/kernel.hip b/kernel.hip
--- a/kernel.hip
+++ b/kernel.hip
@@ -149,6 +149,10 @@
 }
 }
 
+#ifndef REP_MASK
+#define REP_MASK 0
+#endif
+
 constexpr int D = 1024, BATCH = 2, SEQ = 8192, DEPTH = 2, DB = 128, DS = 4, PAST = 2048, PAGE = 128, NPG = 16, NPHYS = 2560;
 constexpr int MP = BATCH * SEQ, MS = DB * DS, M = MP + MS;
 constexpr int NINP = 3584, FF = 4096, NCOND = BATCH + DB;
@@ -186,8 +190,8 @@
 constexpr size_t WS_KS   = WS_CKV  + al1m((size_t)DEPTH * 4 * NCB * 64 * 4);
 constexpr size_t WS_VTS  = WS_KS   + al1m((size_t)DEPTH * 2 * (MP + DB * 2112) * 64 * 2 + 65536);
 constexpr size_t WS_KW   = WS_VTS  + al1m((size_t)DEPTH * 2 * (MP + DB * 2112) * 64 * 2 + 65536);
-constexpr size_t WS_VTW  = WS_KW   + al1m((size_t)DEPTH * 2 * (MP + DB * 528 + 64) * 64 * 2 + 65536);
-constexpr size_t WS_KC   = WS_VTW  + al1m((size_t)DEPTH * 2 * (MP + DB * 528 + 64) * 64 * 2 + 65536);
+constexpr size_t WS_VTW  = WS_KW   + al1m((size_t)DEPTH * 2 * (MP + DB * 576 + 64) * 64 * 2 + 65536);
+constexpr size_t WS_KC   = WS_VTW  + al1m((size_t)DEPTH * 2 * (MP + DB * 576 + 64) * 64 * 2 + 65536);
 constexpr size_t WS_VCT  = WS_KC   + al1m((size_t)DEPTH * 2 * NCB * 64 * 2 + 65536);
 constexpr size_t WS_W2T  = WS_VCT  + al1m((size_t)DEPTH * 2 * NCB * 64 * 2 + 65536);
 constexpr size_t WS_MIX  = WS_W2T  + al1m(65536);
@@ -358,7 +362,7 @@
 
 struct EpiResid {
     static constexpr bool PERM = true, AFTER_DRAIN = false;
-    const float* xa; const float* xb; const float* gate; float* Z;
+    const float* xa; const float* xb; const float* gate; bf16* Z;
     __device__ __forceinline__ void operator()(const f32x4 (&acc)[2][2][4][2], const pg8::Unit& u, int wr, int wc, int fr, int fq) const {
         const int row0 = u.pm * 256 + wr * 64 + fr, col0 = u.pn * 256 + wc * 32 + 8 * fq;
 #pragma unroll
@@ -368,13 +372,14 @@
                 const int r = row0 + ai * 128 + m * 16;
                 const float* xr = (r < MP ? xa + (size_t)r * D : xb + (size_t)(r - MP) * D) + col0;
                 const float* gr = gate + (size_t)cond_of_row(r) * 6144 + col0;
-                float* zr = Z + (size_t)r * D + col0;
+                bf16* zr = Z + (size_t)r * D + col0;
 #pragma unroll
                 for (int bj = 0; bj < 2; ++bj) {
                     const f32x4 x0 = *(const f32x4*)(xr + bj * 128), x1 = *(const f32x4*)(xr + bj * 128 + 4);
                     const f32x4 g0 = *(const f32x4*)(gr + bj * 128), g1 = *(const f32x4*)(gr + bj * 128 + 4);
-                    *(f32x4*)(zr + bj * 128) = x0 * ALPHA + g0 * acc[ai][bj][m][0];
-                    *(f32x4*)(zr + bj * 128 + 4) = x1 * ALPHA + g1 * acc[ai][bj][m][1];
+                    const f32x4 z0 = x0 * ALPHA + g0 * acc[ai][bj][m][0], z1 = x1 * ALPHA + g1 * acc[ai][bj][m][1];
+                    v4u w; w.x = pk2(z0[0], z0[1]); w.y = pk2(z0[2], z0[3]); w.z = pk2(z1[0], z1[1]); w.w = pk2(z1[2], z1[3]);
+                    *(v4u*)(zr + bj * 128) = w;
                 }
             }
     }
@@ -484,12 +489,13 @@
     }
 }
 struct SgResid {
-    const float* xb; const float* gate; float* Z;
+    const float* xb; const float* gate; bf16* Z;
     __device__ __forceinline__ int bsel(int) const { return 0; }
     __device__ __forceinline__ void operator()(int, int rl, int c, const f32x4& acc) const {
         const int r = MP + rl;
         const f32x4 x = *(const f32x4*)(xb + (size_t)rl * D + c), gg = *(const f32x4*)(gate + (size_t)cond_of_row(r) * 6144 + c);
-        *(f32x4*)(Z + (size_t)r * D + c) = x * ALPHA + gg * acc;
+        const f32x4 z = x * ALPHA + gg * acc; v2u w; w.x = pk2(z[0], z[1]); w.y = pk2(z[2], z[3]);
+        *(v2u*)(Z + (size_t)r * D + c) = w;
     }
 };
 struct SgRelu2 {
@@ -521,16 +527,19 @@
 
 template <class CM>
 __device__ __forceinline__ void transpose_item(const float* W, int ldw, int K, bf16* WT, LAS float* scr, int item, int nblk, int lane, const CM& cm) {
-    const int kb = item / nblk, nb = item % nblk, k0 = 64 * kb, n0 = 32 * nb;
-    const int sc = cm.col(n0 + (lane & 31)); const float scl = cm.scl(n0 + (lane & 31));
-#pragma unroll 8
-    for (int i = 0; i < 32; ++i) { const int kk = 2 * i + (lane >> 5); scr[kk * 33 + (lane & 31)] = sc >= 0 ? W[(size_t)(k0 + kk) * ldw + sc] * scl : 0.f; }
+    const int kb = item / nblk, nb = item % nblk, k0 = 32 * kb, n0 = 64 * nb, c4 = (lane & 15) * 4;
+    const int sc = cm.col(n0 + c4); const float scl = cm.scl(n0 + c4);
+    f32x4 v[8];
+#pragma unroll
+    for (int i = 0; i < 8; ++i) { const int kk = 4 * i + (lane >> 4); v[i] = sc >= 0 ? *(const f32x4*)(W + (size_t)(k0 + kk) * ldw + sc) : (f32x4){0.f, 0.f, 0.f, 0.f}; }
+#pragma unroll
+    for (int i = 0; i < 8; ++i) { const int kk = 4 * i + (lane >> 4); LAS float* p = scr + kk * 65 + c4; p[0] = v[i][0] * scl; p[1] = v[i][1] * scl; p[2] = v[i][2] * scl; p[3] = v[i][3] * scl; }
     LDS_WAIT();
-    const int c = lane & 7;
-#pragma unroll
-    for (int j = 0; j < 4; ++j) { const int n = (lane >> 3) + 8 * j; const LAS float* s = scr + (8 * c) * 33 + n;
-        v4u o; o.x = pk2(s[0 * 33], s[1 * 33]); o.y = pk2(s[2 * 33], s[3 * 33]); o.z = pk2(s[4 * 33], s[5 * 33]); o.w = pk2(s[6 * 33], s[7 * 33]);
-        *(v4u*)(WT + (size_t)(n0 + n) * K + k0 + 8 * c) = o; }
+    const LAS float* s = scr + lane;
+#pragma unroll
+    for (int c = 0; c < 4; ++c) {
+        v4u o; o.x = pk2(s[(8 * c + 0) * 65], s[(8 * c + 1) * 65]); o.y = pk2(s[(8 * c + 2) * 65], s[(8 * c + 3) * 65]); o.z = pk2(s[(8 * c + 4) * 65], s[(8 * c + 5) * 65]); o.w = pk2(s[(8 * c + 6) * 65], s[(8 * c + 7) * 65]);
+        *(v4u*)(WT + (size_t)(n0 + lane) * K + k0 + 8 * c) = o; }
     LDS_WAIT();
 }
 struct CmId { __device__ __forceinline__ int col(int n) const { return n; } __device__ __forceinline__ float scl(int) const { return 1.f; } };
@@ -553,12 +562,12 @@
     constexpr int I_L = I_IN + I_OUT + I_UP + I_DN + 2 * I_W1;
     for (int it = gw; it < DEPTH * I_L; it += NGW) {
         const int l = it / I_L; int r = it % I_L;
-        if (r < I_IN) { transpose_item(A.w_in + (size_t)l * D * 3360, 3360, D, (bf16*)(ws + WS_WIN) + (size_t)l * NINP * D, scr, r, 112, lane, CmIn{}); continue; } r -= I_IN;
-        if (r < I_OUT) { transpose_item(A.w_out + (size_t)l * D * D, D, D, (bf16*)(ws + WS_WOUT) + (size_t)l * D * D, scr, r, 32, lane, CmId{}); continue; } r -= I_OUT;
-        if (r < I_UP) { transpose_item(A.w_up + (size_t)l * D * FF, FF, D, (bf16*)(ws + WS_WUP) + (size_t)l * FF * D, scr, r, 128, lane, CmId{}); continue; } r -= I_UP;
-        if (r < I_DN) { transpose_item(A.w_down + (size_t)l * FF * D, D, FF, (bf16*)(ws + WS_WDN) + (size_t)l * D * FF, scr, r, 32, lane, CmId{}); continue; } r -= I_DN;
+        if (r < I_IN) { transpose_item(A.w_in + (size_t)l * D * 3360, 3360, D, (bf16*)(ws + WS_WIN) + (size_t)l * NINP * D, scr, r, 56, lane, CmIn{}); continue; } r -= I_IN;
+        if (r < I_OUT) { transpose_item(A.w_out + (size_t)l * D * D, D, D, (bf16*)(ws + WS_WOUT) + (size_t)l * D * D, scr, r, 16, lane, CmId{}); continue; } r -= I_OUT;
+        if (r < I_UP) { transpose_item(A.w_up + (size_t)l * D * FF, FF, D, (bf16*)(ws + WS_WUP) + (size_t)l * FF * D, scr, r, 64, lane, CmId{}); continue; } r -= I_UP;
+        if (r < I_DN) { transpose_item(A.w_down + (size_t)l * FF * D, D, FF, (bf16*)(ws + WS_WDN) + (size_t)l * D * FF, scr, r, 16, lane, CmId{}); continue; } r -= I_DN;
         const int s = r / I_W1; r %= I_W1;
-        transpose_item(A.cmp_w1 + (size_t)(l * 2 + s) * 2048 * 256, 256, 2048, (bf16*)(ws + WS_W1) + (size_t)(l * 2 + s) * 256 * 2048, scr, r, 8, lane, CmId{});
+        transpose_item(A.cmp_w1 + (size_t)(l * 2 + s) * 2048 * 256, 256, 2048, (bf16*)(ws + WS_W1) + (size_t)(l * 2 + s) * 256 * 2048, scr, r, 4, lane, CmId{});
     }
     for (int it = gw; it < DEPTH * DB * NPG * 2; it += NGW) {
         const int half = it & 1, pg = (it >> 1) & 15, seq = (it >> 5) & 127, l = it >> 12;
@@ -569,14 +578,6 @@
 #pragma unroll 16
         for (int sl = 0; sl < 64; ++sl) { const f32x4 v = *(const f32x4*)(src + (size_t)sl * 256); v2u w; w.x = pk2(v[0], v[1]); w.y = pk2(v[2], v[3]); *(v2u*)(dst + (size_t)sl * 64) = w; }
     }
-    for (int it = gw; it < DEPTH * DB * 8; it += NGW) {
-        const int ch = it & 7, ls = it >> 3;
-        const float* src = A.cache_win + ((size_t)ls * 512 + 4 + ch * 64) * 256 + 4 * lane;
-        float* dst = A.out + O_WINS + ((size_t)ls * 512 + ch * 64) * 256 + 4 * lane;
-        const int n = ch == 7 ? 60 : 64;
-#pragma unroll 12
-        for (int i = 0; i < n; ++i) *(f32x4*)(dst + (size_t)i * 256) = *(const f32x4*)(src + (size_t)i * 256);
-    }
     for (int it = gw; it < 8; it += NGW) {
         float* BT = (float*)(ws + WS_BT) + it * 132;
         for (int dd = lane; dd < 132; dd += 64) BT[dd] = dd <= 128 ? A.rel_bias[rel_bucket_dev(dd) * 8 + it] * 1.4426950408889634f : -INFINITY;
@@ -632,10 +633,10 @@
         v2u w; w.x = pk2(x[0] * (1.f + b[0]) + a[0], x[1] * (1.f + b[1]) + a[1]); w.y = pk2(x[2] * (1.f + b[2]) + a[2], x[3] * (1.f + b[3]) + a[3]);
         *(v2u*)(urow + c) = w; }
 }
-__device__ __forceinline__ void ln_row(const float* zrow, const float* g, const float* b, float* xout, const float* sh, const float* sc, bf16* urow, int lane) {
+__device__ __forceinline__ void ln_row(const bf16* zrow, const float* g, const float* b, float* xout, const float* sh, const float* sc, bf16* urow, int lane) {
     f32x4 v[4]; float s = 0.f;
 #pragma unroll
-    for (int j = 0; j < 4; ++j) { v[j] = *(const f32x4*)(zrow + 4 * lane + 256 * j); s += (v[j][0] + v[j][1]) + (v[j][2] + v[j][3]); }
+    for (int j = 0; j < 4; ++j) { const v2u z = *(const v2u*)(zrow + 4 * lane + 256 * j); v[j][0] = bflo(z.x); v[j][1] = bfhi(z.x); v[j][2] = bflo(z.y); v[j][3] = bfhi(z.y); s += (v[j][0] + v[j][1]) + (v[j][2] + v[j][3]); }
     const float mean = wave_sum(s) * (1.f / D); float s2 = 0.f;
 #pragma unroll
     for (int j = 0; j < 4; ++j) { v[j] = v[j] - mean; s2 += (v[j][0] * v[j][0] + v[j][1] * v[j][1]) + (v[j][2] * v[j][2] + v[j][3] * v[j][3]); }
@@ -923,9 +924,9 @@
 #pragma unroll
             for (int dt = 0; dt < 4; ++dt) { v2u w; w.x = pk2(acc[dt][0], acc[dt][1]); w.y = pk2(acc[dt][2], acc[dt][3]); *(v2u*)(o + 16 * dt) = w; }
         } else {
-            bf16* o = (bf16*)(A.ws + WS_VCT) + ((size_t)(l * 2 + g) * 64 + fr) * NCB + R0 + 4 * fq;
-#pragma unroll
-            for (int dt = 0; dt < 4; ++dt) { v2u w; w.x = pk2(acc[dt][0], acc[dt][1]); w.y = pk2(acc[dt][2], acc[dt][3]); *(v2u*)(o + (size_t)dt * 16 * NCB) = w; }
+            bf16* o = (bf16*)(A.ws + WS_VCT) + (size_t)(l * 2 + g) * 64 * NCB + (size_t)(R0 >> 6) * 4096 + fr * 64 + (R0 & 63) + 4 * fq;
+#pragma unroll
+            for (int dt = 0; dt < 4; ++dt) { v2u w; w.x = pk2(acc[dt][0], acc[dt][1]); w.y = pk2(acc[dt][2], acc[dt][3]); *(v2u*)(o + dt * 16 * 64) = w; }
         }
     }
 }
@@ -956,15 +957,16 @@
 
 typedef short bf16x8 __attribute__((ext_vector_type(8)));
 #define MFMA16(a, b, c) __builtin_amdgcn_mfma_f32_16x16x32_bf16((a), (b), (c), 0, 0, 0)
-constexpr int TOTS = MP + DB * 2112, TOTW = MP + DB * 528, TOTWP = TOTW + 64;
+constexpr int TOTS = MP + DB * 2112, WSTR = 576, TOTW = MP + DB * WSTR, TOTWP = TOTW + 64;
 constexpr size_t KS_L = (size_t)2 * TOTS * 64, KW_L = (size_t)2 * TOTWP * 64, KC_L = (size_t)2 * NCB * 64;
 
 template <int NP>
-__device__ __forceinline__ void kv_tile(const float* src, bf16* Kimg, size_t kgs, bf16* Vt, size_t vgs, size_t vpitch, size_t gp0, LAS bf16* scr, int lane) {
+__device__ __forceinline__ void kv_tile(const float* src, bf16* Kimg, size_t kgs, bf16* Vt, size_t vgs, size_t vpitch, size_t gp0, LAS bf16* scr, int lane, float* cdst = nullptr, int cskip = 0) {
     const int cc = 4 * lane, s = cc >> 7, g = (cc >> 6) & 1, d = cc & 63;
 #pragma unroll 16
     for (int sl = 0; sl < NP; ++sl) {
         const f32x4 v = *(const f32x4*)(src + (size_t)sl * 256 + cc);
+        if (cdst && sl >= cskip) *(f32x4*)(cdst + (size_t)sl * 256 + cc) = v;
         v2u w; w.x = pk2(v[0], v[1]); w.y = pk2(v[2], v[3]);
         if (s == 0) *(v2u*)(Kimg + (size_t)g * kgs + (gp0 + sl) * 64 + d) = w;
         else *(LAS v2u*)(scr + sl * 128 + (cc - 128)) = w;
@@ -973,7 +975,7 @@
 #pragma unroll
     for (int g2 = 0; g2 < 2; ++g2) {
         const int gd = lane + 64 * g2;
-        bf16* dst = Vt + (size_t)g2 * vgs + (size_t)lane * vpitch + gp0;
+        bf16* dst = Vt + (size_t)g2 * vgs + (gp0 >> 6) * 4096 + (size_t)lane * 64 + (gp0 & 63);
 #pragma unroll
         for (int oc = 0; oc < NP / 8; ++oc) {
             const LAS bf16* p = scr + (8 * oc) * 128 + gd;
@@ -997,7 +999,8 @@
     for (int it = gw; it < DEPTH * DB * 8; it += NGW) {
         const int ti = it & 7, ls = it >> 3, seq = ls & 127, l = ls >> 7;
         const float* src = A.cache_win + ((size_t)ls * 512 + ti * 64) * 256;
-        kv_tile64(src, KW + l * KW_L, (size_t)TOTWP * 64, VTW + l * KW_L, (size_t)64 * TOTWP, TOTWP, (size_t)MP + seq * 528 + ti * 64, scr, lane);
+        kv_tile64(src, KW + l * KW_L, (size_t)TOTWP * 64, VTW + l * KW_L, (size_t)64 * TOTWP, TOTWP, (size_t)MP + seq * WSTR + ti * 64, scr, lane,
+                  A.out + O_WINS + ((size_t)ls * 512 + ti * 64) * 256 - 4 * 256, ti == 0 ? 4 : 0);
     }
 }
 __device__ __forceinline__ void prep_layer_images(CArgs& A, int l, LAS unsigned char* lds, int gw, int NGW, int lane, int wave) {
@@ -1014,7 +1017,7 @@
         const int kind = it / DB, seq = it % DB;
         const float* src = KVR + ((size_t)(1 + kind) * M + MP + seq * DS) * 256;
         bf16* Kimg = kind == 0 ? KS : KW; bf16* Vt = kind == 0 ? VTS : VTW;
-        const size_t tot = kind == 0 ? TOTS : TOTWP, gp0 = kind == 0 ? (size_t)MP + seq * 2112 + PAST : (size_t)MP + seq * 528 + 512;
+        const size_t tot = kind == 0 ? TOTS : TOTWP, gp0 = kind == 0 ? (size_t)MP + seq * 2112 + PAST : (size_t)MP + seq * WSTR + 512;
         const int cc = 4 * lane, s = cc >> 7, g = (cc >> 6) & 1, d = cc & 63;
 #pragma unroll
         for (int t = 0; t < DS; ++t) {
@@ -1022,7 +1025,7 @@
             if (s == 0) { v2u w; w.x = pk2(v[0], v[1]); w.y = pk2(v[2], v[3]); *(v2u*)(Kimg + (size_t)g * tot * 64 + (gp0 + t) * 64 + d) = w; }
             else {
 #pragma unroll
-                for (int i = 0; i < 4; ++i) Vt[(size_t)g * 64 * tot + (size_t)(d + i) * tot + gp0 + t] = (bf16)f2bf(v[i]);
+                for (int i = 0; i < 4; ++i) Vt[(size_t)g * 64 * tot + ((gp0 + t) >> 6) * 4096 + (size_t)(d + i) * 64 + ((gp0 + t) & 63)] = (bf16)f2bf(v[i]);
             }
         }
     }
@@ -1094,7 +1097,7 @@
     __device__ __forceinline__ bool first(int& j) { return pop(j); }
     __device__ __forceinline__ bool next(int& j) { return pop(j); }
     __device__ __forceinline__ const bf16* kp(int j) const { return K + (size_t)j * 64 * 64; }
-    __device__ __forceinline__ const bf16* vp(int j) const { return V + (size_t)j * 64; }
+    __device__ __forceinline__ const bf16* vp(int j) const { return V + (size_t)j * 4096; }
     __device__ __forceinline__ void mask(f32x4 (&st)[4], int j) const {
         const bool mine = j < 64 ? ((my0 >> j) & 1ull) != 0ull : ((my1 >> (j - 64)) & 1ull) != 0ull;
         if (j >= cur - 2) {
@@ -1115,7 +1118,7 @@
     __device__ __forceinline__ bool first(int& j) { j = jb; return jb <= cur; }
     __device__ __forceinline__ bool next(int& j) { ++jb; j = jb; return jb <= cur; }
     __device__ __forceinline__ const bf16* kp(int j) const { return K + (long)j * 64 * 64; }
-    __device__ __forceinline__ const bf16* vp(int j) const { return V + (long)j * 64; }
+    __device__ __forceinline__ const bf16* vp(int j) const { return V + (long)j * 4096; }
     __device__ __forceinline__ void mask(f32x4 (&st)[4], int j) const {
 #pragma unroll
         for (int t = 0; t < 4; ++t)
@@ -1130,11 +1133,11 @@
     const int qpos0 = smp ? PAST : 4 * tq, row0 = smp ? MP + bs * DS : bs * SEQ + qpos0;
     const int qpos = qpos0 + tl, cur = qpos0 >> 6, h = g * 4 + rr;
     const size_t sbase = smp ? (size_t)MP + bs * 2112 : (size_t)bs * SEQ;
-    const long wbase = smp ? (long)MP + bs * 528 - (PAST - 512) : (long)bs * SEQ;
+    const long wbase = smp ? (long)MP + bs * WSTR - (PAST - 512) : (long)bs * SEQ;
     const size_t cbase = smp ? (size_t)1024 + bs * 128 : (size_t)bs * 512;
     const bf16* KS = (const bf16*)(A.ws + WS_KS) + l * KS_L + (size_t)g * TOTS * 64; const bf16* VTS = (const bf16*)(A.ws + WS_VTS) + l * KS_L + (size_t)g * 64 * TOTS;
     const bf16* KW = (const bf16*)(A.ws + WS_KW) + l * KW_L + (size_t)g * TOTWP * 64; const bf16* VTW = (const bf16*)(A.ws + WS_VTW) + l * KW_L + (size_t)g * 64 * TOTWP;
-    const bf16* KC = (const bf16*)(A.ws + WS_KC) + l * KC_L + (size_t)g * NCB * 64 + cbase * 64; const bf16* VCT = (const bf16*)(A.ws + WS_VCT) + l * KC_L + (size_t)g * 64 * NCB + cbase;
+    const bf16* KC = (const bf16*)(A.ws + WS_KC) + l * KC_L + (size_t)g * NCB * 64 + cbase * 64; const bf16* VCT = (const bf16*)(A.ws + WS_VCT) + l * KC_L + (size_t)g * 64 * NCB + (cbase >> 6) * 4096;
     const LAS float* bt = BT + h * 132;
     const float farb = bt[128];
     bf16x8 q[2];
@@ -1178,7 +1181,7 @@
         for (int dt = 0; dt < 4; ++dt) o[dt] = (f32x4){0.f, 0.f, 0.f, 0.f};
         {
             for (int ib = 0; ib < nb64; ++ib) {
-                KV cur; k_load(cur, KC + (size_t)ib * 64 * 64, fr, fq); v_load(cur, VCT + ib * 64, NCB, fr, fq);
+                KV cur; k_load(cur, KC + (size_t)ib * 64 * 64, fr, fq); v_load(cur, VCT + (size_t)ib * 4096, 64, fr, fq);
                 f32x4 st[4]; qk_frag(cur, q, st);
 #pragma unroll
                 for (int t = 0; t < 4; ++t) {
@@ -1203,7 +1206,7 @@
         float m = -1.0e30f, ls = 0.f; f32x4 o[4];
 #pragma unroll
         for (int dt = 0; dt < 4; ++dt) o[dt] = (f32x4){0.f, 0.f, 0.f, 0.f};
-        BrSel br{KS + sbase * 64, VTS + sbase, (size_t)TOTS, (s0[0] | s0[1]) | (s0[2] | s0[3]), (s1[0] | s1[1]) | (s1[2] | s1[3]),
+        BrSel br{KS + sbase * 64, VTS + (sbase >> 6) * 4096, (size_t)64, (s0[0] | s0[1]) | (s0[2] | s0[3]), (s1[0] | s1[1]) | (s1[2] | s1[3]),
                  tl == 0 ? s0[0] : (tl == 1 ? s0[1] : (tl == 2 ? s0[2] : s0[3])), tl == 0 ? s1[0] : (tl == 1 ? s1[1] : (tl == 2 ? s1[2] : s1[3])), cur, qpos, fq, bt, farb};
         run_branch(br, q, fr, fq, o, m, ls);
         ls = xfq_sum(ls);
@@ -1216,7 +1219,7 @@
 #pragma unroll
         for (int dt = 0; dt < 4; ++dt) o[dt] = (f32x4){0.f, 0.f, 0.f, 0.f};
         const int lo_blk = smp ? (PAST - 512) >> 6 : 0; int jb = (qpos0 - 511) >> 6; if (jb < lo_blk) jb = lo_blk;
-        BrWin br{KW + wbase * 64, VTW + wbase, (size_t)TOTWP, jb, cur, qpos, fq, bt};
+        BrWin br{KW + wbase * 64, VTW + (wbase >> 6) * 4096, (size_t)64, jb, cur, qpos, fq, bt};
         run_branch(br, q, fr, fq, o, m, ls);
         ls = xfq_sum(ls);
         const float w = ls > 0.f ? gwn / ls : 0.f;
@@ -1466,12 +1469,12 @@
 struct AdLin {
     const bf16* K; const bf16* V; unsigned vpitch;
     __device__ __forceinline__ v4u k(int i, int tid) const { return stage_issue(K + (size_t)i * 64 * 64, 64, tid); }
-    __device__ __forceinline__ v4u v(int i, int tid) const { return stage_issue(V + (size_t)i * 64, vpitch, tid); }
+    __device__ __forceinline__ v4u v(int i, int tid) const { return stage_issue(V + (size_t)i * 4096, 64, tid); }
 };
 struct AdList {
     const bf16* K; const bf16* V; unsigned vpitch; const LAS int* jl;
     __device__ __forceinline__ v4u k(int i, int tid) const { const int j = __builtin_amdgcn_readfirstlane(jl[i]); return stage_issue(K + (size_t)j * 64 * 64, 64, tid); }
-    __device__ __forceinline__ v4u v(int i, int tid) const { const int j = __builtin_amdgcn_readfirstlane(jl[i]); return stage_issue(V + (size_t)j * 64, vpitch, tid); }
+    __device__ __forceinline__ v4u v(int i, int tid) const { const int j = __builtin_amdgcn_readfirstlane(jl[i]); return stage_issue(V + (size_t)j * 4096, 64, tid); }
 };
 struct TileCtx { int fr, fq, qposA, qposB, qpos0, cur; const LAS float* bt; float farb; };
 struct KF { bf16x8 k[8]; };
@@ -1598,12 +1601,12 @@
 };
 struct BodySel2 {
     const bf16x8 (&qa)[2]; const bf16x8 (&qb)[2]; const TileCtx& c; f32x4 (&oa)[4]; f32x4 (&ob)[4]; float (&m)[2]; float (&ls)[2]; const LAS int* jl;
-    unsigned long long wu0a, wu1a, wu0b, wu1b, my0a, my1a, my0b, my1b;
+    unsigned long long wu0a, wu1a, wu0b, wu1b, my0a, my1a, my0b, my1b; bool dead;
     __device__ __forceinline__ void operator()(int i, const LAS bf16* kb, const LAS bf16* vb) {
         const int j = __builtin_amdgcn_readfirstlane(jl[i]);
         const bool hasa = j < 64 ? ((wu0a >> j) & 1ull) != 0ull : ((wu1a >> (j - 64)) & 1ull) != 0ull, hasb = j < 64 ? ((wu0b >> j) & 1ull) != 0ull : ((wu1b >> (j - 64)) & 1ull) != 0ull;
         if (!(hasa || hasb)) return;
-        const bool minea = j < 64 ? ((my0a >> j) & 1ull) != 0ull : ((my1a >> (j - 64)) & 1ull) != 0ull, mineb = j < 64 ? ((my0b >> j) & 1ull) != 0ull : ((my1b >> (j - 64)) & 1ull) != 0ull;
+        const bool minea = !dead && (j < 64 ? ((my0a >> j) & 1ull) != 0ull : ((my1a >> (j - 64)) & 1ull) != 0ull), mineb = !dead && (j < 64 ? ((my0b >> j) & 1ull) != 0ull : ((my1b >> (j - 64)) & 1ull) != 0ull);
         const bool near = j >= c.cur - 2;
         if (hasa && hasb) {
             KF kf; kf_load(kf, kb, c.fr, c.fq);
@@ -1673,7 +1676,7 @@
 
     {
         const int nb64 = (4 * tg + 3 + 63) >> 6;
-        const AdLin ad{(const bf16*)(A.ws + WS_KC) + l * KC_L + (size_t)g * NCB * 64 + (size_t)b * 512 * 64, (const bf16*)(A.ws + WS_VCT) + l * KC_L + (size_t)g * 64 * NCB + (size_t)b * 512, (unsigned)NCB};
+        const AdLin ad{(const bf16*)(A.ws + WS_KC) + l * KC_L + (size_t)g * NCB * 64 + (size_t)b * 512 * 64, (const bf16*)(A.ws + WS_VCT) + l * KC_L + (size_t)g * 64 * NCB + (size_t)b * 8 * 4096, 64u};
         float ml[2] = {-1.0e30f, -1.0e30f}, lsl[2] = {0.f, 0.f};
         { BodyCmpStat2 bd{qa, qb, cx, ml, lsl}; staged_sweep2<true, false>(nb64, ad, bd, sbuf, tid); }
         const float m0 = xfq_max(ml[0]), m1 = xfq_max(ml[1]);
@@ -1712,8 +1715,12 @@
         float m[2] = {-1.0e30f, -1.0e30f}, ls[2] = {0.f, 0.f}; f32x4 oa[4], ob[4];
 #pragma unroll
         for (int dt = 0; dt < 4; ++dt) { oa[dt] = (f32x4){0.f, 0.f, 0.f, 0.f}; ob[dt] = (f32x4){0.f, 0.f, 0.f, 0.f}; }
-        const AdList ad{(const bf16*)(A.ws + WS_KS) + l * KS_L + (size_t)g * TOTS * 64 + (size_t)b * SEQ * 64, (const bf16*)(A.ws + WS_VTS) + l * KS_L + (size_t)g * 64 * TOTS + (size_t)b * SEQ, (unsigned)TOTS, jl};
-        { BodySel2 bd{qa, qb, cx, oa, ob, m, ls, jl, wu0a, wu1a, wu0b, wu1b, my0a, my1a, my0b, my1b}; staged_sweep2<true, true>(nsel, ad, bd, sbuf, tid); }
+        const AdList ad{(const bf16*)(A.ws + WS_KS) + l * KS_L + (size_t)g * TOTS * 64 + (size_t)b * SEQ * 64, (const bf16*)(A.ws + WS_VTS) + l * KS_L + (size_t)g * 64 * TOTS + (size_t)b * 128 * 4096, 64u, jl};
+        { BodySel2 bd{qa, qb, cx, oa, ob, m, ls, jl, wu0a, wu1a, wu0b, wu1b, my0a, my1a, my0b, my1b, false}; staged_sweep2<true, true>(nsel, ad, bd, sbuf, tid);
+#if defined(REP_MASK) && ((REP_MASK >> 15) & 1)
+          bd.dead = true; staged_sweep2<true, true>(nsel, ad, bd, sbuf, tid);
+#endif
+        }
         const float la = xfq_sum(ls[0]), lb = xfq_sum(ls[1]);
         const float wa = la > 0.f ? sigmoidf_(gt[1]) / la : 0.f, wb = lb > 0.f ? sigmoidf_(gt[4 * 32 + 1]) / lb : 0.f;
 #pragma unroll
@@ -1724,7 +1731,7 @@
 #pragma unroll
         for (int dt = 0; dt < 4; ++dt) { oa[dt] = (f32x4){0.f, 0.f, 0.f, 0.f}; ob[dt] = (f32x4){0.f, 0.f, 0.f, 0.f}; }
         int j0 = (64 * tg - 511) >> 6; if (j0 < 0) j0 = 0;
-        const AdLin ad{(const bf16*)(A.ws + WS_KW) + l * KW_L + (size_t)g * TOTWP * 64 + ((size_t)b * SEQ + (size_t)j0 * 64) * 64, (const bf16*)(A.ws + WS_VTW) + l * KW_L + (size_t)g * 64 * TOTWP + (size_t)b * SEQ + (size_t)j0 * 64, (unsigned)TOTWP};
+        const AdLin ad{(const bf16*)(A.ws + WS_KW) + l * KW_L + (size_t)g * TOTWP * 64 + ((size_t)b * SEQ + (size_t)j0 * 64) * 64, (const bf16*)(A.ws + WS_VTW) + l * KW_L + (size_t)g * 64 * TOTWP + ((size_t)b * 128 + j0) * 4096, 64u};
         { BodyWin2 bd{qa, qb, cx, oa, ob, m, ls, j0}; staged_sweep2<true, true>(cur - j0 + 1, ad, bd, sbuf, tid); }
         const float la = xfq_sum(ls[0]), lb = xfq_sum(ls[1]);
         const float wa = la > 0.f ? sigmoidf_(gt[2]) / la : 0.f, wb = lb > 0.f ? sigmoidf_(gt[4 * 32 + 2]) / lb : 0.f;
@@ -1783,7 +1790,7 @@
     unsigned char* ws = A.ws;
     float* const ADA = (float*)(ws + WS_ADA);
     float* const X = (float*)(ws + WS_X);
-    float* const Z = (float*)(ws + WS_Z);
+    bf16* const Z = (bf16*)(ws + WS_Z);
     bf16* const U = (bf16*)(ws + WS_U);
         const int pb_ = PH_L0 + l * PH_PER_LAYER;
         const float* adal = ADA + (size_t)l * NCOND * 6144;
@@ -1891,7 +1898,7 @@
 
     float* const ADA = (float*)(ws + WS_ADA);
     float* const X = (float*)(ws + WS_X);
-    float* const Z = (float*)(ws + WS_Z);
+    bf16* const Z = (bf16*)(ws + WS_Z);
     bf16* const U = (bf16*)(ws + WS_U);
 
     if (IN(0)) { const int tid = fresh_tid(wave_s), lane = tid & 63, wave = __builtin_amdgcn_readfirstlane(tid >> 6), gw = blockIdx.x * NWAVES + wave;
```

Measured after the change: 3.211 ms. -4.2%, faster.
